# Kernel optimization log

Hardware: AMD Instinct MI355X
Metric: run time of the kernel (lower is better)

Reference implementation:

```python
import math
import jax, jax.numpy as jnp
from jax import lax


D_MODEL = 2048
BATCH = 4
SEQ = 4096
DEPTH = 2

MEM_LEN = 256
RWKV_WIDTH = D_MODEL // 2
RWKV_HEAD = 64
RWKV_HEADS = RWKV_WIDTH // RWKV_HEAD
DECAY_LORA = 64
AAA_LORA = 64
GATE_LORA = 160
RWKV_COLS = 3 * RWKV_WIDTH + DECAY_LORA + AAA_LORA + GATE_LORA
DIFF_WIDTH = D_MODEL - RWKV_WIDTH
DIFF_VHEAD = 128
DIFF_HEADS = DIFF_WIDTH // DIFF_VHEAD
DIFF_QK = DIFF_VHEAD // 2
ROT_DIMS = DIFF_QK // 4
ROPE_THETA = 500000.0
N_IN = RWKV_COLS + 3 * DIFF_WIDTH
BLOCK_Q = 128
XATTN_HEADS = 4
XATTN_HEAD = 128
XATTN_WIDTH = XATTN_HEADS * XATTN_HEAD
PEER_HEADS = 8
PEER_KEYS = 128
PEER_EXPERTS = PEER_KEYS * PEER_KEYS
PEER_HALF = 128
PEER_TOPK = 16
PEER_CHUNK = 64
LN_EPS = 1e-5
GN_EPS = 64e-5
DEEPNORM_ALPHA = (2.0 * DEPTH) ** 0.25
DEEPNORM_BETA = (8.0 * DEPTH) ** -0.25


F32 = jnp.float32


def _f(t):
    return t.astype(F32)


def layer_norm(x, w, b):
    xf = _f(x)
    mu = xf.mean(-1, keepdims=True)
    var = jnp.mean(jnp.square(xf - mu), -1, keepdims=True)
    return ((xf - mu) * lax.rsqrt(var + LN_EPS) * _f(w) + _f(b)).astype(x.dtype)


def rwkv7_scan(r, w, k, v, a, b):
    def step(state, inp):
        r_t, w_t, k_t, v_t, a_t, b_t = inp
        sa = jnp.einsum('bhij,bhj->bhi', state, a_t)
        state = (state * w_t[:, :, None, :] + sa[..., None] * b_t[:, :, None, :]
                 + v_t[..., None] * k_t[:, :, None, :])
        y = jnp.einsum('bhij,bhj->bhi', state, r_t)
        return state, y
    B, S, H, N = r.shape
    xs = tuple(jnp.moveaxis(t, 1, 0) for t in (r, w, k, v, a, b))
    s0 = jnp.zeros((B, H, N, N), F32)
    _, ys = lax.scan(step, s0, xs)
    return jnp.moveaxis(ys, 0, 1)


def rwkv7_time_mix(p, shift_mu, w0, w_up, a0, a_up, g_up, k_k, k_a, r_k, lnx_w, lnx_b):
    B, S, _ = p.shape
    H, N, C = RWKV_HEADS, RWKV_HEAD, RWKV_WIDTH
    pf = _f(p)
    p_prev = jnp.pad(pf, ((0, 0), (1, 0), (0, 0)))[:, :-1]
    pf = pf + (p_prev - pf) * _f(shift_mu)
    r = pf[..., :C]
    k = pf[..., C:2 * C]
    v = pf[..., 2 * C:3 * C]
    o = 3 * C
    wd = pf[..., o:o + DECAY_LORA]
    o += DECAY_LORA
    ad = pf[..., o:o + AAA_LORA]
    o += AAA_LORA
    gd = pf[..., o:o + GATE_LORA]
    w_log = -jax.nn.softplus(-(_f(w0) + jnp.tanh(wd) @ _f(w_up))) - 0.5
    decay = jnp.exp(-jnp.exp(w_log))
    iclr = jax.nn.sigmoid(_f(a0) + ad @ _f(a_up))
    g = jax.nn.sigmoid(gd) @ _f(g_up)
    heads = lambda t: t.reshape(B, S, H, N)
    kk = heads(k * _f(k_k))
    kk = kk / jnp.maximum(jnp.linalg.norm(kk, axis=-1, keepdims=True), 1e-12)
    k = k * (1.0 + (iclr - 1.0) * _f(k_a))
    rh, kh, vh, ih = heads(r), heads(k), heads(v), heads(iclr)
    y = rwkv7_scan(rh, heads(decay), kh, vh, -kk, kk * ih)
    mu = y.mean(-1, keepdims=True)
    var = jnp.mean(jnp.square(y - mu), -1, keepdims=True)
    y = ((y - mu) * lax.rsqrt(var + GN_EPS)).reshape(B, S, C) * _f(lnx_w) + _f(lnx_b)
    bonus = jnp.sum(rh * kh * _f(r_k), -1, keepdims=True) * vh
    return (y + bonus.reshape(B, S, C)) * g


def partial_rope(t, cos, sin):
    half = ROT_DIMS // 2
    t1 = t[..., :half]
    t2 = t[..., half:ROT_DIMS]
    return jnp.concatenate([t1 * cos - t2 * sin, t2 * cos + t1 * sin, t[..., ROT_DIMS:]], -1)


def diff_attention(q, k, v, positions, lam_q1, lam_k1, lam_q2, lam_k2, subln_w, layer_idx):
    B, S, _ = q.shape
    H = DIFF_HEADS
    q = q.reshape(B, S, H, 2, DIFF_QK)
    k = k.reshape(B, S, H, 2, DIFF_QK)
    v = v.reshape(B, S, H, DIFF_VHEAD).transpose(0, 2, 1, 3)
    inv_freq = ROPE_THETA ** (-(jnp.arange(0, ROT_DIMS, 2, dtype=F32) / ROT_DIMS))
    ang = _f(positions)[..., None] * inv_freq
    cos = jnp.cos(ang)[:, :, None, None, :].astype(q.dtype)
    sin = jnp.sin(ang)[:, :, None, None, :].astype(q.dtype)
    q = partial_rope(q, cos, sin).transpose(0, 2, 3, 1, 4)
    k = partial_rope(k, cos, sin).transpose(0, 2, 3, 1, 4)
    lam_init = 0.8 - 0.6 * math.exp(-0.3 * layer_idx)
    lam = (jnp.exp(jnp.sum(_f(lam_q1) * _f(lam_k1))) - jnp.exp(jnp.sum(_f(lam_q2) * _f(lam_k2)))
           + lam_init)
    scale = DIFF_QK ** -0.5
    outs = []
    for i in range(S // BLOCK_Q):
        start, end = i * BLOCK_Q, (i + 1) * BLOCK_Q
        qb = q[:, :, :, start:end]
        kb = k[:, :, :, :end]
        vb = v[:, :, :end]
        s = jnp.einsum('bhcqd,bhckd->bhcqk', qb, kb, preferred_element_type=F32) * scale
        qpos = start + jnp.arange(BLOCK_Q)
        kpos = jnp.arange(end)
        s = jnp.where(kpos[None, :] <= qpos[:, None], s, -jnp.inf)
        pr = jax.nn.softmax(s, axis=-1)
        attn = pr[:, :, 0] - lam * pr[:, :, 1]
        outs.append(jnp.einsum('bhqk,bhkd->bhqd', attn.astype(vb.dtype), vb,
                               preferred_element_type=F32))
    o = jnp.concatenate(outs, axis=2)
    o = o * lax.rsqrt(jnp.mean(jnp.square(o), -1, keepdims=True) + LN_EPS) * _f(subln_w)
    o = o * (1.0 - lam_init)
    return o.transpose(0, 2, 1, 3).reshape(B, S, DIFF_WIDTH)


def memory_cross_attention(x, mem, wq, wk, wv, wo):
    B, S, _ = x.shape
    M = mem.shape[1]
    q = (x @ wq).reshape(B, S, XATTN_HEADS, XATTN_HEAD)
    k = (mem @ wk).reshape(B, M, XATTN_HEADS, XATTN_HEAD)
    v = (mem @ wv).reshape(B, M, XATTN_HEADS, XATTN_HEAD)
    s = jnp.einsum('bshd,bmhd->bhsm', q, k, preferred_element_type=F32) * (XATTN_HEAD ** -0.5)
    pr = jax.nn.softmax(s, axis=-1).astype(v.dtype)
    o = jnp.einsum('bhsm,bmhd->bshd', pr, v).reshape(B, S, XATTN_WIDTH)
    return o @ wo


def peer_ffn(x, pq, subkeys, peer_u, peer_v):
    B, S, D = x.shape
    T = B * S
    K = PEER_TOPK
    xt = x.reshape(T, D)
    q = (xt @ pq).reshape(T, PEER_HEADS, 2, PEER_HALF)
    s = jnp.einsum('thcd,ckd->thck', q, subkeys, preferred_element_type=F32)
    sv, si = lax.top_k(s, K)
    cand = (sv[:, :, 0, :, None] + sv[:, :, 1, None, :]).reshape(T, PEER_HEADS, K * K)
    fv, fi = lax.top_k(cand, K)
    i1 = jnp.take_along_axis(si[:, :, 0], fi // K, axis=-1)
    i2 = jnp.take_along_axis(si[:, :, 1], fi % K, axis=-1)
    experts = (i1 * PEER_KEYS + i2).reshape(T, PEER_HEADS * K)
    gates = jax.nn.softmax(fv, axis=-1).reshape(T, PEER_HEADS * K)
    n_chunks = T // PEER_CHUNK

    def chunk(args):
        xc, ec, gc = args
        hc = jnp.einsum('cd,ced->ce', xc, peer_u[ec], preferred_element_type=F32)
        ac = jax.nn.gelu(hc, approximate=False) * gc
        return jnp.einsum('ce,ced->cd', ac.astype(xc.dtype), peer_v[ec])

    y = lax.map(chunk, (xt.reshape(n_chunks, PEER_CHUNK, D),
                        experts.reshape(n_chunks, PEER_CHUNK, -1),
                        gates.reshape(n_chunks, PEER_CHUNK, -1)))
    return y.reshape(B, S, D).astype(x.dtype)


def setup_inputs(seed: int = 0) -> dict:
    key = jax.random.key(seed)
    ks = jax.random.split(key, 40)
    L = DEPTH
    nrm = lambda k, shape, sc: jax.random.normal(k, shape, F32) * sc
    gain = lambda k, shape: 1.0 + 0.05 * jax.random.normal(k, shape, F32)
    positions = (jnp.arange(SEQ, dtype=jnp.int32)[None, :]
                 + jax.random.randint(ks[2], (BATCH, 1), 0, 1024, dtype=jnp.int32))
    return {
        'x': nrm(ks[0], (BATCH, SEQ, D_MODEL), 1.0),
        'mem': nrm(ks[1], (BATCH, MEM_LEN, D_MODEL), 1.0),
        'positions': positions,
        'w_in': nrm(ks[3], (L, D_MODEL, N_IN), D_MODEL ** -0.5),
        'shift_mu': jax.random.uniform(ks[4], (L, RWKV_COLS), F32),
        'w0': jax.random.uniform(ks[5], (L, RWKV_WIDTH), F32, -6.0, 1.0),
        'w_up': nrm(ks[6], (L, DECAY_LORA, RWKV_WIDTH), 0.5 * DECAY_LORA ** -0.5),
        'a0': nrm(ks[7], (L, RWKV_WIDTH), 0.5),
        'a_up': nrm(ks[8], (L, AAA_LORA, RWKV_WIDTH), AAA_LORA ** -0.5),
        'g_up': nrm(ks[9], (L, GATE_LORA, RWKV_WIDTH), GATE_LORA ** -0.5),
        'k_k': 0.85 + 0.05 * jax.random.normal(ks[10], (L, RWKV_WIDTH), F32),
        'k_a': gain(ks[11], (L, RWKV_WIDTH)),
        'r_k': nrm(ks[12], (L, RWKV_HEADS, RWKV_HEAD), 0.1),
        'lnx_w': gain(ks[13], (L, RWKV_WIDTH)),
        'lnx_b': nrm(ks[14], (L, RWKV_WIDTH), 0.01),
        'lam_q1': nrm(ks[15], (L, DIFF_QK), 0.1),
        'lam_k1': nrm(ks[16], (L, DIFF_QK), 0.1),
        'lam_q2': nrm(ks[17], (L, DIFF_QK), 0.1),
        'lam_k2': nrm(ks[18], (L, DIFF_QK), 0.1),
        'subln_w': gain(ks[19], (L, DIFF_VHEAD)),
        'w_out': nrm(ks[20], (L, D_MODEL, D_MODEL), DEEPNORM_BETA * D_MODEL ** -0.5),
        'ln1_w': gain(ks[21], (L, D_MODEL)),
        'ln1_b': nrm(ks[22], (L, D_MODEL), 0.01),
        'xq': nrm(ks[23], (L, D_MODEL, XATTN_WIDTH), D_MODEL ** -0.5),
        'xk': nrm(ks[24], (L, D_MODEL, XATTN_WIDTH), D_MODEL ** -0.5),
        'xv': nrm(ks[25], (L, D_MODEL, XATTN_WIDTH), D_MODEL ** -0.5),
        'xo': nrm(ks[26], (L, XATTN_WIDTH, D_MODEL), DEEPNORM_BETA * XATTN_WIDTH ** -0.5),
        'ln2_w': gain(ks[27], (L, D_MODEL)),
        'ln2_b': nrm(ks[28], (L, D_MODEL), 0.01),
        'pq': nrm(ks[29], (L, D_MODEL, PEER_HEADS * 2 * PEER_HALF), D_MODEL ** -0.5),
        'subkeys': nrm(ks[30], (L, 2, PEER_KEYS, PEER_HALF), PEER_HALF ** -0.5),
        'peer_u': nrm(ks[31], (L, PEER_EXPERTS, D_MODEL), D_MODEL ** -0.5),
        'peer_v': nrm(ks[32], (L, PEER_EXPERTS, D_MODEL), DEEPNORM_BETA * PEER_HEADS ** -0.5),
        'ln3_w': gain(ks[33], (L, D_MODEL)),
        'ln3_b': nrm(ks[34], (L, D_MODEL), 0.01),
    }


def reference(x, mem, positions, w_in, shift_mu, w0, w_up, a0, a_up, g_up, k_k, k_a, r_k,
              lnx_w, lnx_b, lam_q1, lam_k1, lam_q2, lam_k2, subln_w, w_out, ln1_w, ln1_b,
              xq, xk, xv, xo, ln2_w, ln2_b, pq, subkeys, peer_u, peer_v, ln3_w, ln3_b):
    for l in range(DEPTH):
        proj = x @ w_in[l]
        p_rwkv = proj[..., :RWKV_COLS]
        o = RWKV_COLS
        q = proj[..., o:o + DIFF_WIDTH]
        k = proj[..., o + DIFF_WIDTH:o + 2 * DIFF_WIDTH]
        v = proj[..., o + 2 * DIFF_WIDTH:o + 3 * DIFF_WIDTH]
        y_a = rwkv7_time_mix(p_rwkv, shift_mu[l], w0[l], w_up[l], a0[l], a_up[l], g_up[l],
                             k_k[l], k_a[l], r_k[l], lnx_w[l], lnx_b[l])
        y_b = diff_attention(q, k, v, positions, lam_q1[l], lam_k1[l], lam_q2[l], lam_k2[l],
                             subln_w[l], l)
        mix = jnp.concatenate([y_a, y_b], axis=-1).astype(x.dtype) @ w_out[l]
        x = layer_norm(DEEPNORM_ALPHA * x + mix, ln1_w[l], ln1_b[l])
        xa = memory_cross_attention(x, mem, xq[l], xk[l], xv[l], xo[l])
        x = layer_norm(DEEPNORM_ALPHA * x + xa, ln2_w[l], ln2_b[l])
        xf = peer_ffn(x, pq[l], subkeys[l], peer_u[l], peer_v[l])
        x = layer_norm(DEEPNORM_ALPHA * x + xf, ln3_w[l], ln3_b[l])
    return x
```

## Files before the change

### kernel.hip

```cpp
#include <hip/hip_runtime.h>
#include <hip/hip_bf16.h>
#include <hip/hip_cooperative_groups.h>
#include <stdint.h>
#include <stdio.h>
#include <string.h>
#include <stddef.h>
namespace cg = cooperative_groups;

typedef unsigned short u16;
typedef __attribute__((ext_vector_type(8))) short bf16x8;
typedef __attribute__((ext_vector_type(4))) float f32x4;
typedef __attribute__((ext_vector_type(2))) float f32x2;
typedef __attribute__((ext_vector_type(4))) unsigned int u32x4;

#define D_MODEL 2048
#define BATCH 4
#define SEQ 4096
#define NTOK (BATCH * SEQ)
#define DEPTH 2
#define MEM_LEN 256
#define RW 1024
#define RH 16
#define RCOLS 3360
#define N_IN 6432
#define DIFF_W 1024
#define XW 512
#define LORA_LD 320
#define REC 384
#define ALPHA 1.4142135623730951f
#define NT 512
#define NWV 8

typedef __attribute__((ext_vector_type(2))) __bf16 bf16x2_t;
typedef __attribute__((ext_vector_type(2))) float f32x2_t;
__device__ __forceinline__ uint32_t pack2(float a, float b) {
  bf16x2_t v = __builtin_convertvector((f32x2_t){a, b}, bf16x2_t);
  return __builtin_bit_cast(uint32_t, v);
}
__device__ __forceinline__ u16 f2bf(float f) { return (u16)(pack2(f, 0.f) & 0xffffu); }
__device__ __forceinline__ float bf2f(u16 h) { return __uint_as_float(((uint32_t)h) << 16); }

template <int CTRL>
__device__ __forceinline__ float dpp_f(float x) {
  return __int_as_float(__builtin_amdgcn_update_dpp(0, __float_as_int(x), CTRL, 0xf, 0xf, true));
}
__device__ __forceinline__ float row16_sum(float x) {
  x += dpp_f<0xB1>(x);
  x += dpp_f<0x4E>(x);
  x += dpp_f<0x141>(x);
  x += dpp_f<0x140>(x);
  return x;
}
__device__ __forceinline__ float row16_max(float x) {
  x = fmaxf(x, dpp_f<0xB1>(x));
  x = fmaxf(x, dpp_f<0x4E>(x));
  x = fmaxf(x, dpp_f<0x141>(x));
  x = fmaxf(x, dpp_f<0x140>(x));
  return x;
}
__device__ __forceinline__ float wave_sum(float x) {
  x = row16_sum(x);
  x += __shfl_xor(x, 16);
  x += __shfl_xor(x, 32);
  return x;
}
__device__ __forceinline__ float wave_max(float x) {
  x = row16_max(x);
  x = fmaxf(x, __shfl_xor(x, 16));
  x = fmaxf(x, __shfl_xor(x, 32));
  return x;
}


__device__ __forceinline__ int tid_fresh() { int t = threadIdx.x; asm volatile("" : "+v"(t)); return t; }
__device__ __forceinline__ int sfresh(int x) { asm volatile("" : "+s"(x)); return x; }

__device__ __forceinline__ void d_cvt(const float* __restrict__ src, u16* __restrict__ dst, size_t n8, const int bid0, const int nb0, unsigned char* smem) {
  const int bid = sfresh(bid0), nb = sfresh(nb0);
  const int tidf = tid_fresh();
  for (size_t i = (size_t)bid * NT + tidf; i < n8; i += (size_t)nb * NT) {
    float4 a = ((const float4*)src)[2 * i], b = ((const float4*)src)[2 * i + 1];
    uint4 o;
    o.x = pack2(a.x, a.y); o.y = pack2(a.z, a.w); o.z = pack2(b.x, b.y); o.w = pack2(b.z, b.w);
    ((uint4*)dst)[i] = o;
  }
}
__device__ __forceinline__ void d_cvt_t(const float* __restrict__ src, u16* __restrict__ dst, int K, int N, int ldd, const int bid0, const int nb0, unsigned char* smem) {
  const int bid = sfresh(bid0), nb = sfresh(nb0);
  const int tidf = tid_fresh();
  float (*tile)[65] = (float (*)[65])smem;
  const int ntn = (N + 63) / 64, ntk = (K + 63) / 64;
  const int r16 = tidf >> 4, c4 = (tidf & 15) * 4;
  for (int t = bid; t < ntn * ntk; t += nb) {
    const int tk = t / ntn, tn = t % ntn;
    __syncthreads();
#pragma unroll
    for (int i = 0; i < 2; ++i) {
      const int k = tk * 64 + r16 + 32 * i, n = tn * 64 + c4;
      f32x4 v = (f32x4){0.f, 0.f, 0.f, 0.f};
      if (k < K && n < N) v = *(const f32x4*)(src + (size_t)k * N + n);
      tile[r16 + 32 * i][c4] = v[0]; tile[r16 + 32 * i][c4 + 1] = v[1]; tile[r16 + 32 * i][c4 + 2] = v[2]; tile[r16 + 32 * i][c4 + 3] = v[3];
    }
    __syncthreads();
#pragma unroll
    for (int i = 0; i < 2; ++i) {
      const int n = tn * 64 + r16 + 32 * i, k = tk * 64 + c4;
      if (n < N && k < K) {
        uint2 o;
        o.x = pack2(tile[c4][r16 + 32 * i], tile[c4 + 1][r16 + 32 * i]);
        o.y = pack2(tile[c4 + 2][r16 + 32 * i], tile[c4 + 3][r16 + 32 * i]);
        *(uint2*)(dst + (size_t)n * ldd + k) = o;
      }
    }
  }
}
__device__ __forceinline__ void d_zero16(u16* p, size_t n, const int bid0, const int nb0, unsigned char* smem) {
  const int bid = sfresh(bid0), nb = sfresh(nb0);
  const int tidf = tid_fresh();
  for (size_t i = (size_t)bid * NT + tidf; i < n; i += (size_t)nb * NT) p[i] = 0;
}

#define GBM 128
#define GBN 128
#define GBK 64
#define GLS 72
struct GemmArgs {
  const u16* A; const u16* Bt; int lda, ldb; int M, N, K;
  float* Cf; u16* Cb; int ldc; const float* res; float alpha;
  const float* tab; u16* Cb2;
};
#undef GBM
#undef GBN
#undef GBK
#define GBM 256
#define GBN 256
#define GBK 32
__device__ __forceinline__ int lds_byte(int r, int c) {
  int ob = (r & 15) * 64 + c * 2;
  return (r >> 4) * 1024 + (ob ^ (((ob >> 9) & 1) << 5));
}
__device__ __forceinline__ void stage_rc(int b, int& R, int& C) {
  int st = b >> 10, sb = b & 1023, swz = sb ^ (((sb >> 9) & 1) << 5);
  R = st * 16 + swz / 64;
  C = (swz % 64) / 2;
}
#define G_A_B 16384
#define G_STAGE_B 32768
template <int EPI>
__device__ __forceinline__ void gemm_tile(const GemmArgs& g, int tm, int tn, unsigned char* shm) {
  const int tid = tid_fresh(), lane = tid & 63, wave = tid >> 6;
  const int wm = wave >> 2, wn = wave & 3;
  const int m0 = tm * GBM, n0 = tn * GBN;
  const int KT = g.K / GBK;
  f32x4 acc[8][4];
#pragma unroll
  for (int i = 0; i < 8; ++i)
#pragma unroll
    for (int j = 0; j < 4; ++j) acc[i][j] = (f32x4){0.f, 0.f, 0.f, 0.f};
  const u16* aptr[2]; const u16* bptr[2];
#pragma unroll
  for (int i = 0; i < 2; ++i) {
    int R, C;
    stage_rc((wave * 2 + i) * 1024 + lane * 16, R, C);
    aptr[i] = g.A + (size_t)min(m0 + R, g.M - 1) * g.lda + C;
    bptr[i] = g.Bt + (size_t)min(n0 + R, g.N - 1) * g.ldb + C;
  }
  const int aoff = lds_byte(wm * 128 + (lane & 15), (lane >> 4) * 8);
  const int boff = G_A_B + lds_byte(wn * 64 + (lane & 15), (lane >> 4) * 8);
#define GSTAGE(BUF, KTI) { \
    _Pragma("unroll") for (int i = 0; i < 2; ++i) { \
      __builtin_amdgcn_global_load_lds((const unsigned*)(aptr[i] + (KTI) * GBK), (unsigned*)(shm + (BUF) * G_STAGE_B + (wave * 2 + i) * 1024), 16, 0, 0); \
      __builtin_amdgcn_global_load_lds((const unsigned*)(bptr[i] + (KTI) * GBK), (unsigned*)(shm + (BUF) * G_STAGE_B + G_A_B + (wave * 2 + i) * 1024), 16, 0, 0); } }
#define GCOMPUTE(BUF) { const unsigned char* sb_ = shm + (BUF) * G_STAGE_B; bf16x8 af[8], bfr[4]; \
    _Pragma("unroll") for (int i = 0; i < 8; ++i) af[i] = *(const bf16x8*)(sb_ + aoff + i * 1024); \
    _Pragma("unroll") for (int j = 0; j < 4; ++j) bfr[j] = *(const bf16x8*)(sb_ + boff + j * 1024); \
    _Pragma("unroll") for (int i = 0; i < 8; ++i) _Pragma("unroll") for (int j = 0; j < 4; ++j) \
      acc[i][j] = __builtin_amdgcn_mfma_f32_16x16x32_bf16(af[i], bfr[j], acc[i][j], 0, 0, 0); }
#define GWAIT(NAFTER) { if ((NAFTER) >= 2) asm volatile("s_waitcnt vmcnt(8)" ::: "memory"); \
    else if ((NAFTER) == 1) asm volatile("s_waitcnt vmcnt(4)" ::: "memory"); else asm volatile("s_waitcnt vmcnt(0)" ::: "memory"); }
  __syncthreads();
  GSTAGE(0, 0);
  if (KT > 1) GSTAGE(1, 1);
  if (KT > 2) GSTAGE(2, 2);
  GWAIT(min(KT - 1, 2));
  asm volatile("s_waitcnt lgkmcnt(0)" ::: "memory");
  __builtin_amdgcn_s_barrier();
  {
    int buf = 0;
    for (int kt = 0; kt < KT; ++kt) {
      if (kt + 3 < KT) GSTAGE((buf + 3) & 3, kt + 3);
      GCOMPUTE(buf);
      GWAIT(min(KT - 1, kt + 3) - (kt + 1));
      asm volatile("s_waitcnt lgkmcnt(0)" ::: "memory");
      __builtin_amdgcn_s_barrier();
      buf = (buf + 1) & 3;
    }
  }
#undef GSTAGE
#undef GCOMPUTE
#undef GWAIT
#pragma unroll
  for (int i = 0; i < 8; ++i)
#pragma unroll
    for (int j = 0; j < 4; ++j) {
      int col = n0 + wn * 64 + j * 16 + (lane & 15);
#pragma unroll
      for (int r = 0; r < 4; ++r) {
        int row = m0 + wm * 128 + i * 16 + (lane >> 4) * 4 + r;
        if (EPI == 3) {
          float v = acc[i][j][r];
          if (j == 0) {
            float pv = dpp_f<0x128>(v);
            float cs = g.tab[(size_t)row * 16 + (lane & 7)], sn = g.tab[(size_t)row * 16 + 8 + (lane & 7)];
            v = (lane & 8) ? (v * cs + pv * sn) : (v * cs - pv * sn);
          }
          u16* dst = (col & 1024) ? g.Cb2 : g.Cb;
          dst[(size_t)row * 1024 + (col & 1023)] = f2bf(v);
        } else
        if (col < g.N && row < g.M) {
          size_t o = (size_t)row * g.ldc + col;
          float v = acc[i][j][r];
          if (EPI == 0) g.Cf[o] = v;
          else if (EPI == 1) g.Cb[o] = f2bf(v);
          else if (EPI == 4) { int oc = col & 15; g.Cb[(size_t)row * g.ldc + ((col & ~15) | (oc & 3) | ((oc & 8) >> 1) | ((oc & 4) << 1))] = f2bf(v); }
          else g.Cf[o] = g.alpha * g.res[o] + v;
        }
      }
    }
}
template <int EPI>
__device__ __forceinline__ int gemm_run(const GemmArgs& g, int base, const int bid0, const int nb0, unsigned char* smem) {
  const int bid = sfresh(bid0), nb = sfresh(nb0);
  int ntm = (g.M + GBM - 1) / GBM, ntn = (g.N + GBN - 1) / GBN;
  int nt = ntm * ntn;
  const int per = nb >> 3;
  const int mine = (bid & 7) * per + (bid >> 3);
  for (int idx = (base / nb) * nb + mine; idx < base + nt; idx += nb) {
    if (idx < base) continue;
    int t = idx - base;
    gemm_tile<EPI>(g, t / ntn, t % ntn, smem);
  }
  return base + nt;
}

#define G8_LAS __attribute__((address_space(3)))
struct G8Unit { int pm, pn; };
struct G8Gemm { const u16* A; const u16* Bt; int lda, ldb; int M, N, K; int a_pn_off; int b_shared; };
__device__ __forceinline__ int g8_lds_byte(int r, int c) { const int st = (r >> 4) * 2 + (c >> 5), rr = r & 15, cc = c & 31, ob = rr * 64 + cc * 2; return st * 1024 + (ob ^ (((ob >> 9) & 1) << 5)); }
__device__ __forceinline__ void g8_stage_rc(int b, int& R, int& C) { const int st = b / 1024, sb = b % 1024, swz = sb ^ (((sb >> 9) & 1) << 5); R = (st >> 1) * 16 + swz / 64; C = (st & 1) * 32 + (swz % 64) / 2; }
struct G8Order {
  int nM, nN, nwg, G, c;
  __device__ __forceinline__ void init(int M, int N, int G_, int c_) { nM = M / 256; nN = (N + 255) / 256; nwg = nM * nN; G = G_; c = c_; }
  __device__ __forceinline__ bool next(int i, G8Unit& u) const {
    const long L = (long)i * G + c; if (L >= nwg) return false;
    int wgid = (int)L; { const int q = nwg / 8, r = nwg % 8, xcd = wgid % 8, off = wgid / 8; wgid = (xcd < r ? xcd * (q + 1) : r * (q + 1) + (xcd - r) * q) + off; }
    const int nig = 8 * nN, gid = wgid / nig, fm = gid * 8, gsz = (nM - fm) < 8 ? (nM - fm) : 8;
    u.pm = fm + ((wgid % nig) % gsz); u.pn = (wgid % nig) / gsz; return true;
  }
};
struct G8EpiF32 { float* C; int ldc; int N;
  __device__ __forceinline__ void operator()(const f32x4 (&acc)[2][2][4][2], const G8Unit& u, int wr, int wc, int fr, int fq) const {
#pragma unroll
    for (int ai = 0; ai < 2; ++ai)
#pragma unroll
      for (int m = 0; m < 4; ++m) { float* rowp = C + (size_t)(u.pm * 256 + ai * 128 + wr * 64 + m * 16 + fr) * ldc;
#pragma unroll
        for (int bj = 0; bj < 2; ++bj)
#pragma unroll
          for (int n = 0; n < 2; ++n) { const int c0 = u.pn * 256 + bj * 128 + wc * 32 + n * 16 + 4 * fq; if (c0 < N) *(f32x4*)(rowp + c0) = acc[ai][bj][m][n]; } }
  } };
struct G8EpiResLn { float* C; const float* stats; const float* lnw; const float* lnb; int ldc; float alpha;
  __device__ __forceinline__ void operator()(const f32x4 (&acc)[2][2][4][2], const G8Unit& u, int wr, int wc, int fr, int fq) const {
#pragma unroll
    for (int bj = 0; bj < 2; ++bj)
#pragma unroll
      for (int n = 0; n < 2; ++n) { const int c0 = u.pn * 256 + bj * 128 + wc * 32 + n * 16 + 4 * fq;
        const f32x4 w4 = *(const f32x4*)(lnw + c0), b4 = *(const f32x4*)(lnb + c0);
#pragma unroll
        for (int ai = 0; ai < 2; ++ai)
#pragma unroll
          for (int m = 0; m < 4; ++m) { const size_t row = (size_t)(u.pm * 256 + ai * 128 + wr * 64 + m * 16 + fr); const size_t ro = row * ldc;
            const float2 st = *(const float2*)(stats + row * 2);
            f32x4 r4 = *(const f32x4*)(C + ro + c0);
#pragma unroll
            for (int j = 0; j < 4; ++j) r4[j] = (r4[j] - st.x) * st.y * w4[j] + b4[j];
            *(f32x4*)(C + ro + c0) = r4 * alpha + acc[ai][bj][m][n]; } }
  } };
struct G8EpiRes { float* C; const float* res; int ldc; float alpha;
  __device__ __forceinline__ void operator()(const f32x4 (&acc)[2][2][4][2], const G8Unit& u, int wr, int wc, int fr, int fq) const {
#pragma unroll
    for (int ai = 0; ai < 2; ++ai)
#pragma unroll
      for (int m = 0; m < 4; ++m) { const size_t ro = (size_t)(u.pm * 256 + ai * 128 + wr * 64 + m * 16 + fr) * ldc;
#pragma unroll
        for (int bj = 0; bj < 2; ++bj)
#pragma unroll
          for (int n = 0; n < 2; ++n) { const int c0 = u.pn * 256 + bj * 128 + wc * 32 + n * 16 + 4 * fq;
            f32x4 r4 = *(const f32x4*)(res + ro + c0); *(f32x4*)(C + ro + c0) = r4 * alpha + acc[ai][bj][m][n]; } }
  } };
struct G8EpiBf16 { u16* C; int ldc; int vperm;
  __device__ __forceinline__ void operator()(const f32x4 (&acc)[2][2][4][2], const G8Unit& u, int wr, int wc, int fr, int fq) const {
    const int pos = vperm ? (4 * (fq >> 1) + 8 * (fq & 1)) : 4 * fq;
#pragma unroll
    for (int ai = 0; ai < 2; ++ai)
#pragma unroll
      for (int m = 0; m < 4; ++m) { u16* rowp = C + (size_t)(u.pm * 256 + ai * 128 + wr * 64 + m * 16 + fr) * ldc;
#pragma unroll
        for (int bj = 0; bj < 2; ++bj)
#pragma unroll
          for (int n = 0; n < 2; ++n) { const int c0 = u.pn * 256 + bj * 128 + wc * 32 + n * 16 + pos; const f32x4 v = acc[ai][bj][m][n];
            uint2 o; o.x = pack2(v[0], v[1]); o.y = pack2(v[2], v[3]); *(uint2*)(rowp + c0) = o; } }
  } };
struct G8EpiRope { const float* tab; u16* Q; u16* Kb;
  __device__ __forceinline__ void operator()(const f32x4 (&acc)[2][2][4][2], const G8Unit& u, int wr, int wc, int fr, int fq) const {
#pragma unroll
    for (int ai = 0; ai < 2; ++ai)
#pragma unroll
      for (int m = 0; m < 4; ++m) { const size_t row = (size_t)(u.pm * 256 + ai * 128 + wr * 64 + m * 16 + fr);
#pragma unroll
        for (int bj = 0; bj < 2; ++bj)
#pragma unroll
          for (int n = 0; n < 2; ++n) { const int c0 = u.pn * 256 + bj * 128 + wc * 32 + n * 16 + 4 * fq; f32x4 v = acc[ai][bj][m][n];
            if (n == 0 && (wc & 1) == 0) {
#pragma unroll
              for (int j = 0; j < 4; ++j) {
                const float pv = __shfl_xor(v[j], 32);
                const int dd = (4 * fq + j) & 7;
                const float cs = tab[row * 16 + dd], sn = tab[row * 16 + 8 + dd];
                v[j] = (fq & 2) ? (v[j] * cs + pv * sn) : (v[j] * cs - pv * sn);
              }
            }
            u16* dst = (c0 & 1024) ? Kb : Q;
            if (!(c0 & 1024)) v *= (0.125f * 1.4426950408889634f);
            uint2 o; o.x = pack2(v[0], v[1]); o.y = pack2(v[2], v[3]); *(uint2*)(dst + row * 1024 + (c0 & 1023)) = o; } }
  } };

template <class Epi>
__device__ __forceinline__ void gemm8(unsigned char* smem, const G8Gemm g, const Epi& E, const int bid0, const int nb0) {
  constexpr int BK = 64, HALF = 128, HTB = HALF * BK * 2;
  G8_LAS unsigned char* lds = (G8_LAS unsigned char*)smem;
  G8Order S; S.init(g.M, g.N, sfresh(nb0), sfresh(bid0));
  const int tid = tid_fresh(), wid = __builtin_amdgcn_readfirstlane(tid >> 6), lane = tid & 63, wr = wid >> 2, wc = wid & 3, fr = lane & 15, fq = lane >> 4;
  const int nt = g.K / BK;
  unsigned voffA[2], voffB[2];
#pragma unroll
  for (int i = 0; i < 2; ++i) { int R, C; g8_stage_rc(tid * 16 + i * 8192, R, C); voffA[i] = (unsigned)(R * g.lda + C) * 2u; voffB[i] = (unsigned)(R * g.ldb + C) * 2u; }
  const size_t kstep = (size_t)(BK * 2);
  const size_t hstepA = (size_t)HALF * g.lda * 2, hstepB = (size_t)HALF * g.ldb * 2;
  const size_t tstepA = 2 * hstepA, tstepB = 2 * hstepB;
  const unsigned ldsw = (unsigned)wid * 1024u;
  const int aoff = g8_lds_byte(wr * 64 + fr, fq * 8), boff = g8_lds_byte(wc * 32 + fr, fq * 8);
#define PG8_SA(b, h) (((b) * 2 + (h)) * HTB)
#define PG8_SB(b, h) ((4 + (b) * 2 + (h)) * HTB)
#define PG8_STAGE(bufoff, gbase, voff) do { _Pragma("unroll") for (int _i = 0; _i < 2; ++_i) \
        __builtin_amdgcn_global_load_lds((const unsigned*)((const char*)(gbase) + (voff)[_i]), (G8_LAS unsigned*)(lds + (bufoff) + ldsw + _i * 8192), 16, 0, 0); } while (0)
#define PG8_LDA(dst, b, h) do { _Pragma("unroll") for (int m = 0; m < 4; ++m) _Pragma("unroll") for (int k = 0; k < 2; ++k) dst[m][k] = *(const G8_LAS bf16x8*)(lds + PG8_SA(b, h) + aoff + m * 2048 + k * 1024); } while (0)
#define PG8_LDB(dst, b, h) do { _Pragma("unroll") for (int n = 0; n < 2; ++n) _Pragma("unroll") for (int k = 0; k < 2; ++k) dst[n][k] = *(const G8_LAS bf16x8*)(lds + PG8_SB(b, h) + boff + n * 2048 + k * 1024); } while (0)
#define PG8_MMA(ai, bj, At, Bt) do { __builtin_amdgcn_s_setprio(1); _Pragma("unroll") for (int m = 0; m < 4; ++m) _Pragma("unroll") for (int n = 0; n < 2; ++n) _Pragma("unroll") for (int k = 0; k < 2; ++k) \
        acc[ai][bj][m][n] = __builtin_amdgcn_mfma_f32_16x16x32_bf16(Bt[n][k], At[m][k], acc[ai][bj][m][n], 0, 0, 0); __builtin_amdgcn_s_setprio(0); } while (0)
#define PG8_WAIT_V(n) asm volatile("s_waitcnt vmcnt(" #n ")" ::: "memory")
#define PG8_WAIT_L(n) asm volatile("s_waitcnt lgkmcnt(" #n ")" ::: "memory")
#define PG8_BAR __builtin_amdgcn_s_barrier()
#define PG8_SCHED __builtin_amdgcn_sched_barrier(0)
  __syncthreads();
  G8Unit cur, nxt; int ui = 0;
  if (S.next(0, cur)) {
  f32x4 acc[2][2][4][2];
#pragma unroll
  for (int a = 0; a < 2; ++a)
#pragma unroll
    for (int b = 0; b < 2; ++b)
#pragma unroll
      for (int m = 0; m < 4; ++m)
#pragma unroll
        for (int n = 0; n < 2; ++n) acc[a][b][m][n] = (f32x4){0.f, 0.f, 0.f, 0.f};
  bf16x8 At[4][2], B0[2][2], B1[2][2];
  const char* cA = (const char*)g.A + (size_t)cur.pm * tstepA + (size_t)cur.pn * g.a_pn_off; const char* cB = (const char*)g.Bt + (g.b_shared ? (size_t)0 : (size_t)cur.pn * tstepB);
  PG8_STAGE(PG8_SB(0, 0), cB, voffB); PG8_STAGE(PG8_SA(0, 0), cA, voffA); PG8_STAGE(PG8_SB(0, 1), cB + hstepB, voffB); PG8_STAGE(PG8_SA(0, 1), cA + hstepA, voffA);
  if (wr == 1) PG8_BAR;
  PG8_WAIT_V(4); PG8_BAR;
  PG8_STAGE(PG8_SB(1, 0), cB + kstep, voffB); PG8_STAGE(PG8_SA(1, 0), cA + kstep, voffA); PG8_STAGE(PG8_SB(1, 1), cB + hstepB + kstep, voffB);
  PG8_WAIT_V(6); PG8_BAR;
  for (;;) {
    const bool has_next = S.next(ui + 1, nxt);
    const char* nA = has_next ? (const char*)g.A + (size_t)nxt.pm * tstepA + (size_t)nxt.pn * g.a_pn_off : cA; const char* nB = has_next ? (const char*)g.Bt + (g.b_shared ? (size_t)0 : (size_t)nxt.pn * tstepB) : cB;
    for (int t = 0; t < nt; t += 2) {
      const bool last = (t == nt - 2);
      const char* a1 = cA + (size_t)(t + 1) * kstep;
      const char* a2 = last ? nA : cA + (size_t)(t + 2) * kstep; const char* b2 = last ? nB : cB + (size_t)(t + 2) * kstep;
      const char* a3 = a2 + kstep; const char* b3 = b2 + kstep;
      PG8_LDB(B0, 0, 0); PG8_SCHED; PG8_LDA(At, 0, 0); PG8_STAGE(PG8_SA(1, 1), a1 + hstepA, voffA);
      PG8_WAIT_L(8); PG8_BAR; PG8_WAIT_L(0); PG8_MMA(0, 0, At, B0); PG8_BAR; PG8_SCHED;
      PG8_LDB(B1, 0, 1); PG8_STAGE(PG8_SB(0, 0), b2, voffB);
      PG8_BAR; PG8_WAIT_L(0); PG8_MMA(0, 1, At, B1); PG8_BAR;
      PG8_LDA(At, 0, 1); PG8_STAGE(PG8_SA(0, 0), a2, voffA);
      PG8_BAR; PG8_WAIT_L(0); PG8_MMA(1, 0, At, B0); PG8_BAR; PG8_SCHED;
      PG8_STAGE(PG8_SB(0, 1), b2 + hstepB, voffB);
      PG8_WAIT_V(6); PG8_BAR; PG8_MMA(1, 1, At, B1); PG8_BAR;
      PG8_LDB(B0, 1, 0); PG8_SCHED; PG8_LDA(At, 1, 0); PG8_STAGE(PG8_SA(0, 1), a2 + hstepA, voffA);
      PG8_WAIT_L(8); PG8_BAR; PG8_WAIT_L(0); PG8_MMA(0, 0, At, B0); PG8_BAR; PG8_SCHED;
      PG8_LDB(B1, 1, 1); PG8_STAGE(PG8_SB(1, 0), b3, voffB);
      PG8_BAR; PG8_WAIT_L(0); PG8_MMA(0, 1, At, B1); PG8_BAR;
      PG8_LDA(At, 1, 1); PG8_STAGE(PG8_SA(1, 0), a3, voffA);
      PG8_BAR; PG8_WAIT_L(0); PG8_MMA(1, 0, At, B0); PG8_BAR; PG8_SCHED;
      PG8_STAGE(PG8_SB(1, 1), b3 + hstepB, voffB);
      PG8_WAIT_V(6); PG8_BAR; PG8_MMA(1, 1, At, B1); PG8_BAR;
    }
    E(acc, cur, wr, wc, fr, fq);
    if (!has_next) break;
#pragma unroll
    for (int a = 0; a < 2; ++a)
#pragma unroll
      for (int b = 0; b < 2; ++b)
#pragma unroll
        for (int m = 0; m < 4; ++m)
#pragma unroll
          for (int n = 0; n < 2; ++n) acc[a][b][m][n] = (f32x4){0.f, 0.f, 0.f, 0.f};
    cur = nxt; cA = nA; cB = nB; ++ui;
  }
  PG8_WAIT_V(0);
  if (wr == 0) PG8_BAR;
  PG8_BAR;
  }
#undef PG8_SA
#undef PG8_SB
#undef PG8_STAGE
#undef PG8_LDA
#undef PG8_LDB
#undef PG8_MMA
#undef PG8_WAIT_V
#undef PG8_WAIT_L
#undef PG8_BAR
#undef PG8_SCHED
  __syncthreads();
}

__device__ __forceinline__ void d_ln(const float* pre, const float* __restrict__ w, const float* __restrict__ b,
                                            float* outf, u16* __restrict__ outb, float* __restrict__ stats, int rows, const int bid0, const int nb0, unsigned char* smem) {
  const int bid = sfresh(bid0), nb = sfresh(nb0);
  const int tidf = tid_fresh();
  int lane = tidf & 63, wave = tidf >> 6;
  for (int row0 = (bid * NWV + wave) * 2; row0 < rows; row0 += nb * NWV * 2) {
    f32x4 v[2][8];
    float s[2] = {0.f, 0.f};
#pragma unroll
    for (int u = 0; u < 2; ++u) {
      const f32x4* p = (const f32x4*)(pre + (size_t)(row0 + u) * D_MODEL);
#pragma unroll
      for (int i = 0; i < 8; ++i) v[u][i] = p[lane + 64 * i];
    }
#pragma unroll
    for (int u = 0; u < 2; ++u) {
#pragma unroll
      for (int i = 0; i < 8; ++i) s[u] += (v[u][i][0] + v[u][i][1]) + (v[u][i][2] + v[u][i][3]);
    }
    float mu[2], rs[2];
#pragma unroll
    for (int u = 0; u < 2; ++u) mu[u] = wave_sum(s[u]) * (1.0f / D_MODEL);
#pragma unroll
    for (int u = 0; u < 2; ++u) {
      float q = 0.f;
#pragma unroll
      for (int i = 0; i < 8; ++i)
#pragma unroll
        for (int j = 0; j < 4; ++j) { float d = v[u][i][j] - mu[u]; q += d * d; }
      rs[u] = q;
    }
#pragma unroll
    for (int u = 0; u < 2; ++u) rs[u] = rsqrtf(wave_sum(rs[u]) * (1.0f / D_MODEL) + 1e-5f);
    if (stats && lane < 2) { float2 st; st.x = lane ? mu[1] : mu[0]; st.y = lane ? rs[1] : rs[0]; *(float2*)(stats + (size_t)(row0 + lane) * 2) = st; }
#pragma unroll
    for (int i = 0; i < 8; ++i) {
      f32x4 ww = ((const f32x4*)w)[lane + 64 * i], bb = ((const f32x4*)b)[lane + 64 * i];
#pragma unroll
      for (int u = 0; u < 2; ++u) {
        f32x4 o;
#pragma unroll
        for (int j = 0; j < 4; ++j) o[j] = (v[u][i][j] - mu[u]) * rs[u] * ww[j] + bb[j];
        if (outf) ((f32x4*)(outf + (size_t)(row0 + u) * D_MODEL))[lane + 64 * i] = o;
        uint2 ob; ob.x = pack2(o[0], o[1]); ob.y = pack2(o[2], o[3]);
        ((uint2*)(outb + (size_t)(row0 + u) * D_MODEL))[lane + 64 * i] = ob;
      }
    }
  }
}

__device__ __forceinline__ void d_rwkv_prep1(const float* __restrict__ proj, const float* __restrict__ mu, u16* __restrict__ lin, const int bid0, const int nb0, unsigned char* smem) {
  const int bid = sfresh(bid0), nb = sfresh(nb0);
  const int tidf = tid_fresh();
  const unsigned total = (unsigned)NTOK * LORA_LD;
  for (unsigned i = (unsigned)bid * NT + (unsigned)tidf; i < total; i += (unsigned)nb * NT) {
    const int t = (int)(i / (unsigned)LORA_LD), c = (int)(i % (unsigned)LORA_LD);
    float out = 0.f;
    if (c < 288) {
      int col = 3072 + c;
      float p = proj[(size_t)t * RCOLS + col];
      float pp = ((t % SEQ) == 0) ? 0.f : proj[(size_t)(t - 1) * RCOLS + col];
      float x = p + (pp - p) * mu[col];
      if (c < 64) out = 1.f - 2.f * __builtin_amdgcn_rcpf(1.f + __expf(2.f * x));
      else if (c < 128) out = x;
      else out = __builtin_amdgcn_rcpf(1.f + __expf(-x));
    }
    lin[i] = f2bf(out);
  }
}

struct Prep2Args {
  const float* proj; const float* mu; const float* lw; const float* la;
  const float* w0; const float* a0; const float* k_k; const float* k_a; const float* r_k;
  float* wrec; u16* prec; float* bon;
};
__device__ __forceinline__ void prep2_load(const Prep2Args& a, int it, int lane, float (&pr)[5], float (&pk)[5], float (&pv)[5], float (&lw)[4], float (&la)[4]) {
  const int h = it & (RH - 1), t0 = (it >> 4) * 4;
  const int s0 = t0 % SEQ;
  const int c = h * 64 + lane;
  const float* p0 = a.proj + (size_t)t0 * RCOLS;
  pr[0] = pk[0] = pv[0] = 0.f;
  if (s0 != 0) { pr[0] = p0[c - RCOLS]; pk[0] = p0[RW + c - RCOLS]; pv[0] = p0[2 * RW + c - RCOLS]; }
#pragma unroll
  for (int u = 0; u < 4; ++u) {
    pr[u + 1] = p0[(size_t)u * RCOLS + c]; pk[u + 1] = p0[(size_t)u * RCOLS + RW + c]; pv[u + 1] = p0[(size_t)u * RCOLS + 2 * RW + c];
    lw[u] = a.lw[(size_t)(t0 + u) * RW + c]; la[u] = a.la[(size_t)(t0 + u) * RW + c];
  }
}
__device__ __forceinline__ void d_rwkv_prep2(Prep2Args a, const int bid0, const int nb0, unsigned char* smem) {
  const int bid = sfresh(bid0), nb = sfresh(nb0);
  const int tidf = tid_fresh();
  int lane = tidf & 63, wave = tidf >> 6;
  constexpr int NITEM = (NTOK / 4) * RH;
  const int stride = nb * NWV;
  int it = bid * NWV + wave;
  if (it >= NITEM) return;
  float npr[5], npk[5], npv[5], nlw[4], nla[4];
  prep2_load(a, it, lane, npr, npk, npv, nlw, nla);
  for (; it < NITEM; it += stride) {
    const int h = it & (RH - 1), t0 = (it >> 4) * 4;
    const int b = t0 / SEQ, s0 = t0 % SEQ;
    const int c = h * 64 + lane;
    const float mur = a.mu[c], muk = a.mu[RW + c], muv = a.mu[2 * RW + c];
    const float w0c = a.w0[c], a0c = a.a0[c], kkc = a.k_k[c], kac = a.k_a[c], rkc = a.r_k[c];
    float pr[5], pk[5], pv[5], lw[4], la[4];
#pragma unroll
    for (int u = 0; u < 5; ++u) { pr[u] = npr[u]; pk[u] = npk[u]; pv[u] = npv[u]; }
#pragma unroll
    for (int u = 0; u < 4; ++u) { lw[u] = nlw[u]; la[u] = nla[u]; }
    { const int itn = (it + stride < NITEM) ? it + stride : it; prep2_load(a, itn, lane, npr, npk, npv, nlw, nla); }
    float r[4], k[4], v[4], decay[4], iclr[4], kk[4], nrm[4], k2[4], bonus[4];
#pragma unroll
    for (int u = 0; u < 4; ++u) {
      r[u] = pr[u + 1] + (pr[u] - pr[u + 1]) * mur;
      k[u] = pk[u + 1] + (pk[u] - pk[u + 1]) * muk;
      v[u] = pv[u + 1] + (pv[u] - pv[u + 1]) * muv;
      float nz = -(w0c + lw[u]);
      float sp = fmaxf(nz, 0.f) + __logf(1.f + __expf(-fabsf(nz)));
      decay[u] = __expf(-__expf(-sp - 0.5f));
      iclr[u] = __builtin_amdgcn_rcpf(1.f + __expf(-(a0c + la[u])));
      kk[u] = k[u] * kkc;
      nrm[u] = kk[u] * kk[u];
      k2[u] = k[u] * (1.f + (iclr[u] - 1.f) * kac);
      bonus[u] = r[u] * k2[u] * rkc;
    }
#pragma unroll
    for (int u = 0; u < 4; ++u) { nrm[u] = wave_sum(nrm[u]); bonus[u] = wave_sum(bonus[u]); }
#pragma unroll
    for (int u = 0; u < 4; ++u) {
      float kn = kk[u] * __builtin_amdgcn_rcpf(fmaxf(__builtin_amdgcn_sqrtf(nrm[u]), 1e-12f));
      size_t ri = (size_t)(b * RH + h) * SEQ + s0 + u;
      a.wrec[ri * 64 + lane] = decay[u];
      u16* pr16 = a.prec + ri * 320;
      pr16[lane] = f2bf(k2[u]);
      pr16[64 + lane] = f2bf(-kn);
      pr16[128 + lane] = f2bf(kn * iclr[u]);
      pr16[192 + lane] = f2bf(r[u]);
      pr16[256 + lane] = f2bf(v[u]);
      if (lane == 0) a.bon[(size_t)(t0 + u) * RH + h] = bonus[u];
    }
  }
}

#define SC_TC 16
__device__ __forceinline__ void scan_store_p(float* sRec, int c, u32x4 v) {
  int step = c / 40, within = c % 40;
  int arr = within >> 3, col8 = (within & 7) * 8;
  float* d = sRec + step * REC + 64 + arr * 64 + col8;
  f32x4 lo, hi;
  lo[0] = __uint_as_float(v[0] << 16); lo[1] = __uint_as_float(v[0] & 0xffff0000u);
  lo[2] = __uint_as_float(v[1] << 16); lo[3] = __uint_as_float(v[1] & 0xffff0000u);
  hi[0] = __uint_as_float(v[2] << 16); hi[1] = __uint_as_float(v[2] & 0xffff0000u);
  hi[2] = __uint_as_float(v[3] << 16); hi[3] = __uint_as_float(v[3] & 0xffff0000u);
  *(f32x4*)d = lo;
  *(f32x4*)(d + 4) = hi;
}
#define SCAN_ITEMS (BATCH * RH * 4)
#define SC_BUF (SC_TC * REC)
struct TabCvt { const float* pu; const float* pv; unsigned char* Ub; unsigned char* Vb; float* usinv; float* vsinv; };
__device__ __forceinline__ void tab_row_store(const f32x4 (&v)[8], unsigned char* dst, float* sinv, int row, bool natural, int lane) {
  float amax = 0.f;
#pragma unroll
  for (int i = 0; i < 8; ++i)
#pragma unroll
    for (int j = 0; j < 4; ++j) amax = fmaxf(amax, fabsf(v[i][j]));
  amax = wave_max(amax);
  float scale = 1.f, inv = 1.f;
  if (amax > 0.f) { scale = 6.0f / amax; inv = amax * (1.0f / 6.0f); }
  u32x4 o;
#pragma unroll
  for (int k = 0; k < 4; ++k) {
    unsigned w = 0u;
    w = __builtin_amdgcn_cvt_scalef32_pk_fp4_f32(w, v[2 * k][0] * scale, v[2 * k][1] * scale, 1.0f, 0);
    w = __builtin_amdgcn_cvt_scalef32_pk_fp4_f32(w, v[2 * k][2] * scale, v[2 * k][3] * scale, 1.0f, 1);
    w = __builtin_amdgcn_cvt_scalef32_pk_fp4_f32(w, v[2 * k + 1][0] * scale, v[2 * k + 1][1] * scale, 1.0f, 2);
    w = __builtin_amdgcn_cvt_scalef32_pk_fp4_f32(w, v[2 * k + 1][2] * scale, v[2 * k + 1][3] * scale, 1.0f, 3);
    o[k] = w;
  }
  if (natural) {
    uint2 lo; lo.x = o[0]; lo.y = o[1];
    uint2 hi; hi.x = o[2]; hi.y = o[3];
    *(uint2*)(dst + (size_t)row * (D_MODEL / 2) + lane * 8) = lo;
    *(uint2*)(dst + (size_t)row * (D_MODEL / 2) + 512 + lane * 8) = hi;
  } else {
    *(u32x4*)(dst + (size_t)row * (D_MODEL / 2) + lane * 16) = o;
  }
  if (lane == 0) sinv[row] = inv;
}
__device__ __forceinline__ void d_rwkv_scan(const float* __restrict__ wrec, const u16* __restrict__ prec, float* __restrict__ yraw, const TabCvt tc, const int bid0, const int nb0, unsigned char* smem) {
  const int bid = sfresh(bid0), nb = sfresh(nb0);
  const int tidf = tid_fresh();
  float* sRec0 = (float*)smem;
  float* sY0 = sRec0 + 2 * SC_BUF;
  const int tid = tidf, lane = tid & 63, wave = __builtin_amdgcn_readfirstlane(tid >> 6);
  const int cg = lane & 15, rg = lane >> 4;
  const bool helper = wave >= 4;
  const int ht = tid - 256;
  constexpr int NCH = SEQ / SC_TC;
  for (int item = bid; item < SCAN_ITEMS; item += nb) {
    const int bh = item >> 2, rb = item & 3;
    const int b = bh / RH, h = bh % RH;
    const f32x4* wsrc = (const f32x4*)(wrec + (size_t)bh * SEQ * 64);
    const u32x4* psrc = (const u32x4*)(prec + (size_t)bh * SEQ * 320);
    const int rowl = (wave & 3) * 4 + rg;
    const int row = rb * 16 + rowl;
    f32x2 S01 = (f32x2){0.f, 0.f}, S23 = S01;
    f32x4 pw = (f32x4){0.f, 0.f, 0.f, 0.f};
    u32x4 p0 = (u32x4){0u, 0u, 0u, 0u}, p1 = p0, p2 = p0;
    f32x4 trow[8];
#pragma unroll
    for (int i = 0; i < 8; ++i) trow[i] = (f32x4){0.f, 0.f, 0.f, 0.f};
    __syncthreads();
    if (helper) {
      pw = wsrc[ht]; p0 = psrc[ht]; p1 = psrc[ht + 256]; if (ht < 128) p2 = psrc[ht + 512];
      *(f32x4*)(sRec0 + (ht >> 4) * REC + (ht & 15) * 4) = pw;
      scan_store_p(sRec0, ht, p0); scan_store_p(sRec0, ht + 256, p1); if (ht < 128) scan_store_p(sRec0, ht + 512, p2);
      pw = wsrc[256 + ht]; { const u32x4* ps = psrc + 640; p0 = ps[ht]; p1 = ps[ht + 256]; if (ht < 128) p2 = ps[ht + 512]; }
    }
    __syncthreads();
    for (int ch = 0; ch < NCH; ++ch) {
      float* sRec = sRec0 + (ch & 1) * SC_BUF;
      float* sY = sY0 + (ch & 1) * (SC_TC * 256);
      if (!helper) {
        const float* rc0 = sRec + 4 * cg;
        const float* rv0 = sRec + 320 + row;
        f32x4 Wa[2], Ka[2], Aa[2], Ba[2], Ra[2], Wb[2], Kb[2], Ab[2], Bb[2], Rb[2];
        float va[2], vb[2];
#define SC_LOAD(W, K, A, B, R, V, G) { _Pragma("unroll") for (int u = 0; u < 2; ++u) { const float* rc = rc0 + ((G) * 2 + u) * REC; \
          W[u] = *(const f32x4*)(rc); K[u] = *(const f32x4*)(rc + 64); A[u] = *(const f32x4*)(rc + 128); B[u] = *(const f32x4*)(rc + 192); \
          R[u] = *(const f32x4*)(rc + 256); V[u] = rv0[((G) * 2 + u) * REC]; } }
#define SC_GROUP(W, K, A, B, R, V, G) { float yy[2]; \
          _Pragma("unroll") for (int u = 0; u < 2; ++u) { \
            const f32x2 v2 = (f32x2){V[u], V[u]}; \
            const f32x2 p01 = __builtin_elementwise_fma(S01, W[u].lo, K[u].lo * v2), p23 = __builtin_elementwise_fma(S23, W[u].hi, K[u].hi * v2); \
            const f32x2 t = __builtin_elementwise_fma(S23, A[u].hi, S01 * A[u].lo); \
            float sa = t[0] + t[1]; \
            sa = row16_sum(sa); \
            const f32x2 sa2 = (f32x2){sa, sa}; \
            S01 = __builtin_elementwise_fma(sa2, B[u].lo, p01); S23 = __builtin_elementwise_fma(sa2, B[u].hi, p23); \
            const f32x2 yv = __builtin_elementwise_fma(S23, R[u].hi, S01 * R[u].lo); \
            yy[u] = yv[0] + yv[1]; } \
          _Pragma("unroll") for (int u = 0; u < 2; ++u) sY[(((G) * 2 + u) * 16 + rowl) * 16 + cg] = yy[u]; }
        SC_LOAD(Wa, Ka, Aa, Ba, Ra, va, 0);
        SC_LOAD(Wb, Kb, Ab, Bb, Rb, vb, 1);
        SC_GROUP(Wa, Ka, Aa, Ba, Ra, va, 0);
        SC_LOAD(Wa, Ka, Aa, Ba, Ra, va, 2);
        SC_GROUP(Wb, Kb, Ab, Bb, Rb, vb, 1);
        SC_LOAD(Wb, Kb, Ab, Bb, Rb, vb, 3);
        SC_GROUP(Wa, Ka, Aa, Ba, Ra, va, 2);
        SC_LOAD(Wa, Ka, Aa, Ba, Ra, va, 4);
        SC_GROUP(Wb, Kb, Ab, Bb, Rb, vb, 3);
        SC_LOAD(Wb, Kb, Ab, Bb, Rb, vb, 5);
        SC_GROUP(Wa, Ka, Aa, Ba, Ra, va, 4);
        SC_LOAD(Wa, Ka, Aa, Ba, Ra, va, 6);
        SC_GROUP(Wb, Kb, Ab, Bb, Rb, vb, 5);
        SC_LOAD(Wb, Kb, Ab, Bb, Rb, vb, 7);
        SC_GROUP(Wa, Ka, Aa, Ba, Ra, va, 6);
        SC_GROUP(Wb, Kb, Ab, Bb, Rb, vb, 7);
#undef SC_LOAD
#undef SC_GROUP
      } else {
        if (tc.pu) {
          const int hw = wave - 4;
          if (ch >= 1 && ch <= 32) {
            const int sl = (ch - 1) * 4 + hw;
            const bool isv = sl >= 64;
            tab_row_store(trow, isv ? tc.Vb : tc.Ub, isv ? tc.vsinv : tc.usinv, bid * 64 + (sl & 63), !isv, lane);
          }
          if (ch < 32) {
            const int sl = ch * 4 + hw;
            const bool isv = sl >= 64;
            const f32x4* rp = (const f32x4*)((isv ? tc.pv : tc.pu) + (size_t)(bid * 64 + (sl & 63)) * D_MODEL);
#pragma unroll
            for (int q = 0; q < 2; ++q)
#pragma unroll
              for (int k = 0; k < 4; ++k) trow[q * 4 + k] = rp[q * 256 + lane * 4 + k];
          }
        }
        if (ch + 1 < NCH) {
          float* dR = sRec0 + ((ch + 1) & 1) * SC_BUF;
          *(f32x4*)(dR + (ht >> 4) * REC + (ht & 15) * 4) = pw;
          scan_store_p(dR, ht, p0); scan_store_p(dR, ht + 256, p1); if (ht < 128) scan_store_p(dR, ht + 512, p2);
          if (ch + 2 < NCH) {
            pw = wsrc[(size_t)(ch + 2) * 256 + ht];
            const u32x4* ps = psrc + (size_t)(ch + 2) * 640;
            p0 = ps[ht]; p1 = ps[ht + 256]; if (ht < 128) p2 = ps[ht + 512];
          }
        }
        if (ch >= 1) {
          const float* pY = sY0 + ((ch - 1) & 1) * (SC_TC * 256);
          const int st = ht >> 4, r = ht & 15;
          const f32x4* yp = (const f32x4*)(pY + (st * 16 + r) * 16);
          f32x4 y0 = yp[0], y1 = yp[1], y2 = yp[2], y3 = yp[3];
          yraw[((size_t)b * SEQ + (ch - 1) * SC_TC + st) * RW + h * 64 + rb * 16 + r] =
              ((y0[0] + y0[1]) + (y0[2] + y0[3])) + ((y1[0] + y1[1]) + (y1[2] + y1[3])) + (((y2[0] + y2[1]) + (y2[2] + y2[3])) + ((y3[0] + y3[1]) + (y3[2] + y3[3])));
        }
      }
      __syncthreads();
    }
    if (helper) {
      const float* pY = sY0 + ((NCH - 1) & 1) * (SC_TC * 256);
      const int st = ht >> 4, r = ht & 15;
      const f32x4* yp = (const f32x4*)(pY + (st * 16 + r) * 16);
      f32x4 y0 = yp[0], y1 = yp[1], y2 = yp[2], y3 = yp[3];
      yraw[((size_t)b * SEQ + (NCH - 1) * SC_TC + st) * RW + h * 64 + rb * 16 + r] =
          ((y0[0] + y0[1]) + (y0[2] + y0[3])) + ((y1[0] + y1[1]) + (y1[2] + y1[3])) + (((y2[0] + y2[1]) + (y2[2] + y2[3])) + ((y3[0] + y3[1]) + (y3[2] + y3[3])));
    }
  }
}

__device__ __forceinline__ void d_rwkv_post(const float* __restrict__ yraw, const float* __restrict__ proj, const float* __restrict__ mu,
                                                   const float* __restrict__ bon, const float* __restrict__ gate, const float* __restrict__ lnw,
                                                   const float* __restrict__ lnb, u16* __restrict__ cat, const int bid0, const int nb0, unsigned char* smem) {
  const int bid = sfresh(bid0), nb = sfresh(nb0);
  const int tidf = tid_fresh();
  int lane = tidf & 63, wave = tidf >> 6;
  for (int it = bid * NWV + wave; it < (NTOK / 4) * RH; it += nb * NWV) {
    const int h = it & (RH - 1), t0 = (it >> 4) * 4;
    const int s0 = t0 % SEQ;
    const int c = h * 64 + lane;
    const float muv = mu[2 * RW + c], lw_ = lnw[c], lb_ = lnb[c];
    float y[4], pv[5], g[4], bo[4];
    const float* p0 = proj + (size_t)t0 * RCOLS + 2 * RW + c;
    pv[0] = 0.f;
    if (s0 != 0) pv[0] = p0[-RCOLS];
#pragma unroll
    for (int u = 0; u < 4; ++u) {
      y[u] = yraw[(size_t)(t0 + u) * RW + c];
      pv[u + 1] = p0[(size_t)u * RCOLS];
      g[u] = gate[(size_t)(t0 + u) * RW + c];
      bo[u] = bon[(size_t)(t0 + u) * RH + h];
    }
    float mean[4], var[4];
#pragma unroll
    for (int u = 0; u < 4; ++u) { mean[u] = wave_sum(y[u]) * (1.f / 64.f); var[u] = wave_sum(y[u] * y[u]) * (1.f / 64.f); }
#pragma unroll
    for (int u = 0; u < 4; ++u) var[u] = fmaxf(var[u] - mean[u] * mean[u], 0.f);
#pragma unroll
    for (int u = 0; u < 4; ++u) {
      float yn = (y[u] - mean[u]) * __builtin_amdgcn_rsqf(var[u] + 64e-5f) * lw_ + lb_;
      float v = pv[u + 1] + (pv[u] - pv[u + 1]) * muv;
      cat[(size_t)(t0 + u) * D_MODEL + c] = f2bf((yn + bo[u] * v) * g[u]);
    }
  }
}

__device__ __forceinline__ void d_rope_table(const int* __restrict__ pos, float* __restrict__ tab, const int bid0, const int nb0, unsigned char* smem) {
  const int bid = sfresh(bid0), nb = sfresh(nb0);
  const int tidf = tid_fresh();
  for (int i = bid * NT + tidf; i < NTOK * 8; i += nb * NT) {
    int t = i >> 3, dd = i & 7;
    float inv = (dd & 4) ? ((dd & 2) ? ((dd & 1) ? 1.031338537721246e-05f : 5.3182958969449883e-05f)
                                     : ((dd & 1) ? 0.0002742481756762073f : 0.001414213562373095f))
                         : ((dd & 2) ? ((dd & 1) ? 0.0072926647372171093f : 0.037606030930863933f)
                                     : ((dd & 1) ? 0.19392274474868576f : 1.0f));
    float ang = (float)pos[t] * inv;
    float sn, cs;
    sincosf(ang, &sn, &cs);
    tab[(size_t)t * 16 + dd] = cs;
    tab[(size_t)t * 16 + 8 + dd] = sn;
  }
}

struct AttnArgs {
  const u16* Q; int ldq;
  const u16* K; int ldk;
  const u16* Vt; int ldv;
  u16* O; int ldo; int ocol0;
  int nb, nh, sq, sk;
  float scale;
  const float* lq1; const float* lk1; const float* lq2; const float* lk2; const float* subw; float lam_init;
  const float* Qf0; const float* Qf1;
};
template <int DQK, int NCOMP, bool CAUSAL>
__device__ __forceinline__ void attn_item(const AttnArgs& a, int b, int h, int qt, u16* smem) {
  constexpr int KS = DQK + 8;
  constexpr int KST = DQK / 32;
  u16* sK = smem;
  u16* sV = sK + NCOMP * 64 * KS;
  u16* sP = sV + 128 * 72;
  const int tid = tid_fresh() & 255, lane = tid & 63, wave = tid >> 6;
  const int l15 = lane & 15, l4 = lane >> 4;
  const int hq = h * (NCOMP * DQK);
  const size_t qrow0 = (size_t)b * a.sq + qt * 64 + wave * 16;
  const float sc = a.scale * 1.4426950408889634f;

  bf16x8 qf[NCOMP][KST];
#pragma unroll
  for (int c = 0; c < NCOMP; ++c)
#pragma unroll
    for (int ks = 0; ks < KST; ++ks)
    {
      if (!CAUSAL) {
        const size_t qo = (qrow0 + l15) * a.ldq + hq + c * DQK + ks * 32 + l4 * 8;
        f32x4 x0 = *(const f32x4*)(a.Qf0 + qo), x1 = *(const f32x4*)(a.Qf0 + qo + 4);
        f32x4 y0 = *(const f32x4*)(a.Qf1 + qo), y1 = *(const f32x4*)(a.Qf1 + qo + 4);
        u32x4 pk_ = (u32x4){pack2(x0[0] + y0[0], x0[1] + y0[1]), pack2(x0[2] + y0[2], x0[3] + y0[3]),
                            pack2(x1[0] + y1[0], x1[1] + y1[1]), pack2(x1[2] + y1[2], x1[3] + y1[3])};
        qf[c][ks] = __builtin_bit_cast(bf16x8, pk_);
      } else
      qf[c][ks] = *(const bf16x8*)(a.Q + (qrow0 + l15) * a.ldq + hq + c * DQK + ks * 32 + l4 * 8);
    }

  f32x4 O[NCOMP][8];
  float m[NCOMP][4], l[NCOMP][4];
#pragma unroll
  for (int c = 0; c < NCOMP; ++c) {
#pragma unroll
    for (int d = 0; d < 8; ++d) O[c][d] = (f32x4){0.f, 0.f, 0.f, 0.f};
#pragma unroll
    for (int i = 0; i < 4; ++i) { m[c][i] = -INFINITY; l[c][i] = 0.f; }
  }
  const int nkt = CAUSAL ? (qt + 1) : (a.sk / 64);
  constexpr int KCH = NCOMP * 64 * (DQK / 8) / 256;
  u32x4 rk[KCH], rv[4];
  auto gload = [&](int kt) {
#pragma unroll
    for (int i = 0; i < KCH; ++i) {
      int cidx = tid + 256 * i;
      int kc = cidx % (DQK / 8), rowc = cidx / (DQK / 8);
      int c = rowc / 64, key = rowc % 64;
      rk[i] = *(const u32x4*)(a.K + ((size_t)b * a.sk + kt * 64 + key) * a.ldk + hq + c * DQK + kc * 8);
    }
#pragma unroll
    for (int i = 0; i < 4; ++i) {
      int cidx = tid + 256 * i;
      int kc = cidx & 7, dv = cidx >> 3;
      rv[i] = *(const u32x4*)(a.Vt + (size_t)(h * 128 + dv) * a.ldv + (size_t)b * a.sk + kt * 64 + kc * 8);
    }
  };
  auto swrite = [&]() {
#pragma unroll
    for (int i = 0; i < KCH; ++i) {
      int cidx = tid + 256 * i;
      int kc = cidx % (DQK / 8), rowc = cidx / (DQK / 8);
      *(u32x4*)(sK + rowc * KS + kc * 8) = rk[i];
    }
#pragma unroll
    for (int i = 0; i < 4; ++i) {
      int cidx = tid + 256 * i;
      int kc = cidx & 7, dv = cidx >> 3;
      *(u32x4*)(sV + dv * 72 + kc * 8) = rv[i];
    }
  };
  gload(0);
  for (int kt = 0; kt < nkt; ++kt) {
    __syncthreads();
    swrite();
    __syncthreads();
    if (kt + 1 < nkt) gload(kt + 1);
#pragma unroll
    for (int c = 0; c < NCOMP; ++c) {
      f32x4 S[4];
#pragma unroll
      for (int sub = 0; sub < 4; ++sub) {
        f32x4 acc = (f32x4){0.f, 0.f, 0.f, 0.f};
#pragma unroll
        for (int ks = 0; ks < KST; ++ks) {
          bf16x8 kf = *(const bf16x8*)(sK + (c * 64 + sub * 16 + l15) * KS + ks * 32 + l4 * 8);
          acc = __builtin_amdgcn_mfma_f32_16x16x32_bf16(qf[c][ks], kf, acc, 0, 0, 0);
        }
        S[sub] = acc;
      }
#pragma unroll
      for (int sub = 0; sub < 4; ++sub)
#pragma unroll
        for (int i = 0; i < 4; ++i) {
          float sv_ = S[sub][i] * sc;
          if (CAUSAL && kt == qt) {
            int keyl = sub * 16 + l15, rowl = wave * 16 + l4 * 4 + i;
            if (keyl > rowl) sv_ = -INFINITY;
          }
          S[sub][i] = sv_;
        }
#pragma unroll
      for (int i = 0; i < 4; ++i) {
        float mx = fmaxf(fmaxf(S[0][i], S[1][i]), fmaxf(S[2][i], S[3][i]));
        mx = row16_max(mx);
        float mn = fmaxf(m[c][i], mx);
        float alpha = exp2f(m[c][i] - mn);
        m[c][i] = mn;
        float ps = 0.f;
#pragma unroll
        for (int sub = 0; sub < 4; ++sub) {
          float pe = exp2f(S[sub][i] - mn);
          S[sub][i] = pe;
          ps += pe;
        }
        l[c][i] = l[c][i] * alpha + ps;
#pragma unroll
        for (int d = 0; d < 8; ++d) O[c][d][i] *= alpha;
      }
      u16* pw = sP + wave * 16 * 72;
      __syncthreads();
#pragma unroll
      for (int sub = 0; sub < 4; ++sub)
#pragma unroll
        for (int i = 0; i < 4; ++i) pw[(l4 * 4 + i) * 72 + sub * 16 + l15] = f2bf(S[sub][i]);
      __syncthreads();
#pragma unroll
      for (int ks = 0; ks < 2; ++ks) {
        bf16x8 pf = *(const bf16x8*)(pw + l15 * 72 + ks * 32 + l4 * 8);
#pragma unroll
        for (int d = 0; d < 8; ++d) {
          bf16x8 vf = *(const bf16x8*)(sV + (d * 16 + l15) * 72 + ks * 32 + l4 * 8);
          O[c][d] = __builtin_amdgcn_mfma_f32_16x16x32_bf16(pf, vf, O[c][d], 0, 0, 0);
        }
      }
    }
  }
  float inv[NCOMP][4];
#pragma unroll
  for (int c = 0; c < NCOMP; ++c)
#pragma unroll
    for (int i = 0; i < 4; ++i) inv[c][i] = 1.f / row16_sum(l[c][i]);
  if (NCOMP == 2) {
    float s1 = 0.f, s2 = 0.f;
    for (int j = 0; j < 64; ++j) { s1 += a.lq1[j] * a.lk1[j]; s2 += a.lq2[j] * a.lk2[j]; }
    float lam = expf(s1) - expf(s2) + a.lam_init;
    float ss[4] = {0.f, 0.f, 0.f, 0.f};
#pragma unroll
    for (int d = 0; d < 8; ++d)
#pragma unroll
      for (int i = 0; i < 4; ++i) {
        float o = O[0][d][i] * inv[0][i] - lam * (O[NCOMP - 1][d][i] * inv[NCOMP - 1][i]);
        O[0][d][i] = o;
        ss[i] += o * o;
      }
#pragma unroll
    for (int i = 0; i < 4; ++i) ss[i] = rsqrtf(row16_sum(ss[i]) * (1.f / 128.f) + 1e-5f) * (1.f - a.lam_init);
#pragma unroll
    for (int d = 0; d < 8; ++d) {
      float sw = a.subw[d * 16 + l15];
#pragma unroll
      for (int i = 0; i < 4; ++i)
        a.O[(qrow0 + l4 * 4 + i) * a.ldo + a.ocol0 + h * 128 + d * 16 + l15] = f2bf(O[0][d][i] * ss[i] * sw);
    }
  } else {
#pragma unroll
    for (int d = 0; d < 8; ++d)
#pragma unroll
      for (int i = 0; i < 4; ++i)
        a.O[(qrow0 + l4 * 4 + i) * a.ldo + a.ocol0 + h * 128 + d * 16 + l15] = f2bf(O[0][d][i] * inv[0][i]);
  }
}
typedef __attribute__((ext_vector_type(16))) float f32x16;
__device__ __forceinline__ void attn2_item(const AttnArgs& a, float* u1, int b, int h, int qb, int c, unsigned char* shm) {
  const int tid = tid_fresh(), lane = tid & 63, wave = tid >> 6;
  const int q = lane & 31, hh = lane >> 5;
  const int q0 = qb * 256 + wave * 32;
  const size_t qrow = (size_t)b * SEQ + q0 + q;
  const float sc = 0.125f * 1.4426950408889634f;
  bf16x8 qf[4];
#pragma unroll
  for (int s = 0; s < 4; ++s) qf[s] = *(const bf16x8*)(a.Q + qrow * 1024 + h * 128 + c * 64 + 16 * s + 8 * hh);
  f32x16 O[4];
  float m = -INFINITY, l = 0.f;
#pragma unroll
  for (int t = 0; t < 4; ++t)
#pragma unroll
    for (int r = 0; r < 16; ++r) O[t][r] = 0.f;
  const int nkt = 4 * qb + 4;
  unsigned koff[1], voff[2];
  {
    int row = 8 * wave + (lane >> 3);
    int chunk = (lane & 7) ^ ((row >> 1) & 7);
    koff[0] = (unsigned)(row * 1024 + chunk * 8);
  }
#pragma unroll
  for (int i = 0; i < 2; ++i) {
    int row = 8 * (wave * 2 + i) + (lane >> 3);
    int chunk = (lane & 7) ^ ((row >> 1) & 7);
    voff[i] = (unsigned)(row * NTOK + chunk * 8);
  }
  const u16* kbase = a.K + (size_t)b * SEQ * 1024 + h * 128 + c * 64;
  const u16* vbase = a.Vt + (size_t)h * 128 * NTOK + (size_t)b * SEQ;
#define A2_STAGE(BUF, KT) { \
    __builtin_amdgcn_global_load_lds((const unsigned*)(kbase + (size_t)(KT) * 64 * 1024 + koff[0]), (unsigned*)(shm + (BUF) * 24576 + wave * 1024), 16, 0, 0); \
    _Pragma("unroll") for (int i = 0; i < 2; ++i) \
      __builtin_amdgcn_global_load_lds((const unsigned*)(vbase + (KT) * 64 + voff[i]), (unsigned*)(shm + (BUF) * 24576 + 8192 + (wave * 2 + i) * 1024), 16, 0, 0); }
#define A2_KFRAG(BASE, T_, s_) (*(const bf16x8*)((BASE) + (32 * (T_) + q) * 128 + (((2 * (s_) + hh) ^ (((32 * (T_) + q) >> 1) & 7)) << 4)))
#define A2_VFRAG(BASE, t_, s2_) (*(const bf16x8*)((BASE) + (32 * (t_) + q) * 128 + (((2 * (s2_) + hh) ^ (((32 * (t_) + q) >> 1) & 7)) << 4)))
#define A2_EXPQ(J) { _Pragma("unroll") for (int r_ = 0; r_ < 8; r_ += 2) { \
      float p0 = __builtin_amdgcn_exp2f(S[(J) >> 1][((J) & 1) * 8 + r_]), p1 = __builtin_amdgcn_exp2f(S[(J) >> 1][((J) & 1) * 8 + r_ + 1]); \
      ps += p0 + p1; pk[(J) >> 1][((J) & 1) * 4 + (r_ >> 1)] = pack2(p0, p1); } }
#define A2_PV(VF, J) { u32x4 pw_ = (u32x4){pk[(J) >> 1][((J) & 1) * 4 + 0], pk[(J) >> 1][((J) & 1) * 4 + 1], pk[(J) >> 1][((J) & 1) * 4 + 2], pk[(J) >> 1][((J) & 1) * 4 + 3]}; \
      bf16x8 pf = __builtin_bit_cast(bf16x8, pw_); \
      _Pragma("unroll") for (int t = 0; t < 4; ++t) O[t] = __builtin_amdgcn_mfma_f32_32x32x16_bf16(VF[t], pf, O[t], 0, 0, 0); }
#define A2_TILE(BUF, KT) { \
    const unsigned char* vim = shm + (BUF) * 24576 + 8192; const unsigned char* kimn = shm + (((BUF) + 1) & 3) * 24576; \
      \
      \
    const float negm = ((KT) == 0) ? 0.f : -m; \
    f32x16 S[2]; \
    _Pragma("unroll") for (int T = 0; T < 2; ++T) { \
      _Pragma("unroll") for (int r = 0; r < 16; ++r) S[T][r] = negm; \
      _Pragma("unroll") for (int s = 0; s < 4; ++s) S[T] = __builtin_amdgcn_mfma_f32_32x32x16_bf16(kf[T][s], qf[s], S[T], 0, 0, 0); } \
    bf16x8 vfa[4], vfb[4]; \
    _Pragma("unroll") for (int t = 0; t < 4; ++t) vfa[t] = A2_VFRAG(vim, t, 0); \
    __builtin_amdgcn_sched_barrier(0); \
    if ((KT) * 64 + 63 > q0) {     \
      _Pragma("unroll") for (int T = 0; T < 2; ++T) _Pragma("unroll") for (int r = 0; r < 16; ++r) { \
        int key = (KT) * 64 + 32 * T + 8 * (r >> 2) + 4 * hh + (r & 3); if (key > q0 + q) S[T][r] = -INFINITY; } } \
    float mx = -INFINITY; \
    _Pragma("unroll") for (int T = 0; T < 2; ++T) _Pragma("unroll") for (int r = 0; r < 16; ++r) mx = fmaxf(mx, S[T][r]); \
    mx = fmaxf(mx, __shfl_xor(mx, 32)); \
    if ((KT) == 0) {               \
      m = mx; \
      _Pragma("unroll") for (int T = 0; T < 2; ++T) _Pragma("unroll") for (int r = 0; r < 16; ++r) S[T][r] -= mx; \
    } else if (__any(mx > 6.0f)) {     \
      const float d = fmaxf(mx, 0.f); \
      const float alpha = __builtin_amdgcn_exp2f(-d); \
      m += d; l *= alpha; \
      _Pragma("unroll") for (int t = 0; t < 4; ++t) _Pragma("unroll") for (int r = 0; r < 16; ++r) O[t][r] *= alpha; \
      _Pragma("unroll") for (int T = 0; T < 2; ++T) _Pragma("unroll") for (int r = 0; r < 16; ++r) S[T][r] -= d; } \
    float ps = 0.f; \
    uint32_t pk[2][8]; \
    A2_EXPQ(0); \
    __builtin_amdgcn_sched_barrier(0); \
    _Pragma("unroll") for (int t = 0; t < 4; ++t) vfb[t] = A2_VFRAG(vim, t, 1); \
    kf[0][0] = A2_KFRAG(kimn, 0, 0); kf[0][1] = A2_KFRAG(kimn, 0, 1); \
    A2_EXPQ(1); A2_PV(vfa, 0); \
    __builtin_amdgcn_sched_barrier(0); \
    _Pragma("unroll") for (int t = 0; t < 4; ++t) vfa[t] = A2_VFRAG(vim, t, 2); \
    kf[0][2] = A2_KFRAG(kimn, 0, 2); kf[0][3] = A2_KFRAG(kimn, 0, 3); \
    A2_EXPQ(2); A2_PV(vfb, 1); \
    __builtin_amdgcn_sched_barrier(0); \
    _Pragma("unroll") for (int t = 0; t < 4; ++t) vfb[t] = A2_VFRAG(vim, t, 3); \
    kf[1][0] = A2_KFRAG(kimn, 1, 0); kf[1][1] = A2_KFRAG(kimn, 1, 1); \
    A2_EXPQ(3); A2_PV(vfa, 2); \
    __builtin_amdgcn_sched_barrier(0); \
    kf[1][2] = A2_KFRAG(kimn, 1, 2); kf[1][3] = A2_KFRAG(kimn, 1, 3); \
    A2_PV(vfb, 3); \
    __builtin_amdgcn_sched_barrier(0); \
    l += ps; }
  __syncthreads();
  A2_STAGE(0, 0);
  A2_STAGE(1, 1);
  A2_STAGE(2, 2);
  asm volatile("s_waitcnt vmcnt(3)" ::: "memory");
  asm volatile("s_waitcnt lgkmcnt(0)" ::: "memory");
  __builtin_amdgcn_s_barrier();
  {
    bf16x8 kf[2][4];
#pragma unroll
    for (int T = 0; T < 2; ++T)
#pragma unroll
      for (int s = 0; s < 4; ++s) kf[T][s] = A2_KFRAG(shm, T, s);
    int buf = 0;
    for (int kt = 0; kt < nkt; ++kt) {
      if (kt + 3 < nkt) A2_STAGE((buf + 3) & 3, kt + 3);
      A2_TILE(buf, kt);
      if (kt + 3 < nkt) asm volatile("s_waitcnt vmcnt(3)" ::: "memory"); else asm volatile("s_waitcnt vmcnt(0)" ::: "memory");
      asm volatile("s_waitcnt lgkmcnt(0)" ::: "memory");
      __builtin_amdgcn_s_barrier();
      buf = (buf + 1) & 3;
    }
  }
#undef A2_KFRAG
#undef A2_VFRAG
#undef A2_EXPQ
#undef A2_PV
#undef A2_STAGE
#undef A2_TILE
  const float inv = 1.f / (l + __shfl_xor(l, 32));
  float* urow = u1 + qrow * 1024 + h * 128;
  if (c == 0) {
#pragma unroll
    for (int t = 0; t < 4; ++t)
#pragma unroll
      for (int g = 0; g < 4; ++g) {
        const int dv = 32 * t + 8 * g + 4 * hh;
        *(f32x4*)(urow + dv) = (f32x4){O[t][4 * g] * inv, O[t][4 * g + 1] * inv, O[t][4 * g + 2] * inv, O[t][4 * g + 3] * inv};
      }
    return;
  }
  float s1 = 0.f, s2 = 0.f;
  for (int j = 0; j < 64; ++j) { s1 += a.lq1[j] * a.lk1[j]; s2 += a.lq2[j] * a.lk2[j]; }
  const float lam = expf(s1) - expf(s2) + a.lam_init;
  const float c1 = lam * inv;
  float ss = 0.f;
#pragma unroll
  for (int t = 0; t < 4; ++t)
#pragma unroll
    for (int g = 0; g < 4; ++g) {
      const int dv = 32 * t + 8 * g + 4 * hh;
      f32x4 u4 = *(const f32x4*)(urow + dv);
#pragma unroll
      for (int i = 0; i < 4; ++i) { float o = u4[i] - c1 * O[t][4 * g + i]; O[t][4 * g + i] = o; ss += o * o; }
    }
  ss += __shfl_xor(ss, 32);
  const float rn = rsqrtf(ss * (1.f / 128.f) + 1e-5f) * (1.f - a.lam_init);
  u16* orow = a.O + qrow * a.ldo + a.ocol0 + h * 128;
#pragma unroll
  for (int t = 0; t < 4; ++t)
#pragma unroll
    for (int g = 0; g < 4; ++g) {
      const int dv = 32 * t + 8 * g + 4 * hh;
      f32x4 w4 = *(const f32x4*)(a.subw + dv);
      uint2 ov;
      ov.x = pack2(O[t][4 * g + 0] * rn * w4[0], O[t][4 * g + 1] * rn * w4[1]);
      ov.y = pack2(O[t][4 * g + 2] * rn * w4[2], O[t][4 * g + 3] * rn * w4[3]);
      *(uint2*)(orow + dv) = ov;
    }
}


__device__ __forceinline__ void xattn2_item(const AttnArgs& a, int b, int h, int qb, unsigned char* shm) {
  const int tid = tid_fresh(), lane = tid & 63, wave = tid >> 6;
  const int q = lane & 31, hh = lane >> 5;
  const int q0 = qb * 256 + wave * 32;
  const size_t qrow = (size_t)b * SEQ + q0 + q;
  const float qs = 0.08838834764831845f * 1.4426950408889634f;
  f32x4 qa[8][2], qb2[8][2];
  {
    const float* q0p = a.Qf0 + qrow * 512 + h * 128 + 8 * hh;
    const float* q1p = a.Qf1 + qrow * 512 + h * 128 + 8 * hh;
#pragma unroll
    for (int s = 0; s < 8; ++s) {
      qa[s][0] = *(const f32x4*)(q0p + 16 * s); qa[s][1] = *(const f32x4*)(q0p + 16 * s + 4);
      qb2[s][0] = *(const f32x4*)(q1p + 16 * s); qb2[s][1] = *(const f32x4*)(q1p + 16 * s + 4);
    }
  }
  __syncthreads();
#pragma unroll
  for (int kt = 0; kt < 4; ++kt) {
#pragma unroll
    for (int i = 0; i < 2; ++i) {
      const int n = wave * 2 + i;
      { const int row = 4 * n + (lane >> 4), chunk = (lane & 15) ^ (row & 15);
        const u16* src = a.K + ((size_t)(b * MEM_LEN + kt * 64 + row) * 512 + h * 128 + chunk * 8);
        __builtin_amdgcn_global_load_lds((const unsigned*)src, (unsigned*)(shm + kt * 32768 + n * 1024), 16, 0, 0); }
      { const int row = 8 * n + (lane >> 3), chunk = (lane & 7) ^ ((row >> 1) & 7);
        const u16* src = a.Vt + ((size_t)(h * 128 + row) * (BATCH * MEM_LEN) + b * MEM_LEN + kt * 64 + chunk * 8);
        __builtin_amdgcn_global_load_lds((const unsigned*)src, (unsigned*)(shm + kt * 32768 + 16384 + n * 1024), 16, 0, 0); }
    }
  }
  bf16x8 qf[8];
#pragma unroll
  for (int s = 0; s < 8; ++s) {
    const f32x4 a0 = qa[s][0], a1 = qa[s][1], b0 = qb2[s][0], b1 = qb2[s][1];
    u32x4 w;
    w[0] = pack2((a0[0] + b0[0]) * qs, (a0[1] + b0[1]) * qs); w[1] = pack2((a0[2] + b0[2]) * qs, (a0[3] + b0[3]) * qs);
    w[2] = pack2((a1[0] + b1[0]) * qs, (a1[1] + b1[1]) * qs); w[3] = pack2((a1[2] + b1[2]) * qs, (a1[3] + b1[3]) * qs);
    qf[s] = __builtin_bit_cast(bf16x8, w);
  }
  f32x16 O[4];
  float m = 0.f, l = 0.f;
#pragma unroll
  for (int t = 0; t < 4; ++t)
#pragma unroll
    for (int r = 0; r < 16; ++r) O[t][r] = 0.f;
#define XA_KFRAG(BASE, T_, s_) (*(const bf16x8*)((BASE) + (32 * (T_) + q) * 256 + (((2 * (s_) + hh) ^ ((32 * (T_) + q) & 15)) << 4)))
#define XA_VFRAG(BASE, t_, s2_) (*(const bf16x8*)((BASE) + (32 * (t_) + q) * 128 + (((2 * (s2_) + hh) ^ (((32 * (t_) + q) >> 1) & 7)) << 4)))
#define XA_EXPQ(J) { _Pragma("unroll") for (int r_ = 0; r_ < 8; r_ += 2) { \
      float p0 = __builtin_amdgcn_exp2f(S[(J) >> 1][((J) & 1) * 8 + r_]), p1 = __builtin_amdgcn_exp2f(S[(J) >> 1][((J) & 1) * 8 + r_ + 1]); \
      ps += p0 + p1; pk[(J) >> 1][((J) & 1) * 4 + (r_ >> 1)] = pack2(p0, p1); } }
#define XA_PV(VF, J) { u32x4 pw_ = (u32x4){pk[(J) >> 1][((J) & 1) * 4 + 0], pk[(J) >> 1][((J) & 1) * 4 + 1], pk[(J) >> 1][((J) & 1) * 4 + 2], pk[(J) >> 1][((J) & 1) * 4 + 3]}; \
      bf16x8 pf = __builtin_bit_cast(bf16x8, pw_); \
      _Pragma("unroll") for (int t = 0; t < 4; ++t) O[t] = __builtin_amdgcn_mfma_f32_32x32x16_bf16(VF[t], pf, O[t], 0, 0, 0); }
#define XA_TILE(KT) { \
    const unsigned char* kim = shm + (KT) * 32768; const unsigned char* vim = kim + 16384; \
    const float negm = ((KT) == 0) ? 0.f : -m; \
    f32x16 S[2]; \
    _Pragma("unroll") for (int T = 0; T < 2; ++T) { \
      _Pragma("unroll") for (int r = 0; r < 16; ++r) S[T][r] = negm; \
      bf16x8 ka[4], kb[4]; \
      _Pragma("unroll") for (int s = 0; s < 4; ++s) ka[s] = XA_KFRAG(kim, T, s); \
      _Pragma("unroll") for (int s = 0; s < 4; ++s) kb[s] = XA_KFRAG(kim, T, 4 + s); \
      __builtin_amdgcn_sched_barrier(0); \
      _Pragma("unroll") for (int s = 0; s < 4; ++s) S[T] = __builtin_amdgcn_mfma_f32_32x32x16_bf16(ka[s], qf[s], S[T], 0, 0, 0); \
      _Pragma("unroll") for (int s = 0; s < 4; ++s) S[T] = __builtin_amdgcn_mfma_f32_32x32x16_bf16(kb[s], qf[4 + s], S[T], 0, 0, 0); \
      __builtin_amdgcn_sched_barrier(0); } \
    bf16x8 vfa[4], vfb[4]; \
    _Pragma("unroll") for (int t = 0; t < 4; ++t) vfa[t] = XA_VFRAG(vim, t, 0); \
    float mx = -INFINITY; \
    _Pragma("unroll") for (int T = 0; T < 2; ++T) _Pragma("unroll") for (int r = 0; r < 16; ++r) mx = fmaxf(mx, S[T][r]); \
    mx = fmaxf(mx, __shfl_xor(mx, 32)); \
    if ((KT) == 0) { \
      m = mx; \
      _Pragma("unroll") for (int T = 0; T < 2; ++T) _Pragma("unroll") for (int r = 0; r < 16; ++r) S[T][r] -= mx; \
    } else if (__any(mx > 6.0f)) { \
      const float d = fmaxf(mx, 0.f); \
      const float alpha = __builtin_amdgcn_exp2f(-d); \
      m += d; l *= alpha; \
      _Pragma("unroll") for (int t = 0; t < 4; ++t) _Pragma("unroll") for (int r = 0; r < 16; ++r) O[t][r] *= alpha; \
      _Pragma("unroll") for (int T = 0; T < 2; ++T) _Pragma("unroll") for (int r = 0; r < 16; ++r) S[T][r] -= d; } \
    float ps = 0.f; \
    uint32_t pk[2][8]; \
    XA_EXPQ(0); \
    __builtin_amdgcn_sched_barrier(0); \
    _Pragma("unroll") for (int t = 0; t < 4; ++t) vfb[t] = XA_VFRAG(vim, t, 1); \
    XA_EXPQ(1); XA_PV(vfa, 0); \
    __builtin_amdgcn_sched_barrier(0); \
    _Pragma("unroll") for (int t = 0; t < 4; ++t) vfa[t] = XA_VFRAG(vim, t, 2); \
    XA_EXPQ(2); XA_PV(vfb, 1); \
    __builtin_amdgcn_sched_barrier(0); \
    _Pragma("unroll") for (int t = 0; t < 4; ++t) vfb[t] = XA_VFRAG(vim, t, 3); \
    XA_EXPQ(3); XA_PV(vfa, 2); \
    __builtin_amdgcn_sched_barrier(0); \
    XA_PV(vfb, 3); \
    __builtin_amdgcn_sched_barrier(0); \
    l += ps; }
  asm volatile("s_waitcnt vmcnt(12)" ::: "memory"); __builtin_amdgcn_s_barrier();
  XA_TILE(0);
  asm volatile("s_waitcnt vmcnt(8)" ::: "memory"); __builtin_amdgcn_s_barrier();
  XA_TILE(1);
  asm volatile("s_waitcnt vmcnt(4)" ::: "memory"); __builtin_amdgcn_s_barrier();
  XA_TILE(2);
  asm volatile("s_waitcnt vmcnt(0)" ::: "memory"); __builtin_amdgcn_s_barrier();
  XA_TILE(3);
#undef XA_KFRAG
#undef XA_VFRAG
#undef XA_EXPQ
#undef XA_PV
#undef XA_TILE
  const float inv = 1.f / (l + __shfl_xor(l, 32));
  u16* orow = a.O + qrow * a.ldo + a.ocol0 + h * 128;
#pragma unroll
  for (int t = 0; t < 4; ++t)
#pragma unroll
    for (int g = 0; g < 4; ++g) {
      const int dv = 32 * t + 8 * g + 4 * hh;
      uint2 ov;
      ov.x = pack2(O[t][4 * g + 0] * inv, O[t][4 * g + 1] * inv);
      ov.y = pack2(O[t][4 * g + 2] * inv, O[t][4 * g + 3] * inv);
      *(uint2*)(orow + dv) = ov;
    }
}

__device__ __forceinline__ uint32_t fkey(float f) {
  uint32_t u = __float_as_uint(f);
  return (u & 0x80000000u) ? ~u : (u | 0x80000000u);
}
template <int E>
__device__ __forceinline__ void top16_select(const uint32_t (&key)[E], bool (&sel)[E], int lane) {
  uint32_t prefix = 0;
  int k = 16, R = 64 * E, b = 31;
  for (; b >= 0; --b) {
    uint32_t cand = prefix | (1u << b);
    int cnt = 0;
#pragma unroll
    for (int e = 0; e < E; ++e) cnt += __popcll(__ballot((key[e] >> b) == (cand >> b)));
    if (cnt >= k) { prefix = cand; R = cnt; } else { k -= cnt; R -= cnt; }
    if (R == k) break;
  }
  if (R == k) {
    int bb = b < 0 ? 0 : b;
#pragma unroll
    for (int e = 0; e < E; ++e) sel[e] = (key[e] >> bb) >= (prefix >> bb);
    return;
  }
  int taken = 0;
  uint64_t lt = (lane == 0) ? 0ull : (~0ull >> (64 - lane));
#pragma unroll
  for (int e = 0; e < E; ++e) {
    bool eq = key[e] == prefix;
    uint64_t bm = __ballot(eq);
    int rank = taken + __popcll(bm & lt);
    sel[e] = (key[e] > prefix) || (eq && rank < k);
    taken += __popcll(bm);
  }
}
template <int CTRL>
__device__ __forceinline__ uint32_t dpp_u(uint32_t x) { return (uint32_t)__builtin_amdgcn_update_dpp(0, (int)x, CTRL, 0xf, 0xf, true); }
__device__ __forceinline__ uint32_t wave_max_u32(uint32_t x) {
  x = max(x, dpp_u<0xB1>(x));
  x = max(x, dpp_u<0x4E>(x));
  x = max(x, dpp_u<0x141>(x));
  x = max(x, dpp_u<0x140>(x));
  const uint32_t r0 = (uint32_t)__builtin_amdgcn_readlane((int)x, 0), r1 = (uint32_t)__builtin_amdgcn_readlane((int)x, 16);
  const uint32_t r2 = (uint32_t)__builtin_amdgcn_readlane((int)x, 32), r3 = (uint32_t)__builtin_amdgcn_readlane((int)x, 48);
  return max(max(r0, r1), max(r2, r3));
}
template <int NCH, int E>
__device__ __forceinline__ void top16_select_n(const uint32_t (&key)[NCH][E], bool (&sel)[NCH][E], int lane) {
  uint32_t prefix[NCH];
  int cntp[NCH];
#pragma unroll
  for (int c = 0; c < NCH; ++c) {
    uint32_t m = key[c][0];
#pragma unroll
    for (int e = 1; e < E; ++e) m = max(m, key[c][e]);
    prefix[c] = wave_max_u32(m) & 0xFF800000u;
    cntp[c] = 0;
  }
  int need = NCH;
  for (int j = 0; j < 6 && need != 0; ++j) {
    need = 0;
#pragma unroll
    for (int c = 0; c < NCH; ++c) {
      if (cntp[c] < 16) {
        if (j != 0) prefix[c] = prefix[c] >= 0x00800000u ? prefix[c] - 0x00800000u : 0u;
        int cnt = 0;
#pragma unroll
        for (int e = 0; e < E; ++e) cnt += __popcll(__ballot(key[c][e] >= prefix[c]));
        cntp[c] = cnt;
        need += (cnt < 16);
      }
    }
  }
  uint32_t startbit = 0x00400000u;
  if (need != 0) {
#pragma unroll
    for (int c = 0; c < NCH; ++c) { prefix[c] = 0; cntp[c] = 64 * E; }
    startbit = 0x80000000u;
  }
  int tot0 = 0;
#pragma unroll
  for (int c = 0; c < NCH; ++c) tot0 += cntp[c];
  if (tot0 != 16 * NCH)
  for (uint32_t bit = startbit; bit != 0u; bit >>= 1) {
    int tot = 0;
#pragma unroll
    for (int c = 0; c < NCH; ++c) {
      const uint32_t cand = prefix[c] | bit;
      int cnt = 0;
#pragma unroll
      for (int e = 0; e < E; ++e) cnt += __popcll(__ballot(key[c][e] >= cand));
      const bool up = cnt >= 16;
      prefix[c] = up ? cand : prefix[c];
      cntp[c] = up ? cnt : cntp[c];
      tot += cntp[c];
    }
    if (tot == 16 * NCH) break;
  }
  const uint64_t lt = (lane == 0) ? 0ull : (~0ull >> (64 - lane));
#pragma unroll
  for (int c = 0; c < NCH; ++c) {
    if (cntp[c] == 16) {
#pragma unroll
      for (int e = 0; e < E; ++e) sel[c][e] = key[c][e] >= prefix[c];
    } else {
      int ngt = 0;
#pragma unroll
      for (int e = 0; e < E; ++e) ngt += __popcll(__ballot(key[c][e] > prefix[c]));
      const int kk = 16 - ngt;
      int taken = 0;
#pragma unroll
      for (int e = 0; e < E; ++e) {
        bool eq = key[c][e] == prefix[c];
        uint64_t bm = __ballot(eq);
        sel[c][e] = (key[c][e] > prefix[c]) || (eq && taken + __popcll(bm & lt) < kk);
        taken += __popcll(bm);
      }
    }
  }
}
__device__ __forceinline__ void d_peer_topk(const float* __restrict__ scores, int* __restrict__ experts, float* __restrict__ gates, const int bid0, const int nb0, unsigned char* smem) {
  const int bid = sfresh(bid0), nb = sfresh(nb0);
  const int tidf = tid_fresh();
  int lane = tidf & 63, wave = tidf >> 6;
  float (*sv)[2][16] = (float (*)[2][16])(smem + wave * 512);
  int (*si)[2][16] = (int (*)[2][16])(smem + NWV * 512 + wave * 512);
  const uint64_t lt = (lane == 0) ? 0ull : (~0ull >> (64 - lane));
  for (int it0 = (bid * NWV + wave) * 2; it0 < NTOK * 8; it0 += nb * NWV * 2) {
    float s[4][2]; uint32_t key[4][2]; bool sel[4][2];
#pragma unroll
    for (int u = 0; u < 2; ++u) {
      const int it = it0 + u, t = it >> 3, h = it & 7;
      const float* sp = scores + (size_t)t * 2048 + h * 256;
#pragma unroll
      for (int c = 0; c < 2; ++c) { s[u * 2 + c][0] = sp[c * 128 + lane]; s[u * 2 + c][1] = sp[c * 128 + 64 + lane]; }
    }
#pragma unroll
    for (int c = 0; c < 4; ++c) { key[c][0] = fkey(s[c][0]); key[c][1] = fkey(s[c][1]); }
    top16_select_n<4, 2>(key, sel, lane);
#pragma unroll
    for (int c = 0; c < 4; ++c) {
      int base = 0;
#pragma unroll
      for (int e = 0; e < 2; ++e) {
        uint64_t bm = __ballot(sel[c][e]);
        if (sel[c][e]) { int p = base + __popcll(bm & lt); sv[c >> 1][c & 1][p] = s[c][e]; si[c >> 1][c & 1][p] = lane + 64 * e; }
        base += __popcll(bm);
      }
    }
    __builtin_amdgcn_wave_barrier();
    __threadfence_block();
    float cv[2][4]; uint32_t ck[2][4]; bool csel[2][4];
#pragma unroll
    for (int u = 0; u < 2; ++u)
#pragma unroll
      for (int e = 0; e < 4; ++e) {
        int ci = e * 64 + lane;
        cv[u][e] = sv[u][0][ci >> 4] + sv[u][1][ci & 15];
        ck[u][e] = fkey(cv[u][e]);
      }
    top16_select_n<2, 4>(ck, csel, lane);
#pragma unroll
    for (int u = 0; u < 2; ++u) {
      const int it = it0 + u, t = it >> 3, h = it & 7;
      float mx = -INFINITY;
#pragma unroll
      for (int e = 0; e < 4; ++e) if (csel[u][e]) mx = fmaxf(mx, cv[u][e]);
      mx = wave_max(mx);
      float ex[4], sum = 0.f;
#pragma unroll
      for (int e = 0; e < 4; ++e) { ex[e] = csel[u][e] ? expf(cv[u][e] - mx) : 0.f; sum += ex[e]; }
      sum = wave_sum(sum);
      float rinv = 1.f / sum;
      int base = 0;
#pragma unroll
      for (int e = 0; e < 4; ++e) {
        uint64_t bm = __ballot(csel[u][e]);
        if (csel[u][e]) {
          int p = base + __popcll(bm & lt);
          int ci = e * 64 + lane;
          experts[(size_t)t * 128 + h * 16 + p] = si[u][0][ci >> 4] * 128 + si[u][1][ci & 15];
          gates[(size_t)t * 128 + h * 16 + p] = ex[e] * rinv;
        }
        base += __popcll(bm);
      }
    }
    __builtin_amdgcn_wave_barrier();
    __threadfence_block();
  }
}

typedef __attribute__((ext_vector_type(8))) int i32x8;
typedef __attribute__((ext_vector_type(4))) int i32x4;
__device__ __forceinline__ void d_cvt_fp8(const float* __restrict__ src, unsigned char* __restrict__ dst, float* __restrict__ sinv, int rows,
                                          const int bid0, const int nb0, unsigned char* smem) {
  const int bid = sfresh(bid0), nb = sfresh(nb0);
  const int tidf = tid_fresh();
  const int lane = tidf & 63, wave = tidf >> 6;
  for (int row = bid * NWV + wave; row < rows; row += nb * NWV) {
    const f32x4* p = (const f32x4*)(src + (size_t)row * D_MODEL);
    f32x4 v[8];
    float amax = 0.f;
#pragma unroll
    for (int q = 0; q < 2; ++q)
#pragma unroll
      for (int k = 0; k < 4; ++k) {
        v[q * 4 + k] = p[q * 256 + lane * 4 + k];
#pragma unroll
        for (int j = 0; j < 4; ++j) amax = fmaxf(amax, fabsf(v[q * 4 + k][j]));
      }
    amax = wave_max(amax);
    float scale = 1.f, inv = 1.f;
    if (amax > 0.f) {
      int e = 134 - (int)((__float_as_uint(amax) >> 23) & 0xff);
      e = e > 120 ? 120 : (e < -120 ? -120 : e);
      scale = __uint_as_float((uint32_t)(e + 127) << 23);
      inv = __uint_as_float((uint32_t)(127 - e) << 23);
    }
#pragma unroll
    for (int q = 0; q < 2; ++q) {
      u32x4 o;
#pragma unroll
      for (int k = 0; k < 4; ++k) {
        int w = 0;
        w = __builtin_amdgcn_cvt_pk_fp8_f32(v[q * 4 + k][0] * scale, v[q * 4 + k][1] * scale, w, false);
        w = __builtin_amdgcn_cvt_pk_fp8_f32(v[q * 4 + k][2] * scale, v[q * 4 + k][3] * scale, w, true);
        o[k] = (unsigned)w;
      }
      *(u32x4*)(dst + (size_t)row * D_MODEL + q * 1024 + lane * 16) = o;
    }
    if (lane == 0) sinv[row] = inv;
  }
}

template <bool NATURAL>
__device__ __forceinline__ void d_cvt_fp4(const float* __restrict__ src, unsigned char* __restrict__ dst, float* __restrict__ sinv, int rows,
                                          const int bid0, const int nb0, unsigned char* smem) {
  const int bid = sfresh(bid0), nb = sfresh(nb0);
  const int tidf = tid_fresh();
  const int lane = tidf & 63, wave = tidf >> 6;
  for (int row = bid * NWV + wave; row < rows; row += nb * NWV) {
    const f32x4* p = (const f32x4*)(src + (size_t)row * D_MODEL);
    f32x4 v[8];
    float amax = 0.f;
#pragma unroll
    for (int q = 0; q < 2; ++q)
#pragma unroll
      for (int k = 0; k < 4; ++k) {
        v[q * 4 + k] = p[q * 256 + lane * 4 + k];
#pragma unroll
        for (int j = 0; j < 4; ++j) amax = fmaxf(amax, fabsf(v[q * 4 + k][j]));
      }
    amax = wave_max(amax);
    float scale = 1.f, inv = 1.f;
    if (amax > 0.f) { scale = 6.0f / amax; inv = amax * (1.0f / 6.0f); }
    u32x4 o;
#pragma unroll
    for (int k = 0; k < 4; ++k) {
      unsigned w = 0u;
      w = __builtin_amdgcn_cvt_scalef32_pk_fp4_f32(w, v[2 * k][0] * scale, v[2 * k][1] * scale, 1.0f, 0);
      w = __builtin_amdgcn_cvt_scalef32_pk_fp4_f32(w, v[2 * k][2] * scale, v[2 * k][3] * scale, 1.0f, 1);
      w = __builtin_amdgcn_cvt_scalef32_pk_fp4_f32(w, v[2 * k + 1][0] * scale, v[2 * k + 1][1] * scale, 1.0f, 2);
      w = __builtin_amdgcn_cvt_scalef32_pk_fp4_f32(w, v[2 * k + 1][2] * scale, v[2 * k + 1][3] * scale, 1.0f, 3);
      o[k] = w;
    }
    if (NATURAL) {
      uint2 lo; lo.x = o[0]; lo.y = o[1];
      uint2 hi; hi.x = o[2]; hi.y = o[3];
      *(uint2*)(dst + (size_t)row * (D_MODEL / 2) + lane * 8) = lo;
      *(uint2*)(dst + (size_t)row * (D_MODEL / 2) + 512 + lane * 8) = hi;
    } else {
      *(u32x4*)(dst + (size_t)row * (D_MODEL / 2) + lane * 16) = o;
    }
    if (lane == 0) sinv[row] = inv;
  }
}

struct PeerArgs {
  const float* x;
  const u16* xb;
  const float* scores;
  const unsigned char* U; const unsigned char* V;
  const float* usinv; const float* vsinv;
  const float* lnw; const float* lnb;
  float* outf; u16* outb; int exmask;
};
__device__ __forceinline__ float wave_total(float x) {
  x = row16_sum(x);
  float r0 = __int_as_float(__builtin_amdgcn_readlane(__float_as_int(x), 0));
  float r1 = __int_as_float(__builtin_amdgcn_readlane(__float_as_int(x), 16));
  float r2 = __int_as_float(__builtin_amdgcn_readlane(__float_as_int(x), 32));
  float r3 = __int_as_float(__builtin_amdgcn_readlane(__float_as_int(x), 48));
  return (r0 + r1) + (r2 + r3);
}
__device__ __forceinline__ float erf_as(float x) {
  const float ax = fabsf(x);
  const float t = __builtin_amdgcn_rcpf(fmaf(0.3275911f, ax, 1.0f));
  float p = fmaf(1.061405429f, t, -1.453152027f);
  p = fmaf(p, t, 1.421413741f);
  p = fmaf(p, t, -0.284496736f);
  p = fmaf(p, t, 0.254829592f);
  p *= t;
  const float e = __builtin_amdgcn_exp2f(-1.4426950408889634f * ax * ax);
  const float r = fmaf(-p, e, 1.0f);
  return copysignf(r, x);
}
__device__ __forceinline__ void peer_vhalf(f32x2& a0, f32x2& a1, f32x2& a2, f32x2& a3, f32x2& a4, f32x2& a5, f32x2& a6, f32x2& a7,
                                           unsigned w0, unsigned w1, uint64_t acs) {
  f32x2 t0, t1, t2, t3;
  asm("v_cvt_scalef32_pk_f32_fp4 %8, %12, 1.0\n\t"
      "v_cvt_scalef32_pk_f32_fp4 %9, %12, 1.0 op_sel:[1,0,0]\n\t"
      "v_cvt_scalef32_pk_f32_fp4 %10, %12, 1.0 op_sel:[0,1,0]\n\t"
      "v_cvt_scalef32_pk_f32_fp4 %11, %12, 1.0 op_sel:[1,1,0]\n\t"
      "v_pk_fma_f32 %0, %14, %8, %0 op_sel_hi:[0,1,1]\n\t"
      "v_pk_fma_f32 %1, %14, %9, %1 op_sel_hi:[0,1,1]\n\t"
      "v_pk_fma_f32 %2, %14, %10, %2 op_sel_hi:[0,1,1]\n\t"
      "v_pk_fma_f32 %3, %14, %11, %3 op_sel_hi:[0,1,1]\n\t"
      "v_cvt_scalef32_pk_f32_fp4 %8, %13, 1.0\n\t"
      "v_cvt_scalef32_pk_f32_fp4 %9, %13, 1.0 op_sel:[1,0,0]\n\t"
      "v_cvt_scalef32_pk_f32_fp4 %10, %13, 1.0 op_sel:[0,1,0]\n\t"
      "v_cvt_scalef32_pk_f32_fp4 %11, %13, 1.0 op_sel:[1,1,0]\n\t"
      "v_pk_fma_f32 %4, %14, %8, %4 op_sel_hi:[0,1,1]\n\t"
      "v_pk_fma_f32 %5, %14, %9, %5 op_sel_hi:[0,1,1]\n\t"
      "v_pk_fma_f32 %6, %14, %10, %6 op_sel_hi:[0,1,1]\n\t"
      "v_pk_fma_f32 %7, %14, %11, %7 op_sel_hi:[0,1,1]"
      : "+v"(a0), "+v"(a1), "+v"(a2), "+v"(a3), "+v"(a4), "+v"(a5), "+v"(a6), "+v"(a7), "=&v"(t0), "=&v"(t1), "=&v"(t2), "=&v"(t3)
      : "v"(w0), "v"(w1), "s"(acs));
}
__device__ __forceinline__ float wave_max_total(float x) {
  x = row16_max(x);
  float r0 = __int_as_float(__builtin_amdgcn_readlane(__float_as_int(x), 0));
  float r1 = __int_as_float(__builtin_amdgcn_readlane(__float_as_int(x), 16));
  float r2 = __int_as_float(__builtin_amdgcn_readlane(__float_as_int(x), 32));
  float r3 = __int_as_float(__builtin_amdgcn_readlane(__float_as_int(x), 48));
  return fmaxf(fmaxf(r0, r1), fmaxf(r2, r3));
}
#define PEER_G 8
__device__ __forceinline__ void peer_route(const float (&s)[2][2], float* rsv, int* rsi, int* rex, float* rgt, const int lane, const uint64_t ltm, const int exmask = -1) {
  __builtin_amdgcn_wave_barrier();
  uint32_t key[2][2]; bool sel[2][2];
#pragma unroll
  for (int c = 0; c < 2; ++c) { key[c][0] = fkey(s[c][0]); key[c][1] = fkey(s[c][1]); }
  top16_select_n<2, 2>(key, sel, lane);
#pragma unroll
  for (int c = 0; c < 2; ++c) {
    int base = 0;
#pragma unroll
    for (int e = 0; e < 2; ++e) {
      uint64_t bm = __ballot(sel[c][e]);
      if (sel[c][e]) { int p = base + __popcll(bm & ltm); rsv[c * 16 + p] = s[c][e]; rsi[c * 16 + p] = lane + 64 * e; }
      base += __popcll(bm);
    }
  }
  __builtin_amdgcn_wave_barrier();
  __threadfence_block();
  float cv[1][4]; uint32_t ck[1][4]; bool csel[1][4];
#pragma unroll
  for (int e = 0; e < 4; ++e) { int ci = e * 64 + lane; cv[0][e] = rsv[ci >> 4] + rsv[16 + (ci & 15)]; ck[0][e] = fkey(cv[0][e]); }
  top16_select_n<1, 4>(ck, csel, lane);
  int exid[4];
#pragma unroll
  for (int e = 0; e < 4; ++e) { int ci = e * 64 + lane; exid[e] = (rsi[ci >> 4] * 128 + rsi[16 + (ci & 15)]) & exmask; }
  float mx = -INFINITY;
#pragma unroll
  for (int e = 0; e < 4; ++e) if (csel[0][e]) mx = fmaxf(mx, cv[0][e]);
  mx = wave_max_total(mx);
  float exv[4], sum = 0.f;
#pragma unroll
  for (int e = 0; e < 4; ++e) { exv[e] = csel[0][e] ? __expf(cv[0][e] - mx) : 0.f; sum += exv[e]; }
  sum = wave_total(sum);
  const float rinv = __builtin_amdgcn_rcpf(sum);
  int base = 0;
#pragma unroll
  for (int e = 0; e < 4; ++e) {
    uint64_t bm = __ballot(csel[0][e]);
    if (csel[0][e]) { int p = base + __popcll(bm & ltm); rex[p] = exid[e]; rgt[p] = exv[e] * rinv; }
    base += __popcll(bm);
  }
  __builtin_amdgcn_wave_barrier();
  __threadfence_block();
}

__device__ __forceinline__ void d_peer(PeerArgs a, const int bid0, const int nb0, unsigned char* smem) {
  const int bid = sfresh(bid0), nb = sfresh(nb0);
  const int tidf = tid_fresh();
  float (*sAcc)[D_MODEL] = (float (*)[D_MODEL])smem;
  float* sRed = (float*)(smem + NWV * D_MODEL * 4);
  const int tid = tidf, lane = tid & 63, wave = tid >> 6;
  float* rsv = (float*)(smem + NWV * D_MODEL * 4 + 256 + wave * 512);
  int* rsi = (int*)(rsv + 32);
  int* rexb = rsi + 32;
  float* rgtb = (float*)(rexb + 32);
  int* sX8b = (int*)(smem + NWV * D_MODEL * 4 + 256 + NWV * 512);
  const uint64_t ltm = (lane == 0) ? 0ull : (~0ull >> (64 - lane));
  const int er = lane & 15, g4 = lane >> 4;
  if (bid >= NTOK) return;

  int t = bid;
  f32x4 xcur = *(const f32x4*)(a.x + (size_t)t * D_MODEL + tid * 4);
  float sc[2][2];
  {
    const float* sp = a.scores + (size_t)t * 2048 + wave * 256;
#pragma unroll
    for (int c = 0; c < 2; ++c) { sc[c][0] = sp[c * 128 + lane]; sc[c][1] = sp[c * 128 + 64 + lane]; }
  }
  peer_route(sc, rsv, rsi, rexb, rgtb, lane, ltm, a.exmask);
  {
    int w = 0;
    w = __builtin_amdgcn_cvt_pk_fp8_f32(xcur[0], xcur[1], w, false);
    w = __builtin_amdgcn_cvt_pk_fp8_f32(xcur[2], xcur[3], w, true);
    sX8b[tid] = w;
  }
  i32x4 uu[16]; u32x4 vv[16]; f32x4 us4, vs4;
  {
    const unsigned char* up = a.U + (size_t)rexb[er] * (D_MODEL / 2) + g4 * 16;
#pragma unroll
    for (int s = 0; s < 16; ++s) uu[s] = *(const i32x4*)(up + s * 64);
#pragma unroll
    for (int e = 0; e < 16; ++e) vv[e] = *(const u32x4*)(a.V + (size_t)rexb[e] * (D_MODEL / 2) + lane * 16);
    const i32x4 ex4 = *(const i32x4*)(rexb + g4 * 4);
#pragma unroll
    for (int r = 0; r < 4; ++r) { us4[r] = a.usinv[ex4[r]]; vs4[r] = a.vsinv[ex4[r]]; }
  }
  int tn = (t + nb < NTOK) ? t + nb : t;
  f32x4 xnext = *(const f32x4*)(a.x + (size_t)tn * D_MODEL + tid * 4);
  {
    const float* sp = a.scores + (size_t)tn * 2048 + wave * 256;
#pragma unroll
    for (int c = 0; c < 2; ++c) { sc[c][0] = sp[c * 128 + lane]; sc[c][1] = sp[c * 128 + 64 + lane]; }
  }
  __syncthreads();
  int cur = 0;
  for (; t < NTOK; t += nb, cur ^= 1) {
    tn = (t + nb < NTOK) ? t + nb : t;
    const int tnn = (tn + nb < NTOK) ? tn + nb : tn;
    int* rexc = rexb + cur * 16; float* rgtc = rgtb + cur * 16;
    int* rexn = rexb + (cur ^ 1) * 16; float* rgtn = rgtb + (cur ^ 1) * 16;
    peer_route(sc, rsv, rsi, rexn, rgtn, lane, ltm, a.exmask);
    {
      int w = 0;
      w = __builtin_amdgcn_cvt_pk_fp8_f32(xnext[0], xnext[1], w, false);
      w = __builtin_amdgcn_cvt_pk_fp8_f32(xnext[2], xnext[3], w, true);
      sX8b[(cur ^ 1) * 512 + tid] = w;
    }
    {
      const float* sp = a.scores + (size_t)tnn * 2048 + wave * 256;
#pragma unroll
      for (int c = 0; c < 2; ++c) { sc[c][0] = sp[c * 128 + lane]; sc[c][1] = sp[c * 128 + 64 + lane]; }
    }
    f32x4 acv;
    {
      const f32x4 gt4 = *(const f32x4*)(rgtc + g4 * 4);
      f32x4 c0 = (f32x4){0.f, 0.f, 0.f, 0.f}, c1 = c0;
      const i32x4* xp = (const i32x4*)((const unsigned char*)(sX8b + cur * 512) + g4 * 16);
      i32x4 bq[2][4];
#define PB_LOAD(G, S0) { bq[G][0] = xp[(S0) * 8]; bq[G][1] = xp[(S0) * 8 + 4]; bq[G][2] = xp[((S0) + 1) * 8]; bq[G][3] = xp[((S0) + 1) * 8 + 4]; }
#define PB_MMA(G, S0) { \
        { const i32x8 av = (i32x8){uu[S0][0], uu[S0][1], uu[S0][2], uu[S0][3], 0, 0, 0, 0}; \
          const i32x8 bv = (i32x8){bq[G][0][0], bq[G][0][1], bq[G][0][2], bq[G][0][3], bq[G][1][0], bq[G][1][1], bq[G][1][2], bq[G][1][3]}; \
          c0 = __builtin_amdgcn_mfma_scale_f32_16x16x128_f8f6f4(av, bv, c0, 4, 0, 0, 0x7f7f7f7f, 0, 0x7f7f7f7f); } \
        { const i32x8 av = (i32x8){uu[(S0) + 1][0], uu[(S0) + 1][1], uu[(S0) + 1][2], uu[(S0) + 1][3], 0, 0, 0, 0}; \
          const i32x8 bv = (i32x8){bq[G][2][0], bq[G][2][1], bq[G][2][2], bq[G][2][3], bq[G][3][0], bq[G][3][1], bq[G][3][2], bq[G][3][3]}; \
          c1 = __builtin_amdgcn_mfma_scale_f32_16x16x128_f8f6f4(av, bv, c1, 4, 0, 0, 0x7f7f7f7f, 0, 0x7f7f7f7f); } }
      PB_LOAD(0, 0);
      __builtin_amdgcn_sched_barrier(0);
#pragma unroll
      for (int s = 0; s < 16; s += 4) {
        PB_LOAD(1, s + 2);
        PB_MMA(0, s);
        __builtin_amdgcn_sched_barrier(0);
        if (s + 4 < 16) PB_LOAD(0, s + 4);
        PB_MMA(1, s + 2);
        __builtin_amdgcn_sched_barrier(0);
      }
#undef PB_LOAD
#undef PB_MMA
#pragma unroll
      for (int r = 0; r < 4; ++r) {
        float h = (c0[r] + c1[r]) * us4[r];
        acv[r] = 0.5f * h * (1.f + erf_as(h * 0.70710678118654752f)) * gt4[r] * vs4[r];
      }
    }
    f32x2 acc[16];
#pragma unroll
    for (int i = 0; i < 16; ++i) acc[i] = (f32x2){0.f, 0.f};
    {
      __builtin_amdgcn_sched_barrier(0);
      const unsigned char* up = a.U + (size_t)rexn[er] * (D_MODEL / 2) + g4 * 16;
#pragma unroll
      for (int s = 0; s < 16; ++s) uu[s] = *(const i32x4*)(up + s * 64);
      const i32x4 ex4 = *(const i32x4*)(rexn + g4 * 4);
#pragma unroll
      for (int r = 0; r < 4; ++r) { us4[r] = a.usinv[ex4[r]]; vs4[r] = a.vsinv[ex4[r]]; }
      __builtin_amdgcn_sched_barrier(0);
    }
    int exn = rexn[0];
#pragma unroll
    for (int e = 0; e < 16; ++e) {
      const uint64_t acs = (uint64_t)(uint32_t)__builtin_amdgcn_readlane(__float_as_int(acv[e & 3]), 16 * (e >> 2));
      const u32x4 vw = vv[e];
      peer_vhalf(acc[0], acc[1], acc[2], acc[3], acc[4], acc[5], acc[6], acc[7], vw[0], vw[1], acs);
      peer_vhalf(acc[8], acc[9], acc[10], acc[11], acc[12], acc[13], acc[14], acc[15], vw[2], vw[3], acs);
      const uint32_t voff = (uint32_t)exn * (D_MODEL / 2) + (uint32_t)lane * 16u;
      if (e + 1 < 16) exn = rexn[e + 1];
      vv[e] = *(const u32x4*)(a.V + voff);
      __builtin_amdgcn_sched_barrier(0);
    }
#pragma unroll
    for (int q = 0; q < 2; ++q)
#pragma unroll
      for (int k = 0; k < 4; ++k)
        *(f32x4*)(&sAcc[wave][q * 1024 + lane * 16 + k * 4]) = (f32x4){acc[q * 8 + k * 2][0], acc[q * 8 + k * 2][1], acc[q * 8 + k * 2 + 1][0], acc[q * 8 + k * 2 + 1][1]};
    const f32x4 lw4 = *(const f32x4*)(a.lnw + tid * 4), lb4 = *(const f32x4*)(a.lnb + tid * 4);
    __syncthreads();
    float pre[4];
#pragma unroll
    for (int j = 0; j < 4; ++j) {
      float acc8 = 0.f;
#pragma unroll
      for (int w = 0; w < NWV; ++w) acc8 += sAcc[w][tid * 4 + j];
      pre[j] = ALPHA * xcur[j] + acc8;
    }
    xcur = xnext;
    xnext = *(const f32x4*)(a.x + (size_t)tnn * D_MODEL + tid * 4);
    float s = (pre[0] + pre[1]) + (pre[2] + pre[3]);
    s = wave_total(s);
    if (lane == 0) sRed[wave] = s;
    __syncthreads();
    float mu = 0.f;
#pragma unroll
    for (int w = 0; w < NWV; ++w) mu += sRed[w];
    mu *= (1.f / D_MODEL);
    float q2 = 0.f;
#pragma unroll
    for (int j = 0; j < 4; ++j) { float d = pre[j] - mu; q2 += d * d; }
    q2 = wave_total(q2);
    if (lane == 0) sRed[NWV + wave] = q2;
    __syncthreads();
    float var = 0.f;
#pragma unroll
    for (int w = 0; w < NWV; ++w) var += sRed[NWV + w];
    float rs = rsqrtf(var * (1.f / D_MODEL) + 1e-5f);
    f32x4 o;
#pragma unroll
    for (int j = 0; j < 4; ++j) o[j] = (pre[j] - mu) * rs * lw4[j] + lb4[j];
    *(f32x4*)(a.outf + (size_t)t * D_MODEL + tid * 4) = o;
    if (a.outb) {
      uint2 ob; ob.x = pack2(o[0], o[1]); ob.y = pack2(o[2], o[3]);
      *(uint2*)(a.outb + (size_t)t * D_MODEL + tid * 4) = ob;
    }
  }
}

#define XB_TMO      128
#define XB_XCNT(j)  (256  + 64 * (j))
#define XB_XSUB(j)  (1280 + 64 * (j))
#define XB_XGEN(j)  (2304 + 64 * (j))
#define XB_TOP      3328
#define XB_TOPGEN   3392
#define XB_QUEUE(j) (3456 + 64 * (j))
#define XCD_BAR_WORDS 3712
#define XB_SPIN_CAP (1u << 22)
#define LAS __attribute__((address_space(3)))
__device__ __forceinline__ unsigned xb_ld(unsigned* p)              { return __hip_atomic_load(p, __ATOMIC_RELAXED, __HIP_MEMORY_SCOPE_AGENT); }
__device__ __forceinline__ unsigned xb_add(unsigned* p, unsigned v) { return __hip_atomic_fetch_add(p, v, __ATOMIC_RELAXED, __HIP_MEMORY_SCOPE_AGENT); }
__device__ __forceinline__ unsigned xb_xcc_id() { return (unsigned)__builtin_amdgcn_s_getreg((3 << 11) | 20) & 0xFu; }
#define XB_SPIN(cond, bar) do { unsigned _sp = 0; while (cond) { __builtin_amdgcn_s_sleep(1); \
    if ((++_sp & 255u) == 0u) { if (xb_ld(&(bar)[XB_TMO])) break; if (_sp > XB_SPIN_CAP) { atomicAdd(&(bar)[XB_TMO], 1u); break; } } } } while (0)
struct XcdBarrier { unsigned* bar; unsigned x; volatile LAS unsigned* st; };
__device__ __forceinline__ XcdBarrier xcd_barrier_post(unsigned* bar, volatile LAS unsigned* st) {
  XcdBarrier b; b.bar = bar; b.x = xb_xcc_id(); b.st = st;
  if (threadIdx.x == 0) (void)xb_add(&bar[XB_XCNT(b.x)], 1u);
  return b;
}
__device__ __forceinline__ void xcd_barrier_complete(unsigned* bar, unsigned x, unsigned& nloc, unsigned& nx) {
  const unsigned G = gridDim.x * gridDim.y * gridDim.z;
  unsigned sum, cnt, mine, sp = 0u;
  for (;;) {
    sum = 0u; cnt = 0u; mine = 0u;
#pragma unroll
    for (unsigned j = 0; j < 16; ++j) { const unsigned c = xb_ld(&bar[XB_XCNT(j)]); sum += c; cnt += (c > 0u) ? 1u : 0u; mine = (j == x) ? c : mine; }
    if (sum == G) break;
    __builtin_amdgcn_s_sleep(1);
    if ((++sp & 255u) == 0u) { if (xb_ld(&bar[XB_TMO])) break; if (sp > XB_SPIN_CAP) { atomicAdd(&bar[XB_TMO], 1u); break; } }
  }
  nloc = mine > 0u ? mine : 1u; nx = cnt > 0u ? cnt : 1u;
}
__device__ __forceinline__ void xcd_barrier(const XcdBarrier& b) {
  asm volatile("s_waitcnt vmcnt(0)" ::: "memory");
  __syncthreads();
  if (threadIdx.x == 0) {
    unsigned* bar = b.bar;
    __builtin_amdgcn_s_waitcnt(0);
    unsigned nloc = b.st[0], nx = b.st[1];
    if (nloc == 0u) { xcd_barrier_complete(bar, b.x, nloc, nx); b.st[0] = nloc; b.st[1] = nx; }
    const unsigned old = xb_add(&bar[XB_XSUB(b.x)], 1u);
    const unsigned gen = old / nloc;
    if (old + 1u == (gen + 1u) * nloc) {
      __builtin_amdgcn_fence(__ATOMIC_RELEASE, "agent");
      asm volatile("s_waitcnt vmcnt(0)" ::: "memory");
      const unsigned og = xb_add(&bar[XB_TOP], 1u);
      const unsigned tg = og / nx;
      if (og + 1u == (tg + 1u) * nx) xb_add(&bar[XB_TOPGEN], 1u);
      else XB_SPIN(xb_ld(&bar[XB_TOPGEN]) == tg, bar);
      __builtin_amdgcn_fence(__ATOMIC_ACQUIRE, "agent");
      xb_add(&bar[XB_XGEN(b.x)], 1u);
      asm volatile("s_waitcnt vmcnt(0)" ::: "memory");
    } else {
      XB_SPIN(xb_ld(&bar[XB_XGEN(b.x)]) == gen, bar);
      __builtin_amdgcn_fence(__ATOMIC_ACQUIRE, "agent");
      asm volatile("s_waitcnt vmcnt(0)" ::: "memory");
    }
  }
  __syncthreads();
}

struct MegaParams {
  const float* x_in; const float* mem; const int* positions; const float* w_in; const float* shift_mu; const float* w0; const float* w_up;
  const float* a0; const float* a_up; const float* g_up; const float* k_k; const float* k_a; const float* r_k; const float* lnx_w; const float* lnx_b;
  const float* lam_q1; const float* lam_k1; const float* lam_q2; const float* lam_k2; const float* subln_w; const float* w_out;
  const float* ln1_w; const float* ln1_b; const float* xq; const float* xk; const float* xv; const float* xo; const float* ln2_w; const float* ln2_b;
  const float* pq; const float* subkeys; const float* peer_u; const float* peer_v; const float* ln3_w; const float* ln3_b;
  float* out;
  float* X; float* lnstat; u16* xb; u16* memb; u16* WinT; u16* WoutT; u16* xqT; u16* xkT; u16* xvT; u16* xoT; u16* pqT; u16* loraT; u16* skb; u16* cat;
  float* ropetab; u16* Qb; u16* Kb; u16* Vt;
  float* proj; u16* lin; float* lw; float* la; float* gate; float* wrec; u16* prec; float* bon; float* yraw;
  float* qx0; float* qx1; u16* Kx; u16* Vxt; u16* ox;
  unsigned char* Ub; unsigned char* Vb; float* usinv; float* vsinv; u16* qp; float* scores; int* experts; float* gates;
  unsigned* bar;
};

__device__ __forceinline__ GemmArgs mk_gemm(const u16* A, int lda, const u16* Bt, int ldb, int M, int N, int K, float* Cf, u16* Cb, int ldc,
                                            const float* res = nullptr, float alpha = 0.f) {
  GemmArgs g;
  g.A = A; g.Bt = Bt; g.lda = lda; g.ldb = ldb; g.M = M; g.N = N; g.K = K; g.Cf = Cf; g.Cb = Cb; g.ldc = ldc; g.res = res; g.alpha = alpha;
  g.tab = nullptr; g.Cb2 = nullptr;
  return g;
}

template <typename T, unsigned OFF>
__device__ __forceinline__ T ldarg() {
  unsigned long long v;
  asm volatile("s_load_dwordx2 %0, %1, %2\n\ts_waitcnt lgkmcnt(0)" : "=s"(v) : "s"(__builtin_amdgcn_kernarg_segment_ptr()), "i"(OFF) : "memory");
  return (T)(__attribute__((address_space(1))) void*)v;
}
#define LP(field) ldarg<decltype(MegaParams::field), (unsigned)offsetof(MegaParams, field)>()
#ifndef REPEAT_MASK
#define REPEAT_MASK 0
#endif
#ifndef PROBE_EXMASK
#define PROBE_EXMASK -1
#endif
#define REP(bit) for (int rep_ = 0; rep_ < (((REPEAT_MASK) >> (bit)) & 1) + 1; ++rep_)
#define SMEM_BYTES 131072
__global__ __launch_bounds__(NT, 2) void mega(MegaParams p, int ph_lo, int ph_hi) {
  int ph = 0;
  __shared__ __attribute__((aligned(1024))) unsigned char smem_all[SMEM_BYTES + 16];
  unsigned char* smem = smem_all;
  volatile LAS unsigned* st = (volatile LAS unsigned*)(smem_all + SMEM_BYTES);
  const int bid = blockIdx.x, nb = gridDim.x;
  if (threadIdx.x < 4) st[threadIdx.x] = 0u;
  if (bid == 0 && ph_hi - ph_lo > 1) { unsigned* bw = LP(bar); for (int i = threadIdx.x; i < XCD_BAR_WORDS; i += NT) bw[i] = 0u; }
  __syncthreads();
  XcdBarrier xb_;
  const size_t T = NTOK;

  if (ph >= ph_lo && ph < ph_hi) {
  d_cvt(LP(x_in), LP(xb), T * 2048 / 8, bid, nb, smem);
  d_cvt(LP(mem), LP(memb), (size_t)BATCH * MEM_LEN * 2048 / 8, bid, nb, smem);
  d_rope_table(LP(positions), LP(ropetab), bid, nb, smem);
  }

  for (int l = 0; l < DEPTH; ++l) {
    const float* xres = (l == 0) ? LP(x_in) : LP(X);
    u16* wupT = LP(loraT); u16* aupT = LP(loraT) + 1024 * 64; u16* gupT = LP(loraT) + 2 * 1024 * 64;
    if (ph >= ph_lo && ph < ph_hi) {
    REP(6) {
    d_cvt_t(LP(w_in) + (size_t)l * 2048 * N_IN, LP(WinT), 2048, N_IN, 2048, bid, nb, smem);
    d_cvt_t(LP(w_out) + (size_t)l * 2048 * 2048, LP(WoutT), 2048, 2048, 2048, bid, nb, smem);
    d_cvt_t(LP(xq) + (size_t)l * 2048 * 512, LP(xqT), 2048, 512, 2048, bid, nb, smem);
    d_cvt_t(LP(xk) + (size_t)l * 2048 * 512, LP(xkT), 2048, 512, 2048, bid, nb, smem);
    d_cvt_t(LP(xv) + (size_t)l * 2048 * 512, LP(xvT), 2048, 512, 2048, bid, nb, smem);
    d_cvt_t(LP(xo) + (size_t)l * 512 * 2048, LP(xoT), 512, 2048, 512, bid, nb, smem);
    d_cvt_t(LP(pq) + (size_t)l * 2048 * 2048, LP(pqT), 2048, 2048, 2048, bid, nb, smem);
    d_cvt_t(LP(w_up) + (size_t)l * 64 * 1024, wupT, 64, 1024, 64, bid, nb, smem);
    d_cvt_t(LP(a_up) + (size_t)l * 64 * 1024, aupT, 64, 1024, 64, bid, nb, smem);
    d_cvt_t(LP(g_up) + (size_t)l * 160 * 1024, gupT, 160, 1024, 192, bid, nb, smem);
    { const int tz = tid_fresh(); for (int c = sfresh(bid); c < 1024 * 32 / NT; c += nb) { const int i = c * NT + tz; gupT[(size_t)(i >> 5) * 192 + 160 + (i & 31)] = 0; } }
    { const int tz = tid_fresh(); const float* sk = LP(subkeys) + (size_t)l * 2 * 128 * 128; u16* bd = LP(skb);
      for (int c = sfresh(bid); c < 256 * 256 / NT; c += nb) {
        const int i = c * NT + tz;
        int n = i >> 8, k = i & 255;
        bd[i] = ((n >> 7) == (k >> 7)) ? f2bf(sk[(size_t)(n >> 7) * 16384 + (n & 127) * 128 + (k & 127)]) : (u16)0;
      } }
    }
    }
    if (ph >= ph_lo && ph + 1 < ph_hi) { if (l == 0) { cg::this_grid().sync(); xb_ = xcd_barrier_post(LP(bar), st); } else xcd_barrier(xb_); }
    ++ph;

    if (ph >= ph_lo && ph < ph_hi) {
    REP(0) {
      int base = 0;
      (void)base;
      gemm8(smem, G8Gemm{LP(xb), LP(WinT), 2048, 2048, NTOK, RCOLS, 2048}, G8EpiF32{LP(proj), RCOLS, RCOLS}, bid, nb);
      gemm8(smem, G8Gemm{LP(xb), LP(WinT) + (size_t)RCOLS * 2048, 2048, 2048, NTOK, 2048, 2048}, G8EpiRope{LP(ropetab), LP(Qb), LP(Kb)}, bid, nb);
      gemm8(smem, G8Gemm{LP(WinT) + (size_t)(RCOLS + 2048) * 2048, LP(xb), 2048, 2048, 1024, NTOK, 2048}, G8EpiBf16{LP(Vt), NTOK, 1}, bid, nb);
    }
    }
    if (ph >= ph_lo && ph + 1 < ph_hi) xcd_barrier(xb_);
    ++ph;
    if (ph >= ph_lo && ph < ph_hi) {
    REP(7) d_rwkv_prep1(LP(proj), LP(shift_mu) + (size_t)l * RCOLS, LP(lin), bid, nb, smem);
    }
    if (ph >= ph_lo && ph + 1 < ph_hi) xcd_barrier(xb_);
    ++ph;
    if (ph >= ph_lo && ph < ph_hi) {
    REP(0) {
      int base = 0;
      base = gemm_run<0>(mk_gemm(LP(lin), LORA_LD, wupT, 64, NTOK, 1024, 64, LP(lw), nullptr, 1024), base, bid, nb, smem);
      base = gemm_run<0>(mk_gemm(LP(lin) + 64, LORA_LD, aupT, 64, NTOK, 1024, 64, LP(la), nullptr, 1024), base, bid, nb, smem);
      base = gemm_run<0>(mk_gemm(LP(lin) + 128, LORA_LD, gupT, 192, NTOK, 1024, 192, LP(gate), nullptr, 1024), base, bid, nb, smem);
    }
    }
    if (ph >= ph_lo && ph + 1 < ph_hi) xcd_barrier(xb_);
    ++ph;
    if (ph >= ph_lo && ph < ph_hi) {
    {
      Prep2Args a;
      a.proj = LP(proj); a.mu = LP(shift_mu) + (size_t)l * RCOLS; a.lw = LP(lw); a.la = LP(la);
      a.w0 = LP(w0) + l * RW; a.a0 = LP(a0) + l * RW; a.k_k = LP(k_k) + l * RW; a.k_a = LP(k_a) + l * RW; a.r_k = LP(r_k) + l * RW;
      a.wrec = LP(wrec); a.prec = LP(prec); a.bon = LP(bon);
      REP(7) d_rwkv_prep2(a, bid, nb, smem);
    }
    }
    if (ph >= ph_lo && ph + 1 < ph_hi) xcd_barrier(xb_);
    ++ph;
    if (ph >= ph_lo && ph < ph_hi) {
    {
      TabCvt tc; tc.pu = nullptr; tc.pv = nullptr; tc.Ub = LP(Ub); tc.Vb = LP(Vb); tc.usinv = LP(usinv); tc.vsinv = LP(vsinv);
      if (nb == SCAN_ITEMS) { tc.pu = LP(peer_u) + (size_t)l * 16384 * 2048; tc.pv = LP(peer_v) + (size_t)l * 16384 * 2048; }
      REP(3) d_rwkv_scan(LP(wrec), LP(prec), LP(yraw), tc, bid, nb, smem);
    }
    }
    if (ph >= ph_lo && ph < ph_hi) {
    {
      AttnArgs a;
      a.Q = LP(Qb); a.ldq = 1024; a.K = LP(Kb); a.ldk = 1024; a.Vt = LP(Vt); a.ldv = NTOK; a.O = LP(cat); a.ldo = 2048; a.ocol0 = 1024;
      a.nb = BATCH; a.nh = 8; a.sq = SEQ; a.sk = SEQ; a.scale = 0.125f;
      a.lq1 = LP(lam_q1) + l * 64; a.lk1 = LP(lam_k1) + l * 64; a.lq2 = LP(lam_q2) + l * 64; a.lk2 = LP(lam_k2) + l * 64;
      a.subw = LP(subln_w) + l * 128; a.lam_init = (l == 0) ? 0.2f : 0.35550906759096927f; a.Qf0 = a.Qf1 = nullptr;
      if (nb == 256) {
        REP(1) {
          const int xcd = bid & 7, slot = bid >> 3;
          const int bh = xcd * 4 + (slot >> 3), g = slot & 7;
          for (int k = 1; k >= 0; --k) {
            const int qb = k ? (15 - g) : g;
            attn2_item(a, LP(la), bh / 8, bh % 8, qb, 0, smem);
            attn2_item(a, LP(la), bh / 8, bh % 8, qb, 1, smem);
          }
        }
      } else {
        REP(1) for (int i = bid; i < 512; i += nb) {
          const int qb = 15 - (i >> 5), bh = i & 31;
          attn2_item(a, LP(la), bh / 8, bh % 8, qb, 0, smem);
          attn2_item(a, LP(la), bh / 8, bh % 8, qb, 1, smem);
        }
      }
    }
    }
    if (ph >= ph_lo && ph + 1 < ph_hi) xcd_barrier(xb_);
    ++ph;
    if (ph >= ph_lo && ph < ph_hi) {
    REP(7) d_rwkv_post(LP(yraw), LP(proj), LP(shift_mu) + (size_t)l * RCOLS, LP(bon), LP(gate), LP(lnx_w) + l * RW, LP(lnx_b) + l * RW, LP(cat), bid, nb, smem);
    }
    if (ph >= ph_lo && ph + 1 < ph_hi) xcd_barrier(xb_);
    ++ph;
    if (ph >= ph_lo && ph < ph_hi) {
    gemm8(smem, G8Gemm{LP(cat), LP(WoutT), 2048, 2048, NTOK, 2048, 2048}, G8EpiRes{LP(X), xres, 2048, ALPHA}, bid, nb);
    }
    if (ph >= ph_lo && ph + 1 < ph_hi) xcd_barrier(xb_);
    ++ph;
    if (ph >= ph_lo && ph < ph_hi) {
    REP(5) d_ln(LP(X), LP(ln1_w) + l * 2048, LP(ln1_b) + l * 2048, nullptr, LP(xb), LP(lnstat), NTOK, bid, nb, smem);
    }
    if (ph >= ph_lo && ph + 1 < ph_hi) xcd_barrier(xb_);
    ++ph;
    if (ph >= ph_lo && ph < ph_hi) {
    REP(0) {
      int base = 0;
      (void)base;
      gemm8(smem, G8Gemm{LP(xb), LP(xqT), 2048, 2048, NTOK, 512, 1024}, G8EpiF32{LP(qx0), 512, 512}, bid, nb);
      gemm8(smem, G8Gemm{LP(xb) + 1024, LP(xqT) + 1024, 2048, 2048, NTOK, 512, 1024}, G8EpiF32{LP(qx1), 512, 512}, (bid + 128) % nb, nb);
      gemm8(smem, G8Gemm{LP(memb), LP(xkT), 2048, 2048, BATCH * MEM_LEN, 512, 2048}, G8EpiBf16{LP(Kx), 512, 0}, bid, nb);
      gemm8(smem, G8Gemm{LP(xvT), LP(memb), 2048, 2048, 512, BATCH * MEM_LEN, 2048}, G8EpiBf16{LP(Vxt), BATCH * MEM_LEN, nb == 256 ? 1 : 0}, (bid + 8) % nb, nb);
    }
    }
    if (ph >= ph_lo && ph + 1 < ph_hi) xcd_barrier(xb_);
    ++ph;
    if (ph >= ph_lo && ph < ph_hi) {
    {
      AttnArgs a;
      a.Q = nullptr; a.Qf0 = LP(qx0); a.Qf1 = LP(qx1); a.ldq = 512; a.K = LP(Kx); a.ldk = 512; a.Vt = LP(Vxt); a.ldv = BATCH * MEM_LEN; a.O = LP(ox); a.ldo = 512; a.ocol0 = 0;
      a.nb = BATCH; a.nh = 4; a.sq = SEQ; a.sk = MEM_LEN; a.scale = 0.08838834764831845f;
      a.lq1 = a.lk1 = a.lq2 = a.lk2 = a.subw = nullptr; a.lam_init = 0.f;
      const int nitems = BATCH * 4 * (SEQ / 64);
      const int grp = tid_fresh() >> 8;
      if (nb == 256) {
        REP(2) { const int bh = (bid & 7) * 2 + ((bid >> 3) >> 4), qb = (bid >> 3) & 15; xattn2_item(a, bh / 4, bh % 4, qb, smem); }
      } else {
      REP(2) for (int it0 = bid * 2; it0 < nitems; it0 += nb * 2) {
        int it = it0 + grp;
        int qt = it / 16, bh = it % 16;
        attn_item<128, 1, false>(a, bh / 4, bh % 4, qt, (u16*)(smem + grp * 46080));
      }
      }
    }
    }
    if (ph >= ph_lo && ph + 1 < ph_hi) xcd_barrier(xb_);
    ++ph;
    if (ph >= ph_lo && ph < ph_hi) {
    gemm8(smem, G8Gemm{LP(ox), LP(xoT), 512, 512, NTOK, 2048, 512}, G8EpiResLn{LP(X), LP(lnstat), LP(ln1_w) + l * 2048, LP(ln1_b) + l * 2048, 2048, ALPHA}, bid, nb);
    }
    if (ph >= ph_lo && ph + 1 < ph_hi) xcd_barrier(xb_);
    ++ph;
    if (ph >= ph_lo && ph < ph_hi) {
    d_ln(LP(X), LP(ln2_w) + l * 2048, LP(ln2_b) + l * 2048, LP(X), LP(xb), nullptr, NTOK, bid, nb, smem);
    if (nb != SCAN_ITEMS) {
    REP(6) d_cvt_fp4<true>(LP(peer_u) + (size_t)l * 16384 * 2048, LP(Ub), LP(usinv), 16384, bid, nb, smem);
    REP(6) d_cvt_fp4<false>(LP(peer_v) + (size_t)l * 16384 * 2048, LP(Vb), LP(vsinv), 16384, bid, nb, smem);
    }
    }
    if (ph >= ph_lo && ph + 1 < ph_hi) xcd_barrier(xb_);
    ++ph;
    if (ph >= ph_lo && ph < ph_hi) {
    REP(0) gemm8(smem, G8Gemm{LP(xb), LP(pqT), 2048, 2048, NTOK, 2048, 2048}, G8EpiBf16{LP(qp), 2048, 0}, bid, nb);
    }
    if (ph >= ph_lo && ph + 1 < ph_hi) xcd_barrier(xb_);
    ++ph;
    if (ph >= ph_lo && ph < ph_hi) {
    REP(0) {
      int base = 0;
      gemm8(smem, G8Gemm{LP(qp), LP(skb), 2048, 256, NTOK, 2048, 256, 256 * 2, 1}, G8EpiF32{LP(scores), 2048, 2048}, bid, nb);
    }
    }
    if (ph >= ph_lo && ph + 1 < ph_hi) xcd_barrier(xb_);
    ++ph;
    if (ph >= ph_lo && ph < ph_hi) {
    {
      PeerArgs a;
      a.x = LP(X); a.xb = LP(xb); a.scores = LP(scores); a.U = LP(Ub); a.V = LP(Vb); a.usinv = LP(usinv); a.vsinv = LP(vsinv);
      a.lnw = LP(ln3_w) + l * 2048; a.lnb = LP(ln3_b) + l * 2048;
      bool last = (l == DEPTH - 1);
      a.outf = last ? LP(out) : LP(X);
      a.outb = last ? nullptr : LP(xb); a.exmask = -1;
      if ((REPEAT_MASK >> 4) & 1) { PeerArgs d = a; d.outf = LP(out); d.outb = nullptr; d.exmask = PROBE_EXMASK; d_peer(d, bid, nb, smem); }
      d_peer(a, bid, nb, smem);
    }
    }
    if (l + 1 < DEPTH && ph >= ph_lo && ph + 1 < ph_hi) xcd_barrier(xb_);
    ++ph;
  }
}

static inline size_t al(size_t x) { return (x + 255) & ~(size_t)255; }

extern "C" void kernel_launch(void* const* d_in, const int* in_sizes, int n_in, void* d_out, int out_size, void* d_ws, size_t ws_size,
                              hipStream_t stream) {
  MegaParams p;
  memset(&p, 0, sizeof(p));
  p.x_in = (const float*)d_in[0]; p.mem = (const float*)d_in[1]; p.positions = (const int*)d_in[2]; p.w_in = (const float*)d_in[3];
  p.shift_mu = (const float*)d_in[4]; p.w0 = (const float*)d_in[5]; p.w_up = (const float*)d_in[6]; p.a0 = (const float*)d_in[7];
  p.a_up = (const float*)d_in[8]; p.g_up = (const float*)d_in[9]; p.k_k = (const float*)d_in[10]; p.k_a = (const float*)d_in[11];
  p.r_k = (const float*)d_in[12]; p.lnx_w = (const float*)d_in[13]; p.lnx_b = (const float*)d_in[14]; p.lam_q1 = (const float*)d_in[15];
  p.lam_k1 = (const float*)d_in[16]; p.lam_q2 = (const float*)d_in[17]; p.lam_k2 = (const float*)d_in[18]; p.subln_w = (const float*)d_in[19];
  p.w_out = (const float*)d_in[20]; p.ln1_w = (const float*)d_in[21]; p.ln1_b = (const float*)d_in[22]; p.xq = (const float*)d_in[23];
  p.xk = (const float*)d_in[24]; p.xv = (const float*)d_in[25]; p.xo = (const float*)d_in[26]; p.ln2_w = (const float*)d_in[27];
  p.ln2_b = (const float*)d_in[28]; p.pq = (const float*)d_in[29]; p.subkeys = (const float*)d_in[30]; p.peer_u = (const float*)d_in[31];
  p.peer_v = (const float*)d_in[32]; p.ln3_w = (const float*)d_in[33]; p.ln3_b = (const float*)d_in[34];
  p.out = (float*)d_out;

  char* ws = (char*)d_ws;
  size_t off = 0;
  auto carve = [&](size_t bytes) { char* q = ws + off; off += al(bytes); return q; };
  const size_t T = NTOK;
  p.bar = (unsigned*)carve(XCD_BAR_WORDS * 4);
  p.X = (float*)carve(T * 2048 * 4);
  p.lnstat = (float*)carve(T * 2 * 4);
  p.xb = (u16*)carve(T * 2048 * 2);
  p.memb = (u16*)carve((size_t)BATCH * MEM_LEN * 2048 * 2);
  p.WinT = (u16*)carve((size_t)N_IN * 2048 * 2);
  p.WoutT = (u16*)carve((size_t)2048 * 2048 * 2);
  p.xqT = (u16*)carve((size_t)512 * 2048 * 2);
  p.xkT = (u16*)carve((size_t)512 * 2048 * 2);
  p.xvT = (u16*)carve((size_t)512 * 2048 * 2);
  p.xoT = (u16*)carve((size_t)2048 * 512 * 2);
  p.pqT = (u16*)carve((size_t)2048 * 2048 * 2);
  p.loraT = (u16*)carve((size_t)3 * 1024 * 192 * 2);
  p.skb = (u16*)carve((size_t)256 * 256 * 2);
  p.cat = (u16*)carve(T * 2048 * 2);
  p.Qb = (u16*)carve(T * 1024 * 2);
  p.Kb = (u16*)carve(T * 1024 * 2);
  p.Vt = (u16*)carve((size_t)1024 * T * 2);
  p.ropetab = (float*)carve(T * 16 * 4);
  p.Ub = (unsigned char*)carve((size_t)16384 * 1024);
  p.Vb = (unsigned char*)carve((size_t)16384 * 1024);
  p.usinv = (float*)carve(16384 * 4);
  p.vsinv = (float*)carve(16384 * 4);
  const size_t S0 = off;
  p.proj = (float*)carve(T * RCOLS * 4);
  p.lin = (u16*)carve(T * LORA_LD * 2);
  p.lw = (float*)carve(T * 1024 * 4);
  p.la = (float*)carve(T * 1024 * 4);
  p.gate = (float*)carve(T * 1024 * 4);
  p.bon = (float*)carve(T * RH * 4);
  const size_t S1 = off;
  p.prec = (u16*)carve(T * RH * 320 * 2);
  p.wrec = (float*)p.xb;
  size_t peak = off;
  p.yraw = p.lw;
  off = S0;
  p.qx0 = (float*)carve(T * 512 * 4);
  p.qx1 = (float*)carve(T * 512 * 4);
  p.Kx = (u16*)carve((size_t)1024 * 512 * 2);
  p.Vxt = (u16*)carve((size_t)512 * 1024 * 2);
  p.ox = (u16*)carve(T * 512 * 2);
  if (off > peak) peak = off;
  off = S0;
  p.qp = (u16*)carve(T * 2048 * 2);
  p.scores = (float*)carve(T * 2048 * 4);
  p.experts = (int*)carve(T * 128 * 4);
  p.gates = (float*)carve(T * 128 * 4);
  if (off > peak) peak = off;

  static int grid_blocks = 0;
  if (!grid_blocks) {
    int dev = 0, cus = 0, per_cu = 0;
    (void)hipGetDevice(&dev);
    (void)hipDeviceGetAttribute(&cus, hipDeviceAttributeMultiprocessorCount, dev);
    (void)hipOccupancyMaxActiveBlocksPerMultiprocessor(&per_cu, mega, NT, 0);
    if (per_cu > 1) per_cu = 1;
    if (per_cu < 1) per_cu = 1;
    grid_blocks = cus * per_cu;
  }
  if (peak > ws_size) { fprintf(stderr, "workspace too small: need %zu have %zu\n", peak, ws_size); return; }
  {
    int lo = 0, hi = 1 << 20;
    void* args[] = {&p, &lo, &hi};
    hipError_t e = hipLaunchCooperativeKernel((const void*)mega, dim3(grid_blocks), dim3(NT), args, 0, stream);
    if (e != hipSuccess) fprintf(stderr, "cooperative launch failed: %s (grid %d)\n", hipGetErrorString(e), grid_blocks);
  }
}
```

Before: 5.974 ms.

## Store intermediates in bf16, coalesce GEMM epilogues via lane permute, restructure RWKV prep and PEER

Several changes land together. The RWKV projection and LoRA outputs are now written in bf16 instead of fp32, which reduces memory traffic in the prep and post stages. GEMM epilogues swap MFMA operand order or use ds_bpermute so each lane writes contiguous vectors. prep2 is vectorised with four channels per lane and 16-lane reductions. The memory K/V projections move into the first phase, the PEER stage gets an fp8/fp4 scaled-MFMA path with a single-pass LayerNorm and a work queue, and shared memory is enlarged. Precision loss from bf16 intermediates and the single-pass variance are the main risks.

```diff
diff --git a/kernel.hip b/kernel.hip
--- a/kernel.hip
+++ b/kernel.hip
@@ -10,6 +10,7 @@
 typedef unsigned short u16;
 typedef __attribute__((ext_vector_type(8))) short bf16x8;
 typedef __attribute__((ext_vector_type(4))) float f32x4;
+typedef __attribute__((ext_vector_type(2))) int i32x2;
 typedef __attribute__((ext_vector_type(2))) float f32x2;
 typedef __attribute__((ext_vector_type(4))) unsigned int u32x4;
 
@@ -175,7 +176,8 @@
     _Pragma("unroll") for (int i = 0; i < 8; ++i) af[i] = *(const bf16x8*)(sb_ + aoff + i * 1024); \
     _Pragma("unroll") for (int j = 0; j < 4; ++j) bfr[j] = *(const bf16x8*)(sb_ + boff + j * 1024); \
     _Pragma("unroll") for (int i = 0; i < 8; ++i) _Pragma("unroll") for (int j = 0; j < 4; ++j) \
-      acc[i][j] = __builtin_amdgcn_mfma_f32_16x16x32_bf16(af[i], bfr[j], acc[i][j], 0, 0, 0); }
+      acc[i][j] = (EPI == 0) ? __builtin_amdgcn_mfma_f32_16x16x32_bf16(bfr[j], af[i], acc[i][j], 0, 0, 0) \
+                             : __builtin_amdgcn_mfma_f32_16x16x32_bf16(af[i], bfr[j], acc[i][j], 0, 0, 0); }
 #define GWAIT(NAFTER) { if ((NAFTER) >= 2) asm volatile("s_waitcnt vmcnt(8)" ::: "memory"); \
     else if ((NAFTER) == 1) asm volatile("s_waitcnt vmcnt(4)" ::: "memory"); else asm volatile("s_waitcnt vmcnt(0)" ::: "memory"); }
   __syncthreads();
@@ -199,6 +201,23 @@
 #undef GSTAGE
 #undef GCOMPUTE
 #undef GWAIT
+  if (EPI == 0) {
+    const int fr2 = lane >> 2, fq2 = lane & 3, src4 = (fq2 * 16 + fr2) * 4;
+#pragma unroll
+    for (int i = 0; i < 8; ++i)
+#pragma unroll
+      for (int j = 0; j < 4; ++j) {
+        const int row = m0 + wm * 128 + i * 16 + fr2, col = n0 + wn * 64 + j * 16 + 4 * fq2;
+        f32x4 w;
+#pragma unroll
+        for (int r = 0; r < 4; ++r) w[r] = __int_as_float(__builtin_amdgcn_ds_bpermute(src4, __float_as_int(acc[i][j][r])));
+        if (col < g.N && row < g.M) {
+          if (g.Cb) { uint2 o; o.x = pack2(w[0], w[1]); o.y = pack2(w[2], w[3]); *(uint2*)(g.Cb + (size_t)row * g.ldc + col) = o; }
+          else *(f32x4*)(g.Cf + (size_t)row * g.ldc + col) = w;
+        }
+      }
+    return;
+  }
 #pragma unroll
   for (int i = 0; i < 8; ++i)
 #pragma unroll
@@ -260,17 +279,23 @@
 };
 struct G8EpiF32 { float* C; int ldc; int N;
   __device__ __forceinline__ void operator()(const f32x4 (&acc)[2][2][4][2], const G8Unit& u, int wr, int wc, int fr, int fq) const {
+    const int lane = fq * 16 + fr, fr2 = lane >> 2, fq2 = lane & 3, src4 = (fq2 * 16 + fr2) * 4;
 #pragma unroll
     for (int ai = 0; ai < 2; ++ai)
 #pragma unroll
-      for (int m = 0; m < 4; ++m) { float* rowp = C + (size_t)(u.pm * 256 + ai * 128 + wr * 64 + m * 16 + fr) * ldc;
+      for (int m = 0; m < 4; ++m) { float* rowp = C + (size_t)(u.pm * 256 + ai * 128 + wr * 64 + m * 16 + fr2) * ldc;
 #pragma unroll
         for (int bj = 0; bj < 2; ++bj)
 #pragma unroll
-          for (int n = 0; n < 2; ++n) { const int c0 = u.pn * 256 + bj * 128 + wc * 32 + n * 16 + 4 * fq; if (c0 < N) *(f32x4*)(rowp + c0) = acc[ai][bj][m][n]; } }
+          for (int n = 0; n < 2; ++n) { const int c0 = u.pn * 256 + bj * 128 + wc * 32 + n * 16 + 4 * fq2;
+            f32x4 w;
+#pragma unroll
+            for (int j = 0; j < 4; ++j) w[j] = __int_as_float(__builtin_amdgcn_ds_bpermute(src4, __float_as_int(acc[ai][bj][m][n][j])));
+            if (c0 < N) *(f32x4*)(rowp + c0) = w; } }
   } };
 struct G8EpiResLn { float* C; const float* stats; const float* lnw; const float* lnb; int ldc; float alpha;
-  __device__ __forceinline__ void operator()(const f32x4 (&acc)[2][2][4][2], const G8Unit& u, int wr, int wc, int fr, int fq) const {
+  __device__ __forceinline__ void operator()(const f32x4 (&acc)[2][2][4][2], const G8Unit& u, int wr, int wc, int fr0, int fq0) const {
+    const int lane = fq0 * 16 + fr0, fr = lane >> 2, fq = lane & 3, src4 = (fq * 16 + fr) * 4;
 #pragma unroll
     for (int bj = 0; bj < 2; ++bj)
 #pragma unroll
@@ -282,12 +307,16 @@
           for (int m = 0; m < 4; ++m) { const size_t row = (size_t)(u.pm * 256 + ai * 128 + wr * 64 + m * 16 + fr); const size_t ro = row * ldc;
             const float2 st = *(const float2*)(stats + row * 2);
             f32x4 r4 = *(const f32x4*)(C + ro + c0);
+            f32x4 av;
+#pragma unroll
+            for (int j = 0; j < 4; ++j) av[j] = __int_as_float(__builtin_amdgcn_ds_bpermute(src4, __float_as_int(acc[ai][bj][m][n][j])));
 #pragma unroll
             for (int j = 0; j < 4; ++j) r4[j] = (r4[j] - st.x) * st.y * w4[j] + b4[j];
-            *(f32x4*)(C + ro + c0) = r4 * alpha + acc[ai][bj][m][n]; } }
+            *(f32x4*)(C + ro + c0) = r4 * alpha + av; } }
   } };
 struct G8EpiRes { float* C; const float* res; int ldc; float alpha;
-  __device__ __forceinline__ void operator()(const f32x4 (&acc)[2][2][4][2], const G8Unit& u, int wr, int wc, int fr, int fq) const {
+  __device__ __forceinline__ void operator()(const f32x4 (&acc)[2][2][4][2], const G8Unit& u, int wr, int wc, int fr0, int fq0) const {
+    const int lane = fq0 * 16 + fr0, fr = lane >> 2, fq = lane & 3, src4 = (fq * 16 + fr) * 4;
 #pragma unroll
     for (int ai = 0; ai < 2; ++ai)
 #pragma unroll
@@ -296,10 +325,15 @@
         for (int bj = 0; bj < 2; ++bj)
 #pragma unroll
           for (int n = 0; n < 2; ++n) { const int c0 = u.pn * 256 + bj * 128 + wc * 32 + n * 16 + 4 * fq;
-            f32x4 r4 = *(const f32x4*)(res + ro + c0); *(f32x4*)(C + ro + c0) = r4 * alpha + acc[ai][bj][m][n]; } }
+            f32x4 r4 = *(const f32x4*)(res + ro + c0);
+            f32x4 av;
+#pragma unroll
+            for (int j = 0; j < 4; ++j) av[j] = __int_as_float(__builtin_amdgcn_ds_bpermute(src4, __float_as_int(acc[ai][bj][m][n][j])));
+            *(f32x4*)(C + ro + c0) = r4 * alpha + av; } }
   } };
-struct G8EpiBf16 { u16* C; int ldc; int vperm;
-  __device__ __forceinline__ void operator()(const f32x4 (&acc)[2][2][4][2], const G8Unit& u, int wr, int wc, int fr, int fq) const {
+struct G8EpiBf16 { u16* C; int ldc; int vperm; int N;
+  __device__ __forceinline__ void operator()(const f32x4 (&acc)[2][2][4][2], const G8Unit& u, int wr, int wc, int fr0, int fq0) const {
+    const int lane = fq0 * 16 + fr0, fr = lane >> 2, fq = lane & 3, src4 = (fq * 16 + fr) * 4;
     const int pos = vperm ? (4 * (fq >> 1) + 8 * (fq & 1)) : 4 * fq;
 #pragma unroll
     for (int ai = 0; ai < 2; ++ai)
@@ -309,7 +343,8 @@
         for (int bj = 0; bj < 2; ++bj)
 #pragma unroll
           for (int n = 0; n < 2; ++n) { const int c0 = u.pn * 256 + bj * 128 + wc * 32 + n * 16 + pos; const f32x4 v = acc[ai][bj][m][n];
-            uint2 o; o.x = pack2(v[0], v[1]); o.y = pack2(v[2], v[3]); *(uint2*)(rowp + c0) = o; } }
+            uint2 o; o.x = (unsigned)__builtin_amdgcn_ds_bpermute(src4, (int)pack2(v[0], v[1])); o.y = (unsigned)__builtin_amdgcn_ds_bpermute(src4, (int)pack2(v[2], v[3]));
+            if (N == 0 || c0 < N) *(uint2*)(rowp + c0) = o; } }
   } };
 struct G8EpiRope { const float* tab; u16* Q; u16* Kb;
   __device__ __forceinline__ void operator()(const f32x4 (&acc)[2][2][4][2], const G8Unit& u, int wr, int wc, int fr, int fq) const {
@@ -332,7 +367,11 @@
             }
             u16* dst = (c0 & 1024) ? Kb : Q;
             if (!(c0 & 1024)) v *= (0.125f * 1.4426950408889634f);
-            uint2 o; o.x = pack2(v[0], v[1]); o.y = pack2(v[2], v[3]); *(uint2*)(dst + row * 1024 + (c0 & 1023)) = o; } }
+            const int lane = fq * 16 + fr, fr2 = lane >> 2, fq2 = lane & 3, src4 = (fq2 * 16 + fr2) * 4;
+            const size_t row2 = (size_t)(u.pm * 256 + ai * 128 + wr * 64 + m * 16 + fr2);
+            const int c02 = u.pn * 256 + bj * 128 + wc * 32 + n * 16 + 4 * fq2;
+            uint2 o; o.x = (unsigned)__builtin_amdgcn_ds_bpermute(src4, (int)pack2(v[0], v[1])); o.y = (unsigned)__builtin_amdgcn_ds_bpermute(src4, (int)pack2(v[2], v[3]));
+            *(uint2*)(dst + row2 * 1024 + (c02 & 1023)) = o; } }
   } };
 
 template <class Epi>
@@ -485,7 +524,11 @@
   }
 }
 
-__device__ __forceinline__ void d_rwkv_prep1(const float* __restrict__ proj, const float* __restrict__ mu, u16* __restrict__ lin, const int bid0, const int nb0, unsigned char* smem) {
+__device__ __forceinline__ f32x4 ld_bf4(const u16* p) {
+  const uint2 v = *(const uint2*)p;
+  return (f32x4){__uint_as_float(v.x << 16), __uint_as_float(v.x & 0xffff0000u), __uint_as_float(v.y << 16), __uint_as_float(v.y & 0xffff0000u)};
+}
+__device__ __forceinline__ void d_rwkv_prep1(const u16* __restrict__ proj, const float* __restrict__ mu, u16* __restrict__ lin, const int bid0, const int nb0, unsigned char* smem) {
   const int bid = sfresh(bid0), nb = sfresh(nb0);
   const int tidf = tid_fresh();
   const unsigned total = (unsigned)NTOK * LORA_LD;
@@ -494,8 +537,8 @@
     float out = 0.f;
     if (c < 288) {
       int col = 3072 + c;
-      float p = proj[(size_t)t * RCOLS + col];
-      float pp = ((t % SEQ) == 0) ? 0.f : proj[(size_t)(t - 1) * RCOLS + col];
+      float p = bf2f(proj[(size_t)t * RCOLS + col]);
+      float pp = ((t % SEQ) == 0) ? 0.f : bf2f(proj[(size_t)(t - 1) * RCOLS + col]);
       float x = p + (pp - p) * mu[col];
       if (c < 64) out = 1.f - 2.f * __builtin_amdgcn_rcpf(1.f + __expf(2.f * x));
       else if (c < 128) out = x;
@@ -506,74 +549,67 @@
 }
 
 struct Prep2Args {
-  const float* proj; const float* mu; const float* lw; const float* la;
+  const u16* proj; const float* mu; const float* lw; const float* la;
   const float* w0; const float* a0; const float* k_k; const float* k_a; const float* r_k;
   float* wrec; u16* prec; float* bon;
 };
-__device__ __forceinline__ void prep2_load(const Prep2Args& a, int it, int lane, float (&pr)[5], float (&pk)[5], float (&pv)[5], float (&lw)[4], float (&la)[4]) {
-  const int h = it & (RH - 1), t0 = (it >> 4) * 4;
-  const int s0 = t0 % SEQ;
-  const int c = h * 64 + lane;
-  const float* p0 = a.proj + (size_t)t0 * RCOLS;
-  pr[0] = pk[0] = pv[0] = 0.f;
-  if (s0 != 0) { pr[0] = p0[c - RCOLS]; pk[0] = p0[RW + c - RCOLS]; pv[0] = p0[2 * RW + c - RCOLS]; }
-#pragma unroll
-  for (int u = 0; u < 4; ++u) {
-    pr[u + 1] = p0[(size_t)u * RCOLS + c]; pk[u + 1] = p0[(size_t)u * RCOLS + RW + c]; pv[u + 1] = p0[(size_t)u * RCOLS + 2 * RW + c];
-    lw[u] = a.lw[(size_t)(t0 + u) * RW + c]; la[u] = a.la[(size_t)(t0 + u) * RW + c];
-  }
-}
 __device__ __forceinline__ void d_rwkv_prep2(Prep2Args a, const int bid0, const int nb0, unsigned char* smem) {
   const int bid = sfresh(bid0), nb = sfresh(nb0);
   const int tidf = tid_fresh();
-  int lane = tidf & 63, wave = tidf >> 6;
-  constexpr int NITEM = (NTOK / 4) * RH;
-  const int stride = nb * NWV;
-  int it = bid * NWV + wave;
-  if (it >= NITEM) return;
-  float npr[5], npk[5], npv[5], nlw[4], nla[4];
-  prep2_load(a, it, lane, npr, npk, npv, nlw, nla);
-  for (; it < NITEM; it += stride) {
-    const int h = it & (RH - 1), t0 = (it >> 4) * 4;
+  const int lane = tidf & 63, wave = tidf >> 6;
+  const int hq = lane >> 4, l16 = lane & 15;
+  constexpr int NITEM = (NTOK / 4) * (RH / 4);
+  for (int it = bid * NWV + wave; it < NITEM; it += nb * NWV) {
+    const int hg = it & 3, t0 = (it >> 2) * 4;
+    const int h = hg * 4 + hq;
     const int b = t0 / SEQ, s0 = t0 % SEQ;
-    const int c = h * 64 + lane;
-    const float mur = a.mu[c], muk = a.mu[RW + c], muv = a.mu[2 * RW + c];
-    const float w0c = a.w0[c], a0c = a.a0[c], kkc = a.k_k[c], kac = a.k_a[c], rkc = a.r_k[c];
-    float pr[5], pk[5], pv[5], lw[4], la[4];
-#pragma unroll
-    for (int u = 0; u < 5; ++u) { pr[u] = npr[u]; pk[u] = npk[u]; pv[u] = npv[u]; }
-#pragma unroll
-    for (int u = 0; u < 4; ++u) { lw[u] = nlw[u]; la[u] = nla[u]; }
-    { const int itn = (it + stride < NITEM) ? it + stride : it; prep2_load(a, itn, lane, npr, npk, npv, nlw, nla); }
-    float r[4], k[4], v[4], decay[4], iclr[4], kk[4], nrm[4], k2[4], bonus[4];
+    const int c = h * 64 + 4 * l16;
+    f32x4 pr[5], pk[5], pv[5], lw[4], la[4];
+    const u16* p0 = a.proj + (size_t)t0 * RCOLS + c;
+    pr[0] = pk[0] = pv[0] = (f32x4){0.f, 0.f, 0.f, 0.f};
+    if (s0 != 0) { pr[0] = ld_bf4(p0 - RCOLS); pk[0] = ld_bf4(p0 + RW - RCOLS); pv[0] = ld_bf4(p0 + 2 * RW - RCOLS); }
 #pragma unroll
     for (int u = 0; u < 4; ++u) {
-      r[u] = pr[u + 1] + (pr[u] - pr[u + 1]) * mur;
-      k[u] = pk[u + 1] + (pk[u] - pk[u + 1]) * muk;
-      v[u] = pv[u + 1] + (pv[u] - pv[u + 1]) * muv;
-      float nz = -(w0c + lw[u]);
-      float sp = fmaxf(nz, 0.f) + __logf(1.f + __expf(-fabsf(nz)));
-      decay[u] = __expf(-__expf(-sp - 0.5f));
-      iclr[u] = __builtin_amdgcn_rcpf(1.f + __expf(-(a0c + la[u])));
-      kk[u] = k[u] * kkc;
-      nrm[u] = kk[u] * kk[u];
-      k2[u] = k[u] * (1.f + (iclr[u] - 1.f) * kac);
-      bonus[u] = r[u] * k2[u] * rkc;
-    }
-#pragma unroll
-    for (int u = 0; u < 4; ++u) { nrm[u] = wave_sum(nrm[u]); bonus[u] = wave_sum(bonus[u]); }
+      pr[u + 1] = ld_bf4(p0 + (size_t)u * RCOLS); pk[u + 1] = ld_bf4(p0 + (size_t)u * RCOLS + RW); pv[u + 1] = ld_bf4(p0 + (size_t)u * RCOLS + 2 * RW);
+      { const uint2 wv = *(const uint2*)((const u16*)a.lw + (size_t)(t0 + u) * RW + c), av = *(const uint2*)((const u16*)a.la + (size_t)(t0 + u) * RW + c);
+        lw[u] = (f32x4){__uint_as_float(wv.x << 16), __uint_as_float(wv.x & 0xffff0000u), __uint_as_float(wv.y << 16), __uint_as_float(wv.y & 0xffff0000u)};
+        la[u] = (f32x4){__uint_as_float(av.x << 16), __uint_as_float(av.x & 0xffff0000u), __uint_as_float(av.y << 16), __uint_as_float(av.y & 0xffff0000u)}; }
+    }
+    const f32x4 mur = *(const f32x4*)(a.mu + c), muk = *(const f32x4*)(a.mu + RW + c), muv = *(const f32x4*)(a.mu + 2 * RW + c);
+    const f32x4 w0c = *(const f32x4*)(a.w0 + c), a0c = *(const f32x4*)(a.a0 + c), kkc = *(const f32x4*)(a.k_k + c), kac = *(const f32x4*)(a.k_a + c), rkc = *(const f32x4*)(a.r_k + c);
 #pragma unroll
     for (int u = 0; u < 4; ++u) {
-      float kn = kk[u] * __builtin_amdgcn_rcpf(fmaxf(__builtin_amdgcn_sqrtf(nrm[u]), 1e-12f));
-      size_t ri = (size_t)(b * RH + h) * SEQ + s0 + u;
-      a.wrec[ri * 64 + lane] = decay[u];
-      u16* pr16 = a.prec + ri * 320;
-      pr16[lane] = f2bf(k2[u]);
-      pr16[64 + lane] = f2bf(-kn);
-      pr16[128 + lane] = f2bf(kn * iclr[u]);
-      pr16[192 + lane] = f2bf(r[u]);
-      pr16[256 + lane] = f2bf(v[u]);
-      if (lane == 0) a.bon[(size_t)(t0 + u) * RH + h] = bonus[u];
+      f32x4 r, v, decay, iclr, kk, k2;
+      float nrm = 0.f, bonus = 0.f;
+#pragma unroll
+      for (int j = 0; j < 4; ++j) {
+        r[j] = pr[u + 1][j] + (pr[u][j] - pr[u + 1][j]) * mur[j];
+        const float k = pk[u + 1][j] + (pk[u][j] - pk[u + 1][j]) * muk[j];
+        v[j] = pv[u + 1][j] + (pv[u][j] - pv[u + 1][j]) * muv[j];
+        const float nz = -(w0c[j] + lw[u][j]);
+        const float sp = fmaxf(nz, 0.f) + __logf(1.f + __expf(-fabsf(nz)));
+        decay[j] = __expf(-__expf(-sp - 0.5f));
+        iclr[j] = __builtin_amdgcn_rcpf(1.f + __expf(-(a0c[j] + la[u][j])));
+        kk[j] = k * kkc[j];
+        nrm += kk[j] * kk[j];
+        k2[j] = k * (1.f + (iclr[j] - 1.f) * kac[j]);
+        bonus += r[j] * k2[j] * rkc[j];
+      }
+      nrm = row16_sum(nrm); bonus = row16_sum(bonus);
+      const float inv = __builtin_amdgcn_rcpf(fmaxf(__builtin_amdgcn_sqrtf(nrm), 1e-12f));
+      const size_t ri = (size_t)(b * RH + h) * SEQ + s0 + u;
+      *(f32x4*)(a.wrec + ri * 64 + 4 * l16) = decay;
+      u16* pr16 = a.prec + ri * 320 + 4 * l16;
+      f32x4 kn;
+#pragma unroll
+      for (int j = 0; j < 4; ++j) kn[j] = kk[j] * inv;
+      uint2 o;
+      o.x = pack2(k2[0], k2[1]); o.y = pack2(k2[2], k2[3]); *(uint2*)(pr16) = o;
+      o.x = pack2(-kn[0], -kn[1]); o.y = pack2(-kn[2], -kn[3]); *(uint2*)(pr16 + 64) = o;
+      o.x = pack2(kn[0] * iclr[0], kn[1] * iclr[1]); o.y = pack2(kn[2] * iclr[2], kn[3] * iclr[3]); *(uint2*)(pr16 + 128) = o;
+      o.x = pack2(r[0], r[1]); o.y = pack2(r[2], r[3]); *(uint2*)(pr16 + 192) = o;
+      o.x = pack2(v[0], v[1]); o.y = pack2(v[2], v[3]); *(uint2*)(pr16 + 256) = o;
+      if (l16 == 0) a.bon[(size_t)(t0 + u) * RH + h] = bonus;
     }
   }
 }
@@ -701,7 +737,7 @@
           if (ch >= 1 && ch <= 32) {
             const int sl = (ch - 1) * 4 + hw;
             const bool isv = sl >= 64;
-            tab_row_store(trow, isv ? tc.Vb : tc.Ub, isv ? tc.vsinv : tc.usinv, bid * 64 + (sl & 63), !isv, lane);
+            tab_row_store(trow, isv ? tc.Vb : tc.Ub, isv ? tc.vsinv : tc.usinv, bid * 64 + (sl & 63), true, lane);
           }
           if (ch < 32) {
             const int sl = ch * 4 + hw;
@@ -745,38 +781,50 @@
   }
 }
 
-__device__ __forceinline__ void d_rwkv_post(const float* __restrict__ yraw, const float* __restrict__ proj, const float* __restrict__ mu,
-                                                   const float* __restrict__ bon, const float* __restrict__ gate, const float* __restrict__ lnw,
+__device__ __forceinline__ void d_rwkv_post(const float* __restrict__ yraw, const u16* __restrict__ proj, const float* __restrict__ mu,
+                                                   const float* __restrict__ bon, const float* __restrict__ gate_, const float* __restrict__ lnw,
                                                    const float* __restrict__ lnb, u16* __restrict__ cat, const int bid0, const int nb0, unsigned char* smem) {
   const int bid = sfresh(bid0), nb = sfresh(nb0);
   const int tidf = tid_fresh();
-  int lane = tidf & 63, wave = tidf >> 6;
-  for (int it = bid * NWV + wave; it < (NTOK / 4) * RH; it += nb * NWV) {
-    const int h = it & (RH - 1), t0 = (it >> 4) * 4;
+  const int lane = tidf & 63, wave = tidf >> 6;
+  const int hq = lane >> 4, l16 = lane & 15;
+  const u16* gate = (const u16*)gate_;
+  constexpr int NITEM = (NTOK / 4) * (RH / 4);
+  for (int it = bid * NWV + wave; it < NITEM; it += nb * NWV) {
+    const int hg = it & 3, t0 = (it >> 2) * 4;
+    const int h = hg * 4 + hq;
     const int s0 = t0 % SEQ;
-    const int c = h * 64 + lane;
-    const float muv = mu[2 * RW + c], lw_ = lnw[c], lb_ = lnb[c];
-    float y[4], pv[5], g[4], bo[4];
-    const float* p0 = proj + (size_t)t0 * RCOLS + 2 * RW + c;
-    pv[0] = 0.f;
-    if (s0 != 0) pv[0] = p0[-RCOLS];
+    const int c = h * 64 + 4 * l16;
+    const f32x4 muv = *(const f32x4*)(mu + 2 * RW + c), lw_ = *(const f32x4*)(lnw + c), lb_ = *(const f32x4*)(lnb + c);
+    f32x4 y[4], pv[5]; uint2 g[4]; float bo[4];
+    const u16* p0 = proj + (size_t)t0 * RCOLS + 2 * RW + c;
+    pv[0] = (f32x4){0.f, 0.f, 0.f, 0.f};
+    if (s0 != 0) pv[0] = ld_bf4(p0 - RCOLS);
 #pragma unroll
     for (int u = 0; u < 4; ++u) {
-      y[u] = yraw[(size_t)(t0 + u) * RW + c];
-      pv[u + 1] = p0[(size_t)u * RCOLS];
-      g[u] = gate[(size_t)(t0 + u) * RW + c];
+      y[u] = *(const f32x4*)(yraw + (size_t)(t0 + u) * RW + c);
+      pv[u + 1] = ld_bf4(p0 + (size_t)u * RCOLS);
+      g[u] = *(const uint2*)(gate + (size_t)(t0 + u) * RW + c);
       bo[u] = bon[(size_t)(t0 + u) * RH + h];
     }
-    float mean[4], var[4];
-#pragma unroll
-    for (int u = 0; u < 4; ++u) { mean[u] = wave_sum(y[u]) * (1.f / 64.f); var[u] = wave_sum(y[u] * y[u]) * (1.f / 64.f); }
-#pragma unroll
-    for (int u = 0; u < 4; ++u) var[u] = fmaxf(var[u] - mean[u] * mean[u], 0.f);
 #pragma unroll
     for (int u = 0; u < 4; ++u) {
-      float yn = (y[u] - mean[u]) * __builtin_amdgcn_rsqf(var[u] + 64e-5f) * lw_ + lb_;
-      float v = pv[u + 1] + (pv[u] - pv[u + 1]) * muv;
-      cat[(size_t)(t0 + u) * D_MODEL + c] = f2bf((yn + bo[u] * v) * g[u]);
+      float sm = (y[u][0] + y[u][1]) + (y[u][2] + y[u][3]);
+      float sq = (y[u][0] * y[u][0] + y[u][1] * y[u][1]) + (y[u][2] * y[u][2] + y[u][3] * y[u][3]);
+      sm = row16_sum(sm); sq = row16_sum(sq);
+      const float mean = sm * (1.f / 64.f);
+      const float var = fmaxf(sq * (1.f / 64.f) - mean * mean, 0.f);
+      const float rs = __builtin_amdgcn_rsqf(var + 64e-5f);
+      const f32x4 gf = (f32x4){__uint_as_float(g[u].x << 16), __uint_as_float(g[u].x & 0xffff0000u), __uint_as_float(g[u].y << 16), __uint_as_float(g[u].y & 0xffff0000u)};
+      float o[4];
+#pragma unroll
+      for (int j = 0; j < 4; ++j) {
+        const float yn = (y[u][j] - mean) * rs * lw_[j] + lb_[j];
+        const float v = pv[u + 1][j] + (pv[u][j] - pv[u + 1][j]) * muv[j];
+        o[j] = (yn + bo[u] * v) * gf[j];
+      }
+      uint2 ov; ov.x = pack2(o[0], o[1]); ov.y = pack2(o[2], o[3]);
+      *(uint2*)(cat + (size_t)(t0 + u) * D_MODEL + c) = ov;
     }
   }
 }
@@ -1548,6 +1596,7 @@
   const float* usinv; const float* vsinv;
   const float* lnw; const float* lnb;
   float* outf; u16* outb; int exmask;
+  unsigned* queue;
 };
 __device__ __forceinline__ float wave_total(float x) {
   x = row16_sum(x);
@@ -1617,7 +1666,7 @@
     }
   }
   __builtin_amdgcn_wave_barrier();
-  __threadfence_block();
+  asm volatile("s_waitcnt lgkmcnt(0)" ::: "memory");
   float cv[1][4]; uint32_t ck[1][4]; bool csel[1][4];
 #pragma unroll
   for (int e = 0; e < 4; ++e) { int ci = e * 64 + lane; cv[0][e] = rsv[ci >> 4] + rsv[16 + (ci & 15)]; ck[0][e] = fkey(cv[0][e]); }
@@ -1642,88 +1691,136 @@
     base += __popcll(bm);
   }
   __builtin_amdgcn_wave_barrier();
-  __threadfence_block();
-}
-
+  asm volatile("s_waitcnt lgkmcnt(0)" ::: "memory");
+}
+
+__device__ __forceinline__ f32x4 bf4_to_f32(const uint2 v) {
+  return (f32x4){__uint_as_float(v.x << 16), __uint_as_float(v.x & 0xffff0000u), __uint_as_float(v.y << 16), __uint_as_float(v.y & 0xffff0000u)};
+}
+#define PEER_LDS_BARRIER() do { asm volatile("s_waitcnt lgkmcnt(0)" ::: "memory"); __builtin_amdgcn_s_barrier(); asm volatile("" ::: "memory"); } while (0)
+#ifndef PROBE_FAKE
+#define PROBE_FAKE 0
+#endif
+#if PROBE_FAKE
+#define PEER_ROUTE(tok, rex, rgt) do { if (a.exmask == 0x3fff) { if (lane < 16) { (rex)[lane] = (int)(((((unsigned)(tok) * 2654435761u) >> 9) + wave * 1531u + lane * 977u) & 0x3fffu); (rgt)[lane] = 0.0625f; } \
+    __builtin_amdgcn_wave_barrier(); asm volatile("s_waitcnt lgkmcnt(0)" ::: "memory"); } else peer_route(sc, rsv, rsi, rex, rgt, lane, ltm, a.exmask); } while (0)
+#else
+#define PEER_ROUTE(tok, rex, rgt) peer_route(sc, rsv, rsi, rex, rgt, lane, ltm, a.exmask)
+#endif
 __device__ __forceinline__ void d_peer(PeerArgs a, const int bid0, const int nb0, unsigned char* smem) {
   const int bid = sfresh(bid0), nb = sfresh(nb0);
   const int tidf = tid_fresh();
-  float (*sAcc)[D_MODEL] = (float (*)[D_MODEL])smem;
-  float* sRed = (float*)(smem + NWV * D_MODEL * 4);
+  constexpr int RSTR = 1040;
+  unsigned char* sRows = smem;
+  float* sOut = (float*)(smem + 128 * RSTR);
+  float* sRed = (float*)(smem + 128 * RSTR + 8192);
   const int tid = tidf, lane = tid & 63, wave = tid >> 6;
-  float* rsv = (float*)(smem + NWV * D_MODEL * 4 + 256 + wave * 512);
+  float* rsv = (float*)(smem + 128 * RSTR + 8192 + 256 + wave * 512);
   int* rsi = (int*)(rsv + 32);
   int* rexb = rsi + 32;
   float* rgtb = (float*)(rexb + 32);
-  int* sX8b = (int*)(smem + NWV * D_MODEL * 4 + 256 + NWV * 512);
+  int* sX8b = (int*)(smem + 128 * RSTR + 8192 + 256 + NWV * 512);
+  unsigned char* sGate = smem + 128 * RSTR + 8192 + 256 + NWV * 512 + 4096;
   const uint64_t ltm = (lane == 0) ? 0ull : (~0ull >> (64 - lane));
   const int er = lane & 15, g4 = lane >> 4;
   if (bid >= NTOK) return;
+  const bool dyn = (a.queue != nullptr) && (nb == 256);
+  const int NS = dyn ? 56 : (NTOK + nb - 1) / nb;
+  const int nstat = dyn ? NS * nb : NTOK;
+  int* qslot = (int*)(sRed + 32);
+  int pos = 0;
+  const bool late = __builtin_amdgcn_readfirstlane(wave) >= 4;
 
   int t = bid;
-  f32x4 xcur = *(const f32x4*)(a.x + (size_t)t * D_MODEL + tid * 4);
   float sc[2][2];
   {
+    const f32x4 x0 = bf4_to_f32(*(const uint2*)(a.xb + (size_t)t * D_MODEL + tid * 4));
     const float* sp = a.scores + (size_t)t * 2048 + wave * 256;
 #pragma unroll
     for (int c = 0; c < 2; ++c) { sc[c][0] = sp[c * 128 + lane]; sc[c][1] = sp[c * 128 + 64 + lane]; }
-  }
-  peer_route(sc, rsv, rsi, rexb, rgtb, lane, ltm, a.exmask);
+    PEER_ROUTE(t, rexb, rgtb);
+    int w = 0;
+    w = __builtin_amdgcn_cvt_pk_fp8_f32(x0[0], x0[1], w, false);
+    w = __builtin_amdgcn_cvt_pk_fp8_f32(x0[2], x0[3], w, true);
+    sX8b[tid] = w;
+  }
+  int tn = (bid + nb < nstat) ? bid + nb : -1;
+  int tnn = (tn >= 0 && bid + 2 * nb < nstat) ? bid + 2 * nb : -1;
+  const int tn0c = tn >= 0 ? tn : t;
+  uint2 xnext = *(const uint2*)(a.xb + (size_t)tn0c * D_MODEL + tid * 4);
   {
-    int w = 0;
-    w = __builtin_amdgcn_cvt_pk_fp8_f32(xcur[0], xcur[1], w, false);
-    w = __builtin_amdgcn_cvt_pk_fp8_f32(xcur[2], xcur[3], w, true);
-    sX8b[tid] = w;
-  }
+    const float* sp = a.scores + (size_t)tn0c * 2048 + wave * 256;
+#pragma unroll
+    for (int c = 0; c < 2; ++c) { sc[c][0] = sp[c * 128 + lane]; sc[c][1] = sp[c * 128 + 64 + lane]; }
+  }
+  __builtin_amdgcn_sched_barrier(0);
   i32x4 uu[16]; u32x4 vv[16]; f32x4 us4, vs4;
   {
-    const unsigned char* up = a.U + (size_t)rexb[er] * (D_MODEL / 2) + g4 * 16;
-#pragma unroll
-    for (int s = 0; s < 16; ++s) uu[s] = *(const i32x4*)(up + s * 64);
+#pragma unroll
+    for (int e = 0; e < 16; ++e) uu[e] = *(const i32x4*)(a.U + (size_t)rexb[e] * (D_MODEL / 2) + lane * 16);
+    const i32x4 ex4 = *(const i32x4*)(rexb + g4 * 4);
+#pragma unroll
+    for (int r = 0; r < 4; ++r) { us4[r] = a.usinv[ex4[r]]; vs4[r] = a.vsinv[ex4[r]]; }
+    __builtin_amdgcn_sched_barrier(0);
 #pragma unroll
     for (int e = 0; e < 16; ++e) vv[e] = *(const u32x4*)(a.V + (size_t)rexb[e] * (D_MODEL / 2) + lane * 16);
-    const i32x4 ex4 = *(const i32x4*)(rexb + g4 * 4);
-#pragma unroll
-    for (int r = 0; r < 4; ++r) { us4[r] = a.usinv[ex4[r]]; vs4[r] = a.vsinv[ex4[r]]; }
-  }
-  int tn = (t + nb < NTOK) ? t + nb : t;
-  f32x4 xnext = *(const f32x4*)(a.x + (size_t)tn * D_MODEL + tid * 4);
-  {
-    const float* sp = a.scores + (size_t)tn * 2048 + wave * 256;
-#pragma unroll
-    for (int c = 0; c < 2; ++c) { sc[c][0] = sp[c * 128 + lane]; sc[c][1] = sp[c * 128 + 64 + lane]; }
-  }
+  }
+  if (late) PEER_ROUTE(tn0c, rexb + 16, rgtb + 16);
   __syncthreads();
   int cur = 0;
-  for (; t < NTOK; t += nb, cur ^= 1) {
-    tn = (t + nb < NTOK) ? t + nb : t;
-    const int tnn = (tn + nb < NTOK) ? tn + nb : tn;
+  for (; t >= 0; cur ^= 1) {
+    int t3 = -1;
+    const bool grab = dyn && (pos + 3 >= NS);
+    if (!grab) { const int ts = bid + (pos + 3) * nb; t3 = (tnn >= 0 && ts < nstat) ? ts : -1; }
+    else if (tid == 0) {
+      int g = -1;
+      if (tnn >= 0) { const unsigned qv = __hip_atomic_fetch_add(a.queue, 1u, __ATOMIC_RELAXED, __HIP_MEMORY_SCOPE_AGENT); g = (qv < (unsigned)(NTOK - nstat)) ? nstat + (int)qv : -1; }
+      *qslot = g;
+    }
+    const int tnc = tn >= 0 ? tn : t;
+    const int tnnc = tnn >= 0 ? tnn : tnc;
+#define tn tnc
+#define tnn tnnc
     int* rexc = rexb + cur * 16; float* rgtc = rgtb + cur * 16;
     int* rexn = rexb + (cur ^ 1) * 16; float* rgtn = rgtb + (cur ^ 1) * 16;
-    peer_route(sc, rsv, rsi, rexn, rgtn, lane, ltm, a.exmask);
+    if (!late) PEER_ROUTE(tn, rexn, rgtn);
+#pragma unroll
+    for (int e = 0; e < 16; ++e) *(i32x4*)(sRows + (wave * 16 + e) * RSTR + lane * 16) = uu[e];
     {
       int w = 0;
-      w = __builtin_amdgcn_cvt_pk_fp8_f32(xnext[0], xnext[1], w, false);
-      w = __builtin_amdgcn_cvt_pk_fp8_f32(xnext[2], xnext[3], w, true);
+      const f32x4 xn = bf4_to_f32(xnext);
+      w = __builtin_amdgcn_cvt_pk_fp8_f32(xn[0], xn[1], w, false);
+      w = __builtin_amdgcn_cvt_pk_fp8_f32(xn[2], xn[3], w, true);
       sX8b[(cur ^ 1) * 512 + tid] = w;
     }
     {
       const float* sp = a.scores + (size_t)tnn * 2048 + wave * 256;
 #pragma unroll
       for (int c = 0; c < 2; ++c) { sc[c][0] = sp[c * 128 + lane]; sc[c][1] = sp[c * 128 + 64 + lane]; }
+      xnext = *(const uint2*)(a.xb + (size_t)tnn * D_MODEL + tid * 4);
+    }
+    i32x4 ids[4];
+    {
+      __builtin_amdgcn_sched_barrier(0);
+#pragma unroll
+      for (int e = 0; e < 4; ++e) ids[e] = *(const i32x4*)(rexn + 4 * e);
+#pragma unroll
+      for (int e = 0; e < 16; ++e) uu[e] = *(const i32x4*)(a.U + ((uint32_t)ids[e >> 2][e & 3] * (D_MODEL / 2) + (uint32_t)lane * 16u));
+      __builtin_amdgcn_sched_barrier(0);
     }
     f32x4 acv;
     {
       const f32x4 gt4 = *(const f32x4*)(rgtc + g4 * 4);
       f32x4 c0 = (f32x4){0.f, 0.f, 0.f, 0.f}, c1 = c0;
       const i32x4* xp = (const i32x4*)((const unsigned char*)(sX8b + cur * 512) + g4 * 16);
-      i32x4 bq[2][4];
-#define PB_LOAD(G, S0) { bq[G][0] = xp[(S0) * 8]; bq[G][1] = xp[(S0) * 8 + 4]; bq[G][2] = xp[((S0) + 1) * 8]; bq[G][3] = xp[((S0) + 1) * 8 + 4]; }
+      i32x4 bq[2][4], aq[2][2];
+      const i32x4* ap = (const i32x4*)(sRows + (wave * 16 + er) * RSTR + g4 * 16);
+#define PB_LOAD(G, S0) { aq[G][0] = ap[(S0) * 4]; aq[G][1] = ap[((S0) + 1) * 4]; bq[G][0] = xp[(S0) * 8]; bq[G][1] = xp[(S0) * 8 + 4]; bq[G][2] = xp[((S0) + 1) * 8]; bq[G][3] = xp[((S0) + 1) * 8 + 4]; }
 #define PB_MMA(G, S0) { \
-        { const i32x8 av = (i32x8){uu[S0][0], uu[S0][1], uu[S0][2], uu[S0][3], 0, 0, 0, 0}; \
+        { const i32x8 av = (i32x8){aq[G][0][0], aq[G][0][1], aq[G][0][2], aq[G][0][3], 0, 0, 0, 0}; \
           const i32x8 bv = (i32x8){bq[G][0][0], bq[G][0][1], bq[G][0][2], bq[G][0][3], bq[G][1][0], bq[G][1][1], bq[G][1][2], bq[G][1][3]}; \
           c0 = __builtin_amdgcn_mfma_scale_f32_16x16x128_f8f6f4(av, bv, c0, 4, 0, 0, 0x7f7f7f7f, 0, 0x7f7f7f7f); } \
-        { const i32x8 av = (i32x8){uu[(S0) + 1][0], uu[(S0) + 1][1], uu[(S0) + 1][2], uu[(S0) + 1][3], 0, 0, 0, 0}; \
+        { const i32x8 av = (i32x8){aq[G][1][0], aq[G][1][1], aq[G][1][2], aq[G][1][3], 0, 0, 0, 0}; \
           const i32x8 bv = (i32x8){bq[G][2][0], bq[G][2][1], bq[G][2][2], bq[G][2][3], bq[G][3][0], bq[G][3][1], bq[G][3][2], bq[G][3][3]}; \
           c1 = __builtin_amdgcn_mfma_scale_f32_16x16x128_f8f6f4(av, bv, c1, 4, 0, 0, 0x7f7f7f7f, 0, 0x7f7f7f7f); } }
       PB_LOAD(0, 0);
@@ -1745,65 +1842,76 @@
         acv[r] = 0.5f * h * (1.f + erf_as(h * 0.70710678118654752f)) * gt4[r] * vs4[r];
       }
     }
-    f32x2 acc[16];
-#pragma unroll
-    for (int i = 0; i < 16; ++i) acc[i] = (f32x2){0.f, 0.f};
+    {
+      int gw = 0;
+      gw = __builtin_amdgcn_cvt_pk_fp8_f32(acv[0] * 1024.f, acv[1] * 1024.f, gw, false);
+      gw = __builtin_amdgcn_cvt_pk_fp8_f32(acv[2] * 1024.f, acv[3] * 1024.f, gw, true);
+      ((int*)sGate)[wave * 4 + g4] = gw;
+    }
+    const uint2 xcur = *(const uint2*)(a.xb + (size_t)t * D_MODEL + tid * 4);
+    const f32x4 lw4 = *(const f32x4*)(a.lnw + tid * 4), lb4 = *(const f32x4*)(a.lnb + tid * 4);
     {
       __builtin_amdgcn_sched_barrier(0);
-      const unsigned char* up = a.U + (size_t)rexn[er] * (D_MODEL / 2) + g4 * 16;
-#pragma unroll
-      for (int s = 0; s < 16; ++s) uu[s] = *(const i32x4*)(up + s * 64);
       const i32x4 ex4 = *(const i32x4*)(rexn + g4 * 4);
 #pragma unroll
-      for (int r = 0; r < 4; ++r) { us4[r] = a.usinv[ex4[r]]; vs4[r] = a.vsinv[ex4[r]]; }
+      for (int r = 0; r < 4; ++r) {
+        us4[r] = *(const float*)((const char*)a.usinv + ((uint32_t)ex4[r] << 2));
+        vs4[r] = *(const float*)((const char*)a.vsinv + ((uint32_t)ex4[r] << 2));
+      }
       __builtin_amdgcn_sched_barrier(0);
     }
-    int exn = rexn[0];
 #pragma unroll
     for (int e = 0; e < 16; ++e) {
-      const uint64_t acs = (uint64_t)(uint32_t)__builtin_amdgcn_readlane(__float_as_int(acv[e & 3]), 16 * (e >> 2));
-      const u32x4 vw = vv[e];
-      peer_vhalf(acc[0], acc[1], acc[2], acc[3], acc[4], acc[5], acc[6], acc[7], vw[0], vw[1], acs);
-      peer_vhalf(acc[8], acc[9], acc[10], acc[11], acc[12], acc[13], acc[14], acc[15], vw[2], vw[3], acs);
-      const uint32_t voff = (uint32_t)exn * (D_MODEL / 2) + (uint32_t)lane * 16u;
-      if (e + 1 < 16) exn = rexn[e + 1];
+      *(u32x4*)(sRows + (wave * 16 + e) * RSTR + lane * 16) = vv[e];
+      const uint32_t voff = (uint32_t)ids[e >> 2][e & 3] * (D_MODEL / 2) + (uint32_t)lane * 16u;
       vv[e] = *(const u32x4*)(a.V + voff);
       __builtin_amdgcn_sched_barrier(0);
     }
-#pragma unroll
-    for (int q = 0; q < 2; ++q)
-#pragma unroll
-      for (int k = 0; k < 4; ++k)
-        *(f32x4*)(&sAcc[wave][q * 1024 + lane * 16 + k * 4]) = (f32x4){acc[q * 8 + k * 2][0], acc[q * 8 + k * 2][1], acc[q * 8 + k * 2 + 1][0], acc[q * 8 + k * 2 + 1][1]};
-    const f32x4 lw4 = *(const f32x4*)(a.lnw + tid * 4), lb4 = *(const f32x4*)(a.lnb + tid * 4);
-    __syncthreads();
+    if (late) PEER_ROUTE(tnn, rexc, rgtc);
+    PEER_LDS_BARRIER();
+    if (grab) t3 = *qslot;
+    {
+      const i32x4 ga0 = *(const i32x4*)(sGate + g4 * 16), ga1 = *(const i32x4*)(sGate + 64 + g4 * 16);
+      const i32x8 av = (i32x8){ga0[0], ga0[1], ga0[2], ga0[3], ga1[0], ga1[1], ga1[2], ga1[3]};
+      const unsigned char* rb = sRows + (32 * g4 + (lane & 15)) * RSTR + 128 * wave;
+      i32x2 tr[2][8];
+#define PD_LOAD(G, M0) { _Pragma("unroll") for (int j = 0; j < 4; ++j) { \
+          tr[G][2 * j] = __builtin_amdgcn_ds_read_tr4_b64_v2i32((G8_LAS i32x2*)(rb + 8 * ((M0) + j))); \
+          tr[G][2 * j + 1] = __builtin_amdgcn_ds_read_tr4_b64_v2i32((G8_LAS i32x2*)(rb + 16 * RSTR + 8 * ((M0) + j))); } }
+#define PD_MMA(G, M0) { f32x4 cc[4]; \
+        _Pragma("unroll") for (int j = 0; j < 4; ++j) { \
+          const i32x8 bv = (i32x8){tr[G][2 * j][0], tr[G][2 * j][1], tr[G][2 * j + 1][0], tr[G][2 * j + 1][1], 0, 0, 0, 0}; \
+          cc[j] = __builtin_amdgcn_mfma_scale_f32_16x16x128_f8f6f4(av, bv, (f32x4){0.f, 0.f, 0.f, 0.f}, 0, 4, 0, 0x7f7f7f7f, 0, 0x7f7f7f7f); } \
+        _Pragma("unroll") for (int j = 0; j < 4; ++j) sOut[256 * wave + 16 * ((M0) + j) + (lane & 15)] = cc[j][0] * (1.f / 1024.f); }
+      PD_LOAD(0, 0);
+      __builtin_amdgcn_sched_barrier(0);
+      PD_LOAD(1, 4);  PD_MMA(0, 0);  __builtin_amdgcn_sched_barrier(0);
+      PD_LOAD(0, 8);  PD_MMA(1, 4);  __builtin_amdgcn_sched_barrier(0);
+      PD_LOAD(1, 12); PD_MMA(0, 8);  __builtin_amdgcn_sched_barrier(0);
+      PD_MMA(1, 12);
+      __builtin_amdgcn_sched_barrier(0);
+#undef PD_LOAD
+#undef PD_MMA
+    }
+    PEER_LDS_BARRIER();
     float pre[4];
-#pragma unroll
-    for (int j = 0; j < 4; ++j) {
-      float acc8 = 0.f;
-#pragma unroll
-      for (int w = 0; w < NWV; ++w) acc8 += sAcc[w][tid * 4 + j];
-      pre[j] = ALPHA * xcur[j] + acc8;
-    }
-    xcur = xnext;
-    xnext = *(const f32x4*)(a.x + (size_t)tnn * D_MODEL + tid * 4);
+    {
+      const f32x4 o4 = *(const f32x4*)(sOut + tid * 4);
+      const f32x4 xc = bf4_to_f32(xcur);
+#pragma unroll
+      for (int j = 0; j < 4; ++j) pre[j] = ALPHA * xc[j] + o4[j];
+    }
     float s = (pre[0] + pre[1]) + (pre[2] + pre[3]);
+    float q2 = (pre[0] * pre[0] + pre[1] * pre[1]) + (pre[2] * pre[2] + pre[3] * pre[3]);
     s = wave_total(s);
-    if (lane == 0) sRed[wave] = s;
-    __syncthreads();
-    float mu = 0.f;
-#pragma unroll
-    for (int w = 0; w < NWV; ++w) mu += sRed[w];
+    q2 = wave_total(q2);
+    if (lane == 0) { sRed[wave] = s; sRed[NWV + wave] = q2; }
+    PEER_LDS_BARRIER();
+    float mu = 0.f, var = 0.f;
+#pragma unroll
+    for (int w = 0; w < NWV; ++w) { mu += sRed[w]; var += sRed[NWV + w]; }
     mu *= (1.f / D_MODEL);
-    float q2 = 0.f;
-#pragma unroll
-    for (int j = 0; j < 4; ++j) { float d = pre[j] - mu; q2 += d * d; }
-    q2 = wave_total(q2);
-    if (lane == 0) sRed[NWV + wave] = q2;
-    __syncthreads();
-    float var = 0.f;
-#pragma unroll
-    for (int w = 0; w < NWV; ++w) var += sRed[NWV + w];
+    var = fmaxf(var - mu * mu * (float)D_MODEL, 0.f);
     float rs = rsqrtf(var * (1.f / D_MODEL) + 1e-5f);
     f32x4 o;
 #pragma unroll
@@ -1813,6 +1921,9 @@
       uint2 ob; ob.x = pack2(o[0], o[1]); ob.y = pack2(o[2], o[3]);
       *(uint2*)(a.outb + (size_t)t * D_MODEL + tid * 4) = ob;
     }
+#undef tn
+#undef tnn
+    t = tn; tn = tnn; tnn = t3; ++pos;
   }
 }
 
@@ -1888,7 +1999,7 @@
   float* out;
   float* X; float* lnstat; u16* xb; u16* memb; u16* WinT; u16* WoutT; u16* xqT; u16* xkT; u16* xvT; u16* xoT; u16* pqT; u16* loraT; u16* skb; u16* cat;
   float* ropetab; u16* Qb; u16* Kb; u16* Vt;
-  float* proj; u16* lin; float* lw; float* la; float* gate; float* wrec; u16* prec; float* bon; float* yraw;
+  u16* proj; u16* lin; float* lw; float* la; float* gate; float* wrec; u16* prec; float* bon; float* yraw;
   float* qx0; float* qx1; u16* Kx; u16* Vxt; u16* ox;
   unsigned char* Ub; unsigned char* Vb; float* usinv; float* vsinv; u16* qp; float* scores; int* experts; float* gates;
   unsigned* bar;
@@ -1916,7 +2027,7 @@
 #define PROBE_EXMASK -1
 #endif
 #define REP(bit) for (int rep_ = 0; rep_ < (((REPEAT_MASK) >> (bit)) & 1) + 1; ++rep_)
-#define SMEM_BYTES 131072
+#define SMEM_BYTES 163824
 __global__ __launch_bounds__(NT, 2) void mega(MegaParams p, int ph_lo, int ph_hi) {
   int ph = 0;
   __shared__ __attribute__((aligned(1024))) unsigned char smem_all[SMEM_BYTES + 16];
@@ -1966,9 +2077,11 @@
     REP(0) {
       int base = 0;
       (void)base;
-      gemm8(smem, G8Gemm{LP(xb), LP(WinT), 2048, 2048, NTOK, RCOLS, 2048}, G8EpiF32{LP(proj), RCOLS, RCOLS}, bid, nb);
+      gemm8(smem, G8Gemm{LP(xb), LP(WinT), 2048, 2048, NTOK, RCOLS, 2048}, G8EpiBf16{LP(proj), RCOLS, 0, RCOLS}, bid, nb);
       gemm8(smem, G8Gemm{LP(xb), LP(WinT) + (size_t)RCOLS * 2048, 2048, 2048, NTOK, 2048, 2048}, G8EpiRope{LP(ropetab), LP(Qb), LP(Kb)}, bid, nb);
       gemm8(smem, G8Gemm{LP(WinT) + (size_t)(RCOLS + 2048) * 2048, LP(xb), 2048, 2048, 1024, NTOK, 2048}, G8EpiBf16{LP(Vt), NTOK, 1}, bid, nb);
+      gemm8(smem, G8Gemm{LP(memb), LP(xkT), 2048, 2048, BATCH * MEM_LEN, 512, 2048}, G8EpiBf16{LP(Kx), 512, 0}, (bid + 128) % nb, nb);
+      gemm8(smem, G8Gemm{LP(xvT), LP(memb), 2048, 2048, 512, BATCH * MEM_LEN, 2048}, G8EpiBf16{LP(Vxt), BATCH * MEM_LEN, nb == 256 ? 1 : 0}, (bid + 120) % nb, nb);
     }
     }
     if (ph >= ph_lo && ph + 1 < ph_hi) xcd_barrier(xb_);
@@ -1981,9 +2094,9 @@
     if (ph >= ph_lo && ph < ph_hi) {
     REP(0) {
       int base = 0;
-      base = gemm_run<0>(mk_gemm(LP(lin), LORA_LD, wupT, 64, NTOK, 1024, 64, LP(lw), nullptr, 1024), base, bid, nb, smem);
-      base = gemm_run<0>(mk_gemm(LP(lin) + 64, LORA_LD, aupT, 64, NTOK, 1024, 64, LP(la), nullptr, 1024), base, bid, nb, smem);
-      base = gemm_run<0>(mk_gemm(LP(lin) + 128, LORA_LD, gupT, 192, NTOK, 1024, 192, LP(gate), nullptr, 1024), base, bid, nb, smem);
+      base = gemm_run<0>(mk_gemm(LP(lin), LORA_LD, wupT, 64, NTOK, 1024, 64, nullptr, (u16*)LP(lw), 1024), base, bid, nb, smem);
+      base = gemm_run<0>(mk_gemm(LP(lin) + 64, LORA_LD, aupT, 64, NTOK, 1024, 64, nullptr, (u16*)LP(la), 1024), base, bid, nb, smem);
+      base = gemm_run<0>(mk_gemm(LP(lin) + 128, LORA_LD, gupT, 192, NTOK, 1024, 192, nullptr, (u16*)LP(gate), 1024), base, bid, nb, smem);
     }
     }
     if (ph >= ph_lo && ph + 1 < ph_hi) xcd_barrier(xb_);
@@ -2055,8 +2168,6 @@
       (void)base;
       gemm8(smem, G8Gemm{LP(xb), LP(xqT), 2048, 2048, NTOK, 512, 1024}, G8EpiF32{LP(qx0), 512, 512}, bid, nb);
       gemm8(smem, G8Gemm{LP(xb) + 1024, LP(xqT) + 1024, 2048, 2048, NTOK, 512, 1024}, G8EpiF32{LP(qx1), 512, 512}, (bid + 128) % nb, nb);
-      gemm8(smem, G8Gemm{LP(memb), LP(xkT), 2048, 2048, BATCH * MEM_LEN, 512, 2048}, G8EpiBf16{LP(Kx), 512, 0}, bid, nb);
-      gemm8(smem, G8Gemm{LP(xvT), LP(memb), 2048, 2048, 512, BATCH * MEM_LEN, 2048}, G8EpiBf16{LP(Vxt), BATCH * MEM_LEN, nb == 256 ? 1 : 0}, (bid + 8) % nb, nb);
     }
     }
     if (ph >= ph_lo && ph + 1 < ph_hi) xcd_barrier(xb_);
@@ -2088,10 +2199,10 @@
     if (ph >= ph_lo && ph + 1 < ph_hi) xcd_barrier(xb_);
     ++ph;
     if (ph >= ph_lo && ph < ph_hi) {
-    d_ln(LP(X), LP(ln2_w) + l * 2048, LP(ln2_b) + l * 2048, LP(X), LP(xb), nullptr, NTOK, bid, nb, smem);
+    d_ln(LP(X), LP(ln2_w) + l * 2048, LP(ln2_b) + l * 2048, nullptr, LP(xb), nullptr, NTOK, bid, nb, smem);
     if (nb != SCAN_ITEMS) {
     REP(6) d_cvt_fp4<true>(LP(peer_u) + (size_t)l * 16384 * 2048, LP(Ub), LP(usinv), 16384, bid, nb, smem);
-    REP(6) d_cvt_fp4<false>(LP(peer_v) + (size_t)l * 16384 * 2048, LP(Vb), LP(vsinv), 16384, bid, nb, smem);
+    REP(6) d_cvt_fp4<true>(LP(peer_v) + (size_t)l * 16384 * 2048, LP(Vb), LP(vsinv), 16384, bid, nb, smem);
     }
     }
     if (ph >= ph_lo && ph + 1 < ph_hi) xcd_barrier(xb_);
@@ -2116,8 +2227,8 @@
       a.lnw = LP(ln3_w) + l * 2048; a.lnb = LP(ln3_b) + l * 2048;
       bool last = (l == DEPTH - 1);
       a.outf = last ? LP(out) : LP(X);
-      a.outb = last ? nullptr : LP(xb); a.exmask = -1;
-      if ((REPEAT_MASK >> 4) & 1) { PeerArgs d = a; d.outf = LP(out); d.outb = nullptr; d.exmask = PROBE_EXMASK; d_peer(d, bid, nb, smem); }
+      a.outb = last ? nullptr : LP(xb); a.exmask = -1; a.queue = LP(bar) + XB_QUEUE(l);
+      if ((REPEAT_MASK >> 4) & 1) { PeerArgs d = a; d.outf = LP(out); d.outb = nullptr; d.exmask = PROBE_EXMASK; d.queue = LP(bar) + XB_QUEUE(2 + l); d_peer(d, bid, nb, smem); }
       d_peer(a, bid, nb, smem);
     }
     }
@@ -2166,12 +2277,14 @@
   p.Kb = (u16*)carve(T * 1024 * 2);
   p.Vt = (u16*)carve((size_t)1024 * T * 2);
   p.ropetab = (float*)carve(T * 16 * 4);
+  p.Kx = (u16*)carve((size_t)1024 * 512 * 2);
+  p.Vxt = (u16*)carve((size_t)512 * 1024 * 2);
   p.Ub = (unsigned char*)carve((size_t)16384 * 1024);
   p.Vb = (unsigned char*)carve((size_t)16384 * 1024);
   p.usinv = (float*)carve(16384 * 4);
   p.vsinv = (float*)carve(16384 * 4);
   const size_t S0 = off;
-  p.proj = (float*)carve(T * RCOLS * 4);
+  p.proj = (u16*)carve(T * RCOLS * 4);
   p.lin = (u16*)carve(T * LORA_LD * 2);
   p.lw = (float*)carve(T * 1024 * 4);
   p.la = (float*)carve(T * 1024 * 4);
@@ -2185,8 +2298,6 @@
   off = S0;
   p.qx0 = (float*)carve(T * 512 * 4);
   p.qx1 = (float*)carve(T * 512 * 4);
-  p.Kx = (u16*)carve((size_t)1024 * 512 * 2);
-  p.Vxt = (u16*)carve((size_t)512 * 1024 * 2);
   p.ox = (u16*)carve(T * 512 * 2);
   if (off > peak) peak = off;
   off = S0;
```

Measured after the change: 5.275 ms. 11.7% less time.
